# Kernel optimization log

Measured on AMD Instinct MI355X. Metric: run time of the kernel, lower is better.

The kernel has to match this reference:

```python
"""Hybrid bidirectional encoder layer (Hymba-style parallel head groups) applied to two request batches with shared weights.

Layer: x += W_out [DiffAttn(h) || AxialGQA(h)],  h = RMSNorm(x) @ W_in (one combined projection)
       x += PEER(RMSNorm(x))   (product-key retrieval of single-neuron experts)
Output: final RMSNorm.
Inputs : x_prompt (BATCH, SEQ, D_MODEL), x_sample (DEC_BATCH, DEC_SEQ, D_MODEL), weights.
Outputs: (y_prompt (BATCH, SEQ, D_MODEL), y_sample (DEC_BATCH, DEC_SEQ, D_MODEL)).
"""
import math
import jax, jax.numpy as jnp
from jax import lax

D_MODEL = 1024
BATCH = 2
SEQ = 8192
DEPTH = 1
DEC_BATCH = 4
DEC_SEQ = 8192

D_MIX = D_MODEL
A_HEADS = 4
A_DIM = 64
A_VDIM = 2 * A_DIM
B_HEADS = 8
B_KV_HEADS = 2
B_DIM = 64
B_GROUP = B_HEADS // B_KV_HEADS
A_Q_COLS = A_HEADS * 2 * A_DIM
A_K_COLS = A_HEADS * 2 * A_DIM
A_V_COLS = A_HEADS * A_VDIM
B_Q_COLS = B_HEADS * B_DIM
B_KV_COLS = B_KV_HEADS * B_DIM
OFF_AK = A_Q_COLS
OFF_AV = OFF_AK + A_K_COLS
OFF_BQ = OFF_AV + A_V_COLS
OFF_BK = OFF_BQ + B_Q_COLS
OFF_BV = OFF_BK + B_KV_COLS
IN_COLS = OFF_BV + B_KV_COLS
A_OUT = A_HEADS * A_VDIM
B_OUT = B_HEADS * B_DIM
ROPE_THETA = 10000.0
GRID_W = 64
Q_BLOCK = 128
NORM_EPS = 1e-6
PEER_HEADS = 8
PEER_N_KEYS = 128
PEER_N_EXPERTS = PEER_N_KEYS * PEER_N_KEYS
PEER_D_QUERY = 256
PEER_D_HALF = PEER_D_QUERY // 2
PEER_TOPK = 16
PEER_BLOCK = 128


def rms_norm(x, w):
    xf = x.astype(jnp.float32)
    xf = xf * lax.rsqrt(jnp.mean(xf * xf, axis=-1, keepdims=True) + NORM_EPS)
    return (xf * w.astype(jnp.float32)).astype(x.dtype)


def rope_tables(pos, dim):
    inv = ROPE_THETA ** (-jnp.arange(0, dim, 2, dtype=jnp.float32) / dim)
    ang = pos[:, None] * inv[None, :]
    ang = jnp.concatenate([ang, ang], axis=-1)
    return jnp.cos(ang), jnp.sin(ang)


def apply_rope(x, cos, sin):
    half = x.shape[-1] // 2
    xf = x.astype(jnp.float32)
    rot = jnp.concatenate([-xf[..., half:], xf[..., :half]], axis=-1)
    return (xf * cos[None, :, None, :] + rot * sin[None, :, None, :]).astype(x.dtype)


def apply_axial_rope(x, cos_r, sin_r, cos_c, sin_c):
    half = x.shape[-1] // 2
    return jnp.concatenate([apply_rope(x[..., :half], cos_r, sin_r),
                            apply_rope(x[..., half:], cos_c, sin_c)], axis=-1)


def to_qblocks(t):
    b, s = t.shape[:2]
    return jnp.moveaxis(t.reshape(b, s // Q_BLOCK, Q_BLOCK, *t.shape[2:]), 1, 0)


def from_qblocks(o):
    nb, b, q = o.shape[:3]
    return jnp.moveaxis(o, 0, 1).reshape(b, nb * q, *o.shape[3:])


def diff_attention(q1, q2, k1, k2, v, lam):
    scale = A_DIM ** -0.5

    def block(qs):
        qb1, qb2 = qs
        a1 = jax.nn.softmax(jnp.einsum('bqhd,bkhd->bhqk', qb1, k1).astype(jnp.float32) * scale, axis=-1)
        a2 = jax.nn.softmax(jnp.einsum('bqhd,bkhd->bhqk', qb2, k2).astype(jnp.float32) * scale, axis=-1)
        attn = (a1 - lam * a2).astype(v.dtype)
        return jnp.einsum('bhqk,bkhe->bqhe', attn, v)

    return from_qblocks(lax.map(block, (to_qblocks(q1), to_qblocks(q2))))


def gqa_attention(q, k, v):
    b, s = q.shape[:2]
    scale = B_DIM ** -0.5
    qg = q.reshape(b, s, B_KV_HEADS, B_GROUP, B_DIM)

    def block(qb):
        p = jax.nn.softmax(jnp.einsum('bqgrd,bkgd->bgrqk', qb, k).astype(jnp.float32) * scale, axis=-1)
        return jnp.einsum('bgrqk,bkgd->bqgrd', p.astype(v.dtype), v)

    out = from_qblocks(lax.map(block, to_qblocks(qg)))
    return out.reshape(b, s, B_OUT)


def peer_ffn(xn, wq, keys, u, v):
    b, s, d = xn.shape
    xt = xn.reshape((b * s) // PEER_BLOCK, PEER_BLOCK, d)

    def block(xb):
        q = (xb @ wq).reshape(PEER_BLOCK, PEER_HEADS, 2, PEER_D_HALF)
        sc = jnp.einsum('thcd,hcnd->thcn', q, keys).astype(jnp.float32)
        s1, i1 = lax.top_k(sc[:, :, 0], PEER_TOPK)
        s2, i2 = lax.top_k(sc[:, :, 1], PEER_TOPK)
        cand_s = (s1[..., :, None] + s2[..., None, :]).reshape(PEER_BLOCK, PEER_HEADS, PEER_TOPK * PEER_TOPK)
        cand_i = (i1[..., :, None] * PEER_N_KEYS + i2[..., None, :]).reshape(PEER_BLOCK, PEER_HEADS, PEER_TOPK * PEER_TOPK)
        top_s, pos = lax.top_k(cand_s, PEER_TOPK)
        idx = jnp.take_along_axis(cand_i, pos, axis=-1)
        g = jax.nn.softmax(top_s, axis=-1)
        act = jax.nn.gelu(jnp.einsum('thkd,td->thk', u[idx], xb).astype(jnp.float32), approximate=False)
        w = (g * act).astype(xb.dtype)
        return jnp.einsum('thk,thkd->td', w, v[idx])

    return lax.map(block, xt).reshape(b, s, d)


def encoder_layer(x, layer_idx, tables, attn_norm, w_in, lambda_q1, lambda_k1, lambda_q2, lambda_k2,
                  subln_w, q_norm_w, k_norm_w, w_out, ffn_norm, peer_wq, peer_keys, peer_u, peer_v):
    cos_a, sin_a, cos_r, sin_r, cos_c, sin_c = tables
    b, s, _ = x.shape
    lambda_init = 0.8 - 0.6 * math.exp(-0.3 * (layer_idx + 1))

    h = rms_norm(x, attn_norm)
    proj = h @ w_in
    qa = proj[..., :OFF_AK].reshape(b, s, A_HEADS, 2, A_DIM)
    ka = proj[..., OFF_AK:OFF_AV].reshape(b, s, A_HEADS, 2, A_DIM)
    va = proj[..., OFF_AV:OFF_BQ].reshape(b, s, A_HEADS, A_VDIM)
    qa1 = apply_rope(qa[..., 0, :], cos_a, sin_a)
    qa2 = apply_rope(qa[..., 1, :], cos_a, sin_a)
    ka1 = apply_rope(ka[..., 0, :], cos_a, sin_a)
    ka2 = apply_rope(ka[..., 1, :], cos_a, sin_a)
    lam = (jnp.exp(jnp.sum(lambda_q1.astype(jnp.float32) * lambda_k1.astype(jnp.float32)))
           - jnp.exp(jnp.sum(lambda_q2.astype(jnp.float32) * lambda_k2.astype(jnp.float32)))
           + lambda_init)
    out_a = diff_attention(qa1, qa2, ka1, ka2, va, lam)
    out_a = (rms_norm(out_a, subln_w) * (1.0 - lambda_init)).reshape(b, s, A_OUT)
    qb = proj[..., OFF_BQ:OFF_BK].reshape(b, s, B_HEADS, B_DIM)
    kb = proj[..., OFF_BK:OFF_BV].reshape(b, s, B_KV_HEADS, B_DIM)
    vb = proj[..., OFF_BV:].reshape(b, s, B_KV_HEADS, B_DIM)
    qb = apply_axial_rope(rms_norm(qb, q_norm_w), cos_r, sin_r, cos_c, sin_c)
    kb = apply_axial_rope(rms_norm(kb, k_norm_w), cos_r, sin_r, cos_c, sin_c)
    out_b = gqa_attention(qb, kb, vb)
    x = x + jnp.concatenate([out_a, out_b], axis=-1) @ w_out
    x = x + peer_ffn(rms_norm(x, ffn_norm), peer_wq, peer_keys, peer_u, peer_v)
    return x


def encoder_forward(x, attn_norm, w_in, lambda_q1, lambda_k1, lambda_q2, lambda_k2, subln_w,
                    q_norm_w, k_norm_w, w_out, ffn_norm, peer_wq, peer_keys, peer_u, peer_v, final_norm):
    s = x.shape[1]
    rows = s // GRID_W
    t = jnp.arange(s, dtype=jnp.float32)
    row = jnp.broadcast_to(jnp.arange(rows, dtype=jnp.float32)[:, None], (rows, GRID_W)).reshape(s)
    col = jnp.broadcast_to(jnp.arange(GRID_W, dtype=jnp.float32)[None, :], (rows, GRID_W)).reshape(s)
    cos_a, sin_a = rope_tables(t, A_DIM)
    cos_r, sin_r = rope_tables(row, B_DIM // 2)
    cos_c, sin_c = rope_tables(col, B_DIM // 2)
    tables = (cos_a, sin_a, cos_r, sin_r, cos_c, sin_c)
    for i in range(DEPTH):
        x = encoder_layer(x, i, tables, attn_norm[i], w_in[i], lambda_q1[i], lambda_k1[i], lambda_q2[i],
                          lambda_k2[i], subln_w[i], q_norm_w[i], k_norm_w[i], w_out[i], ffn_norm[i],
                          peer_wq[i], peer_keys[i], peer_u[i], peer_v[i])
    return rms_norm(x, final_norm)


def setup_inputs(seed: int = 0) -> dict:
    key = jax.random.key(seed)
    ks = jax.random.split(key, 19)
    f32 = jnp.float32

    def nrm(k, shape, scale):
        return jax.random.normal(k, shape, dtype=f32) * scale

    def gain(k, shape):
        return 1.0 + 0.01 * jax.random.normal(k, shape, dtype=f32)

    return {
        "x_prompt": nrm(ks[0], (BATCH, SEQ, D_MODEL), 1.0),
        "x_sample": nrm(ks[1], (DEC_BATCH, DEC_SEQ, D_MODEL), 1.0),
        "attn_norm": gain(ks[2], (DEPTH, D_MODEL)),
        "w_in": nrm(ks[3], (DEPTH, D_MODEL, IN_COLS), D_MODEL ** -0.5),
        "lambda_q1": nrm(ks[4], (DEPTH, A_DIM), 0.1),
        "lambda_k1": nrm(ks[5], (DEPTH, A_DIM), 0.1),
        "lambda_q2": nrm(ks[6], (DEPTH, A_DIM), 0.1),
        "lambda_k2": nrm(ks[7], (DEPTH, A_DIM), 0.1),
        "subln_w": gain(ks[8], (DEPTH, A_VDIM)),
        "q_norm_w": gain(ks[9], (DEPTH, B_DIM)),
        "k_norm_w": gain(ks[10], (DEPTH, B_DIM)),
        "w_out": nrm(ks[11], (DEPTH, D_MIX, D_MODEL), D_MIX ** -0.5),
        "ffn_norm": gain(ks[12], (DEPTH, D_MODEL)),
        "peer_wq": nrm(ks[13], (DEPTH, D_MODEL, PEER_HEADS * PEER_D_QUERY), D_MODEL ** -0.5),
        "peer_keys": nrm(ks[14], (DEPTH, PEER_HEADS, 2, PEER_N_KEYS, PEER_D_HALF), PEER_D_HALF ** -0.5),
        "peer_u": nrm(ks[15], (DEPTH, PEER_N_EXPERTS, D_MODEL), D_MODEL ** -0.5),
        "peer_v": nrm(ks[16], (DEPTH, PEER_N_EXPERTS, D_MODEL), (PEER_HEADS * PEER_TOPK) ** -0.5),
        "final_norm": gain(ks[17], (D_MODEL,)),
    }


def reference(x_prompt, x_sample, attn_norm, w_in, lambda_q1, lambda_k1, lambda_q2, lambda_k2, subln_w,
              q_norm_w, k_norm_w, w_out, ffn_norm, peer_wq, peer_keys, peer_u, peer_v, final_norm):
    y_prompt = encoder_forward(x_prompt, attn_norm, w_in, lambda_q1, lambda_k1, lambda_q2, lambda_k2, subln_w,
                               q_norm_w, k_norm_w, w_out, ffn_norm, peer_wq, peer_keys, peer_u, peer_v, final_norm)
    y_sample = encoder_forward(x_sample, attn_norm, w_in, lambda_q1, lambda_k1, lambda_q2, lambda_k2, subln_w,
                               q_norm_w, k_norm_w, w_out, ffn_norm, peer_wq, peer_keys, peer_u, peer_v, final_norm)
    return (y_prompt, y_sample)
```

## Files before the change

### kernel.hip

```cpp
#define PEER_NB 2
#define PEER_NBU 2
#include <hip/hip_runtime.h>
#include <hip/hip_bf16.h>
#include <hip/hip_cooperative_groups.h>
#include <cstdio>
#include <cstdint>
#include <math.h>
namespace cg = cooperative_groups;

constexpr int D = 1024, M = 49152, MP = 16384, SEQ = 8192, NCOL = 2304, NSEQ = 6;
constexpr float EPS = 1e-6f;
constexpr float LAMBDA_INIT = 0.35550906759f;
constexpr float C2 = 0.125f * 1.4426950408889634f;
constexpr int NEXP = 16384;

constexpr size_t MiB = 1u << 20;
constexpr size_t WS_WIN = 0, WS_WOUT = 5 * MiB, WS_WK = 8 * MiB, WS_ROPEA = 12 * MiB, WS_ROPER = 14 * MiB, WS_ROPEC = 14 * MiB + 65536, WS_CTL = 15 * MiB, WS_BAR = 15 * MiB + 65536;
constexpr size_t WS_U16 = 16 * MiB, WS_V16 = 48 * MiB, WS_XN = 80 * MiB  ;
constexpr size_t WS_QA = 176 * MiB, WS_KA = 224 * MiB, WS_VA = 272 * MiB, WS_QB = 320 * MiB, WS_KB = 368 * MiB, WS_VB = 380 * MiB;
constexpr size_t WS_X1B = 176 * MiB  ;
constexpr size_t WS_TKI = 392 * MiB, WS_TKS = 416 * MiB, WS_WG = 440 * MiB, WS_END = 464 * MiB;

__device__ __forceinline__ const float* xrow(const float* xp, const float* xs, int m) { return m < MP ? xp + (size_t)m * D : xs + (size_t)(m - MP) * D; }
template <int CTRL> __device__ __forceinline__ float dppf(float v) { return __uint_as_float((unsigned)__builtin_amdgcn_update_dpp(0, (int)__float_as_uint(v), CTRL, 0xF, 0xF, true)); }
__device__ __forceinline__ float swap_add32(float a, float b) { auto r = __builtin_amdgcn_permlane32_swap(__float_as_uint(a), __float_as_uint(b), false, false); return __uint_as_float(r[0]) + __uint_as_float(r[1]); }
__device__ __forceinline__ float swap_add16(float a, float b) { auto r = __builtin_amdgcn_permlane16_swap(__float_as_uint(a), __float_as_uint(b), false, false); return __uint_as_float(r[0]) + __uint_as_float(r[1]); }
__device__ __forceinline__ float row16_sum(float v) { v += dppf<0xB1>(v); v += dppf<0x4E>(v); v += dppf<0x141>(v); v += dppf<0x140>(v); return v; }
__device__ __forceinline__ float row16_max(float v) { v = fmaxf(v, dppf<0xB1>(v)); v = fmaxf(v, dppf<0x4E>(v)); v = fmaxf(v, dppf<0x141>(v)); v = fmaxf(v, dppf<0x140>(v)); return v; }
__device__ __forceinline__ float wave_sum(float v) { v = row16_sum(v); v = swap_add16(v, v); return swap_add32(v, v); }
namespace pg8 {
#define PG8_LAS __attribute__((address_space(3)))
typedef unsigned short bf16_t;
typedef short bf16x8 __attribute__((ext_vector_type(8)));
typedef float f32x4 __attribute__((ext_vector_type(4)));
typedef unsigned u32x4 __attribute__((ext_vector_type(4)));
constexpr int BM = 256, BK = 64, HALF = 128, HTB = HALF * BK * 2  , STAGE_BYTES = 8 * HTB, NXCD = 8, WGM = 8;

__host__ __device__ __forceinline__ int lds_byte(int r, int c) { const int st = (r >> 4) * 2 + (c >> 5), rr = r & 15, cc = c & 31, ob = rr * 64 + cc * 2; return st * 1024 + (ob ^ (((ob >> 9) & 1) << 5)); }
__host__ __device__ __forceinline__ void stage_rc(int b, int& R, int& C) { const int st = b / 1024, sb = b % 1024, swz = sb ^ (((sb >> 9) & 1) << 5); R = (st >> 1) * 16 + swz / 64; C = (st & 1) * 32 + (swz % 64) / 2; }
__host__ __device__ __forceinline__ int perm32(int rho) { const int n = rho >> 4, i = rho & 15; return 8 * (i >> 2) + 4 * n + (i & 3); }

struct Unit { int pm, pn; };
struct Gemm { const bf16_t* A; const bf16_t* Bt; int M, N, K; };

struct StaticOrder {
    int nM, nN, nwg, G, c;
    __host__ __device__ void init(int M, int N, int G_, int c_) { nM = M / BM; nN = N / BM; nwg = nM * nN; G = G_; c = c_; }
    __host__ __device__ bool next(int i, Unit& u) const {
        const long L = (long)i * G + c; if (L >= nwg) return false;
        int wgid = (int)L; { const int q = nwg / NXCD, r = nwg % NXCD, xcd = wgid % NXCD, off = wgid / NXCD; wgid = (xcd < r ? xcd * (q + 1) : r * (q + 1) + (xcd - r) * q) + off; }
        const int nig = WGM * nN, gid = wgid / nig, fm = gid * WGM, gsz = (nM - fm) < WGM ? (nM - fm) : WGM;
        u.pm = fm + ((wgid % nig) % gsz); u.pn = (wgid % nig) / gsz; return true;
    }
    __device__ __forceinline__ void a_ready(const Unit&) const {}
    __device__ __forceinline__ void done(const Unit&) const {}
};

__device__ __forceinline__ unsigned cvt_pk_bf16(float lo, float hi) { unsigned r; asm volatile("v_cvt_pk_bf16_f32 %0, %1, %2" : "=v"(r) : "v"(lo), "v"(hi)); return r; }
typedef float f32x2 __attribute__((ext_vector_type(2)));
__device__ __forceinline__ f32x2 gelu_pk(f32x2 v) {
    const f32x2 av = __builtin_elementwise_abs(v), d = av * 0.2316418882f + 1.0f;
    f32x2 t; t.x = __builtin_amdgcn_rcpf(d.x); t.y = __builtin_amdgcn_rcpf(d.y);
    f32x2 q = t * 0.5307027145f + (-0.7265760135f); q = q * t + 0.7107068705f; q = q * t + (-0.142248368f); q = q * t + 0.127414796f; q = q * t;
    const f32x2 s = (v * v) * (-0.72134752044f);
    f32x2 e; e.x = __builtin_amdgcn_exp2f(s.x); e.y = __builtin_amdgcn_exp2f(s.y);
    const f32x2 m = v * (q * e), r = v - m;
    f32x2 o; o.x = v.x < 0.f ? m.x : r.x; o.y = v.y < 0.f ? m.y : r.y; return o;
}

template <int ACT  > struct EpiBf16 {
    static constexpr bool PERM = true, AFTER_DRAIN = false; static_assert(ACT == 0 || ACT == 1, "EpiBf16: ACT is 0 (none) or 1 (gelu_pk)");
    bf16_t* O; int ldc; const float* bias; int split_cols; size_t split_stride; float scale0;
    __device__ __forceinline__ void operator()(const f32x4 (&acc)[2][2][4][2], const Unit& u, int wr, int wc, int fr, int fq) const {
        const int row0 = u.pm * BM + wr * 64 + fr; int colt = u.pn * BM; bf16_t* base = O;
        float sc = 1.f; if (split_cols) { const int t = colt / split_cols; base += (size_t)t * split_stride; colt -= t * split_cols; if (t == 0) sc = scale0; }
        const int col0 = colt + wc * 32 + 8 * fq, bcol0 = u.pn * BM + wc * 32 + 8 * fq;
        f32x4 bv[2][2];
#pragma unroll
        for (int bj = 0; bj < 2; ++bj)
#pragma unroll
            for (int n = 0; n < 2; ++n) bv[bj][n] = bias ? *(const f32x4*)(bias + bcol0 + bj * HALF + 4 * n) : (f32x4){0.f, 0.f, 0.f, 0.f};
#pragma unroll
        for (int ai = 0; ai < 2; ++ai)
#pragma unroll
            for (int m = 0; m < 4; ++m) { bf16_t* rowp = base + (size_t)(row0 + ai * HALF + m * 16) * ldc + col0;
#pragma unroll
                for (int bj = 0; bj < 2; ++bj) { f32x4 v0 = acc[ai][bj][m][0] + bv[bj][0], v1 = acc[ai][bj][m][1] + bv[bj][1];
                    if (ACT == 1) { f32x2 a = gelu_pk((f32x2){v0[0], v0[1]}), b = gelu_pk((f32x2){v0[2], v0[3]}), c = gelu_pk((f32x2){v1[0], v1[1]}), d = gelu_pk((f32x2){v1[2], v1[3]});
                        v0 = (f32x4){a.x, a.y, b.x, b.y}; v1 = (f32x4){c.x, c.y, d.x, d.y}; }
                    v0 = v0 * sc; v1 = v1 * sc; u32x4 w; w.x = cvt_pk_bf16(v0[0], v0[1]); w.y = cvt_pk_bf16(v0[2], v0[3]); w.z = cvt_pk_bf16(v1[0], v1[1]); w.w = cvt_pk_bf16(v1[2], v1[3]);
                    *(u32x4*)(rowp + bj * HALF) = w; } }
    }
};
typedef float f32x2g __attribute__((ext_vector_type(2)));
typedef unsigned u32x2 __attribute__((ext_vector_type(2)));
#ifdef GQA_DEBUG_BUILD
constexpr bool GQA_BF16 = true;
#else
constexpr bool GQA_BF16 = false;
#endif
__host__ __device__ __forceinline__ int win_col_of_slot(int pn, int j) {
    const int bj = j >> 7, wc = (j >> 5) & 3, s = j & 31;
    const int base = 256 * pn + 64 * wc;
    const bool axial = (base >= 1536 && base < 2176);
    return axial ? base + 32 * (s >> 4) + 16 * bj + (s & 15) : base + 32 * bj + s;
}
__host__ __device__ __forceinline__ int win_slot_of_col(int n) {
    const int pn = n >> 8, cw = n & 255, wc = cw >> 6, dd = cw & 63;
    const int base = 256 * pn + 64 * wc;
    const bool axial = (base >= 1536 && base < 2176);
    int bj, s;
    if (axial) { const int r = dd >> 5; bj = (dd >> 4) & 1; s = 16 * r + (dd & 15); } else { bj = dd >> 5; s = dd & 31; }
    return 256 * pn + 128 * bj + 32 * wc + s;
}
struct EpiProj {
    static constexpr bool PERM = true, AFTER_DRAIN = false;
    bf16_t *QA, *KA, *VA, *QB, *KB, *VB;
    const f32x2g *ropeA, *ropeR, *ropeC; const float *qnw, *knw;
    unsigned char *Q8, *K8, *V8T;
    static __device__ __forceinline__ unsigned pk8(float x0, float x1, float x2, float x3) { int w = 0; w = __builtin_amdgcn_cvt_pk_fp8_f32(x0, x1, w, false); w = __builtin_amdgcn_cvt_pk_fp8_f32(x2, x3, w, true); return (unsigned)w; }
    __device__ __forceinline__ void operator()(const f32x4 (&acc)[2][2][4][2], const Unit& u, int wr, int wc, int fr, int fq) const {
        const int pn = u.pn;
        int kind, pitch, chunk; bf16_t* dst;
        if (pn < 2) { kind = 0; dst = QA; pitch = 512; chunk = (pn & 1) * 4 + wc; }
        else if (pn < 4) { kind = 1; dst = KA; pitch = 512; chunk = (pn & 1) * 4 + wc; }
        else if (pn < 6) { kind = 2; dst = VA; pitch = 512; chunk = (pn & 1) * 4 + wc; }
        else if (pn < 8) { kind = 3; dst = QB; pitch = 512; chunk = (pn & 1) * 4 + wc; }
        else if (wc < 2) { kind = 4; dst = KB; pitch = 128; chunk = wc; }
        else { kind = 2; dst = VB; pitch = 128; chunk = wc - 2; }
        const float qs = (kind == 0) ? C2 : (kind == 3 && !GQA_BF16) ? 1.4426950408889634f : (kind == 3) ? C2 : 1.0f;
        float wa[8], wb[8];
        if (kind >= 3) { const float* nw = (kind == 3) ? qnw : knw; const int d0 = 32 * (fq >> 1) + 8 * (fq & 1);
#pragma unroll
            for (int e = 0; e < 8; ++e) { wa[e] = nw[d0 + e]; wb[e] = nw[d0 + 16 + e]; } }
#pragma unroll
        for (int ai = 0; ai < 2; ++ai)
#pragma unroll
            for (int m = 0; m < 4; ++m) {
                const int row = u.pm * BM + ai * HALF + wr * 64 + m * 16 + fr, t = row & (SEQ - 1);
                float a[8], b[8];
#pragma unroll
                for (int e = 0; e < 8; ++e) { a[e] = acc[ai][0][m][e >> 2][e & 3]; b[e] = acc[ai][1][m][e >> 2][e & 3]; }
                if (kind != 2) {
                    const f32x2g* tb;
                    if (kind < 2) tb = ropeA + t * 32 + 8 * fq;
                    else {
                        float ss = 0.f;
#pragma unroll
                        for (int e = 0; e < 8; ++e) ss += a[e] * a[e] + b[e] * b[e];
                        ss += __shfl_xor(ss, 16); ss += __shfl_xor(ss, 32);
                        const float rstd = 1.0f / sqrtf(ss * (1.0f / 64.0f) + EPS);
#pragma unroll
                        for (int e = 0; e < 8; ++e) { a[e] *= rstd * wa[e]; b[e] *= rstd * wb[e]; }
                        tb = ((fq >> 1) == 0 ? ropeR + (t >> 6) * 16 : ropeC + (t & 63) * 16) + 8 * (fq & 1);
                    }
#pragma unroll
                    for (int e = 0; e < 8; ++e) { const f32x2g cs = tb[e]; const float oa = a[e] * cs.x - b[e] * cs.y, ob = b[e] * cs.x + a[e] * cs.y; a[e] = oa * qs; b[e] = ob * qs; }
                }
                if (pn >= 6) {
                    const float f8s = (GQA_BF16 && kind == 3) ? 8.0f : 1.0f;
                    if (kind != 2) {
                        unsigned char* p8 = ((kind == 3) ? Q8 : K8) + ((size_t)chunk * M + row) * 64 + 8 * fq;
                        u32x2 wa8, wb8;
                        wa8.x = pk8(a[0] * f8s, a[1] * f8s, a[2] * f8s, a[3] * f8s); wa8.y = pk8(a[4] * f8s, a[5] * f8s, a[6] * f8s, a[7] * f8s);
                        wb8.x = pk8(b[0] * f8s, b[1] * f8s, b[2] * f8s, b[3] * f8s); wb8.y = pk8(b[4] * f8s, b[5] * f8s, b[6] * f8s, b[7] * f8s);
                        *(u32x2*)p8 = wa8; *(u32x2*)(p8 + 32) = wb8;
                    } else {
                        const int k6 = row & 63;
                        unsigned char* p8 = V8T + (((size_t)chunk * (M / 64) + (row >> 6)) * 64 + 8 * fq) * 64 + 32 * ((k6 >> 2) & 1) + 16 * (k6 >> 5) + 4 * ((k6 >> 3) & 3) + (k6 & 3);
                        const unsigned wa0 = pk8(a[0], a[1], a[2], a[3]), wa1 = pk8(a[4], a[5], a[6], a[7]), wb0 = pk8(b[0], b[1], b[2], b[3]), wb1 = pk8(b[4], b[5], b[6], b[7]);
#pragma unroll
                        for (int e = 0; e < 4; ++e) { p8[e * 64] = (unsigned char)(wa0 >> (8 * e)); p8[(4 + e) * 64] = (unsigned char)(wa1 >> (8 * e));
                                                      p8[(32 + e) * 64] = (unsigned char)(wb0 >> (8 * e)); p8[(36 + e) * 64] = (unsigned char)(wb1 >> (8 * e)); }
                    }
                    if (!GQA_BF16) continue;
                }
                bf16_t* p = dst + (size_t)row * pitch + chunk * 64 + 8 * fq;
                u32x4 w0, w1;
                w0.x = cvt_pk_bf16(a[0], a[1]); w0.y = cvt_pk_bf16(a[2], a[3]); w0.z = cvt_pk_bf16(a[4], a[5]); w0.w = cvt_pk_bf16(a[6], a[7]);
                w1.x = cvt_pk_bf16(b[0], b[1]); w1.y = cvt_pk_bf16(b[2], b[3]); w1.z = cvt_pk_bf16(b[4], b[5]); w1.w = cvt_pk_bf16(b[6], b[7]);
                *(u32x4*)p = w0; *(u32x4*)(p + 32) = w1;
            }
    }
};
struct EpiResid {
    static constexpr bool PERM = true, AFTER_DRAIN = false;
    const float *xp, *xs; float* X1; bf16_t* X1B;
    __device__ __forceinline__ void operator()(const f32x4 (&acc)[2][2][4][2], const Unit& u, int wr, int wc, int fr, int fq) const {
#pragma unroll
        for (int ai = 0; ai < 2; ++ai)
#pragma unroll
            for (int m = 0; m < 4; ++m) {
                const int row = u.pm * BM + ai * HALF + wr * 64 + m * 16 + fr;
                const float* xr = xrow(xp, xs, row);
#pragma unroll
                for (int bj = 0; bj < 2; ++bj) {
                    const int col = u.pn * BM + bj * HALF + wc * 32 + 8 * fq;
                    const f32x4 x0 = *(const f32x4*)(xr + col), x1v = *(const f32x4*)(xr + col + 4);
                    const f32x4 v0 = acc[ai][bj][m][0] + x0, v1 = acc[ai][bj][m][1] + x1v;
                    u32x4 w; w.x = cvt_pk_bf16(v0[0], v0[1]); w.y = cvt_pk_bf16(v0[2], v0[3]); w.z = cvt_pk_bf16(v1[0], v1[1]); w.w = cvt_pk_bf16(v1[2], v1[3]);
                    *(u32x4*)(X1B + (size_t)row * D + col) = w;
                }
            }
    }
};
struct OneUnit { Unit u;
    __host__ __device__ bool next(int i, Unit& o) const { if (i != 0) return false; o = u; return true; }
    __device__ __forceinline__ void a_ready(const Unit&) const {}
    __device__ __forceinline__ void done(const Unit&) const {}
};
__device__ __forceinline__ unsigned f2key(float f) { const unsigned u = __float_as_uint(f); return u ^ ((u >> 31) ? 0xFFFFFFFFu : 0x80000000u); }
__device__ __forceinline__ float key2f(unsigned k) { return __uint_as_float((k & 0x80000000u) ? (k ^ 0x80000000u) : ~k); }
__device__ __forceinline__ unsigned umax_(unsigned a, unsigned b) { return a > b ? a : b; }
__device__ __forceinline__ unsigned umin_(unsigned a, unsigned b) { return a < b ? a : b; }
#define CE(i, j) { const unsigned a_ = k[i], b_ = k[j]; k[i] = umax_(a_, b_); k[j] = umin_(a_, b_); }
__device__ __forceinline__ void sort16_desc(unsigned (&k)[16]) {
    CE(0,1) CE(2,3) CE(0,2) CE(1,3) CE(1,2) CE(4,5) CE(6,7) CE(4,6) CE(5,7) CE(5,6) CE(0,4) CE(2,6) CE(2,4) CE(1,5) CE(3,7) CE(3,5) CE(1,2) CE(3,4) CE(5,6) CE(8,9) CE(10,11) CE(8,10) CE(9,11) CE(9,10) CE(12,13) CE(14,15) CE(12,14) CE(13,15) CE(13,14) CE(8,12) CE(10,14) CE(10,12) CE(9,13) CE(11,15) CE(11,13) CE(9,10) CE(11,12) CE(13,14) CE(0,8) CE(4,12) CE(4,8) CE(2,10) CE(6,14) CE(6,10) CE(2,4) CE(6,8) CE(10,12) CE(1,9) CE(5,13) CE(5,9) CE(3,11) CE(7,15) CE(7,11) CE(3,5) CE(7,9) CE(11,13) CE(1,2) CE(3,4) CE(5,6) CE(7,8) CE(9,10) CE(11,12) CE(13,14)
}
#undef CE
__device__ __forceinline__ void merge16_desc(unsigned (&t)[16], const unsigned (&g)[16]) {
#pragma unroll
    for (int i = 0; i < 16; ++i) t[i] = umax_(t[i], g[15 - i]);
#pragma unroll
    for (int st = 8; st > 0; st >>= 1)
#pragma unroll
        for (int i = 0; i < 16; ++i) { const int l = i ^ st; if (l > i) { const unsigned a = t[i], b = t[l]; t[i] = umax_(a, b); t[l] = umin_(a, b); } }
}
struct EpiTopK {
    static constexpr bool PERM = false, AFTER_DRAIN = true;
    static constexpr int RP = 132, SC_BYTES = 256 * RP * 4, L1_OFF = SC_BYTES;
    int* tki; float* tks;
    __device__ __forceinline__ void fused(f32x4 (&acc)[2][2][4][2], const Unit& u, int wr, int wc, int fr, int fq, PG8_LAS unsigned char* lds, int wid, int lane) const {
        PG8_LAS float* sc = (PG8_LAS float*)lds;
        PG8_LAS unsigned* l1 = (PG8_LAS unsigned*)(lds + L1_OFF);
        const int tid = wid * 64 + lane, h = u.pn;
#pragma unroll
        for (int ai = 0; ai < 2; ++ai) {
#pragma unroll
            for (int m = 0; m < 4; ++m)
#pragma unroll
                for (int bj = 0; bj < 2; ++bj)
#pragma unroll
                    for (int n = 0; n < 2; ++n)
#pragma unroll
                        for (int j = 0; j < 4; ++j) sc[(bj * 128 + wc * 32 + n * 16 + fq * 4 + j) * RP + wr * 64 + m * 16 + fr] = acc[ai][bj][m][n][j];
            __syncthreads();
            {
                const int row = tid & 127, c = (tid >> 7) & 1, hh = tid >> 8;
                unsigned T[16], G[16];
                PG8_LAS const float* scp = sc + (c * 128 + 64 * hh) * RP + row;
                const unsigned tag0 = (unsigned)(127 - 64 * hh);
#pragma unroll
                for (int i = 0; i < 16; ++i) T[i] = (f2key(scp[i * RP]) & ~127u) | (tag0 - (unsigned)i);
                sort16_desc(T);
#pragma unroll 1
                for (int g = 1; g < 4; ++g) {
#pragma unroll
                    for (int i = 0; i < 16; ++i) G[i] = (f2key(scp[(g * 16 + i) * RP]) & ~127u) | (tag0 - (unsigned)(g * 16 + i));
                    sort16_desc(G); merge16_desc(T, G);
                }
                __syncthreads();
                PG8_LAS unsigned* hl = (PG8_LAS unsigned*)lds;
#pragma unroll
                for (int i = 0; i < 16; ++i) hl[(hh * 16 + i) * 256 + c * 128 + row] = T[i];
            }
            __syncthreads();
            if (tid < 256) {
                const int row = tid & 127, c = tid >> 7;
                PG8_LAS const unsigned* hl = (PG8_LAS const unsigned*)lds;
                unsigned A[16], B[16];
#pragma unroll
                for (int i = 0; i < 16; ++i) { A[i] = hl[i * 256 + c * 128 + row]; B[i] = hl[(16 + i) * 256 + c * 128 + row]; }
                merge16_desc(A, B);
#pragma unroll
                for (int i = 0; i < 16; ++i) l1[i * 256 + c * 128 + row] = A[i];
            }
            __syncthreads();
            if (tid < 256) {
                const int row = tid & 127, hw = tid >> 7;
                float fa[16], fb[16];
#pragma unroll
                for (int i = 0; i < 16; ++i) { fa[i] = key2f(l1[i * 256 + row] & ~127u); fb[i] = key2f(l1[i * 256 + 128 + row] & ~127u); }
                unsigned T[16], G[16];
                if (hw == 0) { T[0] = (f2key(fa[0] + fb[0]) & ~255u) | 0u; T[1] = (f2key(fa[0] + fb[1]) & ~255u) | 1u; T[2] = (f2key(fa[0] + fb[2]) & ~255u) | 2u; T[3] = (f2key(fa[0] + fb[3]) & ~255u) | 3u; T[4] = (f2key(fa[0] + fb[4]) & ~255u) | 4u; T[5] = (f2key(fa[0] + fb[5]) & ~255u) | 5u; T[6] = (f2key(fa[0] + fb[6]) & ~255u) | 6u; T[7] = (f2key(fa[0] + fb[7]) & ~255u) | 7u; T[8] = (f2key(fa[0] + fb[8]) & ~255u) | 8u; T[9] = (f2key(fa[0] + fb[9]) & ~255u) | 9u; T[10] = (f2key(fa[0] + fb[10]) & ~255u) | 10u; T[11] = (f2key(fa[0] + fb[11]) & ~255u) | 11u; T[12] = (f2key(fa[0] + fb[12]) & ~255u) | 12u; T[13] = (f2key(fa[0] + fb[13]) & ~255u) | 13u; T[14] = (f2key(fa[0] + fb[14]) & ~255u) | 14u; T[15] = (f2key(fa[0] + fb[15]) & ~255u) | 15u; G[0] = (f2key(fa[4] + fb[0]) & ~255u) | 64u; G[1] = (f2key(fa[4] + fb[1]) & ~255u) | 65u; G[2] = (f2key(fa[4] + fb[2]) & ~255u) | 66u; G[3] = (f2key(fa[5] + fb[0]) & ~255u) | 80u; G[4] = (f2key(fa[5] + fb[1]) & ~255u) | 81u; G[5] = (f2key(fa[6] + fb[0]) & ~255u) | 96u; G[6] = (f2key(fa[6] + fb[1]) & ~255u) | 97u; G[7] = (f2key(fa[7] + fb[0]) & ~255u) | 112u; G[8] = (f2key(fa[7] + fb[1]) & ~255u) | 113u; G[9] = 0u; G[10] = 0u; G[11] = 0u; G[12] = 0u; G[13] = 0u; G[14] = 0u; G[15] = 0u; }
                else { T[0] = (f2key(fa[1] + fb[0]) & ~255u) | 16u; T[1] = (f2key(fa[1] + fb[1]) & ~255u) | 17u; T[2] = (f2key(fa[1] + fb[2]) & ~255u) | 18u; T[3] = (f2key(fa[1] + fb[3]) & ~255u) | 19u; T[4] = (f2key(fa[1] + fb[4]) & ~255u) | 20u; T[5] = (f2key(fa[1] + fb[5]) & ~255u) | 21u; T[6] = (f2key(fa[1] + fb[6]) & ~255u) | 22u; T[7] = (f2key(fa[1] + fb[7]) & ~255u) | 23u; T[8] = (f2key(fa[2] + fb[0]) & ~255u) | 32u; T[9] = (f2key(fa[2] + fb[1]) & ~255u) | 33u; T[10] = (f2key(fa[2] + fb[2]) & ~255u) | 34u; T[11] = (f2key(fa[2] + fb[3]) & ~255u) | 35u; T[12] = (f2key(fa[2] + fb[4]) & ~255u) | 36u; T[13] = (f2key(fa[3] + fb[0]) & ~255u) | 48u; T[14] = (f2key(fa[3] + fb[1]) & ~255u) | 49u; T[15] = (f2key(fa[3] + fb[2]) & ~255u) | 50u; G[0] = (f2key(fa[3] + fb[3]) & ~255u) | 51u; G[1] = (f2key(fa[8] + fb[0]) & ~255u) | 128u; G[2] = (f2key(fa[9] + fb[0]) & ~255u) | 144u; G[3] = (f2key(fa[10] + fb[0]) & ~255u) | 160u; G[4] = (f2key(fa[11] + fb[0]) & ~255u) | 176u; G[5] = (f2key(fa[12] + fb[0]) & ~255u) | 192u; G[6] = (f2key(fa[13] + fb[0]) & ~255u) | 208u; G[7] = (f2key(fa[14] + fb[0]) & ~255u) | 224u; G[8] = (f2key(fa[15] + fb[0]) & ~255u) | 240u; G[9] = 0u; G[10] = 0u; G[11] = 0u; G[12] = 0u; G[13] = 0u; G[14] = 0u; G[15] = 0u; }
                sort16_desc(T); sort16_desc(G); merge16_desc(T, G);
                PG8_LAS unsigned* l2 = (PG8_LAS unsigned*)lds;
#pragma unroll
                for (int i = 0; i < 16; ++i) l2[(hw * 16 + i) * 128 + row] = T[i];
            }
            __syncthreads();
            if (tid < 256) {
                const int row = tid & 127, hw = tid >> 7;
                PG8_LAS const unsigned* l2 = (PG8_LAS const unsigned*)lds;
                unsigned T[16], G[16];
#pragma unroll
                for (int i = 0; i < 16; ++i) { T[i] = l2[i * 128 + row]; G[i] = l2[(16 + i) * 128 + row]; }
                merge16_desc(T, G);
                const size_t o = ((size_t)(u.pm * BM + ai * HALF + row) * 8 + h) * 16;
#pragma unroll
                for (int k = 0; k < 16; ++k) if ((k >> 3) == hw) {
                    const unsigned code = T[k] & 255u; const int i = code >> 4, j = code & 15;
                    const int i1 = 127 - (int)(l1[i * 256 + row] & 127u), i2 = 127 - (int)(l1[j * 256 + 128 + row] & 127u);
                    tki[o + k] = i1 * 128 + i2; tks[o + k] = key2f(T[k] & ~255u);
                }
            }
            __syncthreads();
        }
    }
};
template <class Epi, class Sched, bool ALIGN_EPI = false, bool SP2 = false>
__device__ __forceinline__ void gemm_phase(PG8_LAS unsigned char* lds, const Gemm g, const Sched& S, const Epi& E) {
    const int tid = threadIdx.x, wid = __builtin_amdgcn_readfirstlane(tid >> 6), lane = tid & 63, wr = wid >> 2, wc = wid & 3, fr = lane & 15, fq = lane >> 4;
    const int K = g.K, nt = K / BK;
    unsigned voffA[2], voffB[2];
#pragma unroll
    for (int i = 0; i < 2; ++i) { int R, C; stage_rc(tid * 16 + i * 8192, R, C); const int Rb = Epi::PERM ? ((R & ~31) + perm32(R & 31)) : R;
        voffA[i] = (unsigned)(R * K + C) * 2u; voffB[i] = (unsigned)(Rb * K + C) * 2u; }
    const size_t kstep = (size_t)(BK * 2);
    const size_t hstep = (size_t)HALF * K * 2;
    const size_t tstep = 2 * hstep;
    const unsigned ldsw = (unsigned)wid * 1024u;
    const int aoff = lds_byte(wr * 64 + fr, fq * 8), boff = lds_byte(wc * 32 + fr, fq * 8);
#define PG8_SA(b, h) (((b) * 2 + (h)) * HTB)
#define PG8_SB(b, h) ((4 + (b) * 2 + (h)) * HTB)
#define PG8_STAGE(bufoff, gbase, voff) do { _Pragma("unroll") for (int _i = 0; _i < 2; ++_i) \
        __builtin_amdgcn_global_load_lds((const unsigned*)((const char*)(gbase) + (voff)[_i]), (PG8_LAS unsigned*)(lds + (bufoff) + ldsw + _i * 8192), 16, 0, 0); } while (0)
#define PG8_LDA(dst, b, h) do { _Pragma("unroll") for (int m = 0; m < 4; ++m) _Pragma("unroll") for (int k = 0; k < 2; ++k) dst[m][k] = *(const PG8_LAS bf16x8*)(lds + PG8_SA(b, h) + aoff + m * 2048 + k * 1024); } while (0)
#define PG8_LDB(dst, b, h) do { _Pragma("unroll") for (int n = 0; n < 2; ++n) _Pragma("unroll") for (int k = 0; k < 2; ++k) dst[n][k] = *(const PG8_LAS bf16x8*)(lds + PG8_SB(b, h) + boff + n * 2048 + k * 1024); } while (0)
#define PG8_MMA(ai, bj, At, Bt) do { __builtin_amdgcn_s_setprio(1); _Pragma("unroll") for (int m = 0; m < 4; ++m) _Pragma("unroll") for (int n = 0; n < 2; ++n) _Pragma("unroll") for (int k = 0; k < 2; ++k) \
        acc[ai][bj][m][n] = __builtin_amdgcn_mfma_f32_16x16x32_bf16(Bt[n][k], At[m][k], acc[ai][bj][m][n], 0, 0, 0); __builtin_amdgcn_s_setprio(0); } while (0)
#define PG8_WAIT_V(n) asm volatile("s_waitcnt vmcnt(" #n ")" ::: "memory")
#define PG8_WAIT_L(n) asm volatile("s_waitcnt lgkmcnt(" #n ")" ::: "memory")
#define PG8_BAR __builtin_amdgcn_s_barrier()
#define PG8_SCHED __builtin_amdgcn_sched_barrier(0)
    Unit cur, nxt; int ui = 0;
    if (!S.next(0, cur)) return;
    f32x4 acc[2][2][4][2];
#pragma unroll
    for (int a = 0; a < 2; ++a)
#pragma unroll
        for (int b = 0; b < 2; ++b)
#pragma unroll
            for (int m = 0; m < 4; ++m)
#pragma unroll
                for (int n = 0; n < 2; ++n) acc[a][b][m][n] = (f32x4){0.f, 0.f, 0.f, 0.f};
    bf16x8 At[4][2], B0[2][2], B1[2][2];
    const char* cA = (const char*)g.A + (size_t)cur.pm * tstep; const char* cB = (const char*)g.Bt + (size_t)cur.pn * tstep;
    S.a_ready(cur);
    if constexpr (SP2) {
        PG8_STAGE(PG8_SB(0, 0), cB, voffB); PG8_STAGE(PG8_SB(0, 1), cB + hstep, voffB); PG8_STAGE(PG8_SA(0, 0), cA, voffA); PG8_STAGE(PG8_SA(0, 1), cA + hstep, voffA);
        if (wr == 1) PG8_BAR;
        PG8_WAIT_V(2); PG8_BAR;
        PG8_STAGE(PG8_SB(1, 0), cB + kstep, voffB); PG8_STAGE(PG8_SA(1, 0), cA + kstep, voffA); PG8_STAGE(PG8_SB(1, 1), cB + hstep + kstep, voffB);
        PG8_WAIT_V(6); PG8_BAR;
    } else {
        PG8_STAGE(PG8_SB(0, 0), cB, voffB); PG8_STAGE(PG8_SA(0, 0), cA, voffA); PG8_STAGE(PG8_SB(0, 1), cB + hstep, voffB); PG8_STAGE(PG8_SA(0, 1), cA + hstep, voffA);
        if (wr == 1) PG8_BAR;
        PG8_WAIT_V(4); PG8_BAR;
        PG8_STAGE(PG8_SB(1, 0), cB + kstep, voffB); PG8_STAGE(PG8_SA(1, 0), cA + kstep, voffA); PG8_STAGE(PG8_SB(1, 1), cB + hstep + kstep, voffB);
        PG8_WAIT_V(6); PG8_BAR;
    }
    for (;;) {
        const bool has_next = S.next(ui + 1, nxt);
        const char* nA = has_next ? (const char*)g.A + (size_t)nxt.pm * tstep : cA; const char* nB = has_next ? (const char*)g.Bt + (size_t)nxt.pn * tstep : cB;
        for (int t = 0; t < nt; t += 2) {
            const bool last = (t == nt - 2);
            const char* a1 = cA + (size_t)(t + 1) * kstep;
            const char* a2 = last ? nA : cA + (size_t)(t + 2) * kstep; const char* b2 = last ? nB : cB + (size_t)(t + 2) * kstep;
            const char* a3 = a2 + kstep; const char* b3 = b2 + kstep;
            if (last && has_next) S.a_ready(nxt);
            if constexpr (SP2) {
            PG8_LDB(B0, 0, 0); PG8_LDB(B1, 0, 1); PG8_SCHED; PG8_LDA(At, 0, 0); PG8_STAGE(PG8_SA(1, 1), a1 + hstep, voffA);
            PG8_WAIT_V(8); PG8_WAIT_L(0); PG8_BAR; PG8_MMA(0, 0, At, B0); PG8_MMA(0, 1, At, B1); PG8_BAR; PG8_SCHED;
            PG8_LDA(At, 0, 1); PG8_STAGE(PG8_SB(0, 0), b2, voffB); PG8_STAGE(PG8_SB(0, 1), b2 + hstep, voffB); PG8_STAGE(PG8_SA(0, 0), a2, voffA);
            PG8_WAIT_V(8); PG8_WAIT_L(0); PG8_BAR; PG8_MMA(1, 0, At, B0); PG8_MMA(1, 1, At, B1); PG8_BAR; PG8_SCHED;
            PG8_LDB(B0, 1, 0); PG8_LDB(B1, 1, 1); PG8_SCHED; PG8_LDA(At, 1, 0); PG8_STAGE(PG8_SA(0, 1), a2 + hstep, voffA);
            PG8_WAIT_V(8); PG8_WAIT_L(0); PG8_BAR; PG8_MMA(0, 0, At, B0); PG8_MMA(0, 1, At, B1); PG8_BAR; PG8_SCHED;
            PG8_LDA(At, 1, 1); PG8_STAGE(PG8_SB(1, 0), b3, voffB); PG8_STAGE(PG8_SB(1, 1), b3 + hstep, voffB); PG8_STAGE(PG8_SA(1, 0), a3, voffA);
            PG8_WAIT_V(8); PG8_WAIT_L(0); PG8_BAR; PG8_MMA(1, 0, At, B0); PG8_MMA(1, 1, At, B1); PG8_BAR; PG8_SCHED;
            } else {
            PG8_LDB(B0, 0, 0); PG8_SCHED; PG8_LDA(At, 0, 0); PG8_STAGE(PG8_SA(1, 1), a1 + hstep, voffA);
            PG8_WAIT_L(8); PG8_BAR; PG8_WAIT_L(0); PG8_MMA(0, 0, At, B0); PG8_BAR; PG8_SCHED;
            PG8_LDB(B1, 0, 1); PG8_STAGE(PG8_SB(0, 0), b2, voffB);
            PG8_BAR; PG8_WAIT_L(0); PG8_MMA(0, 1, At, B1); PG8_BAR;
            PG8_LDA(At, 0, 1); PG8_STAGE(PG8_SA(0, 0), a2, voffA);
            PG8_BAR; PG8_WAIT_L(0); PG8_MMA(1, 0, At, B0); PG8_BAR; PG8_SCHED;
            PG8_STAGE(PG8_SB(0, 1), b2 + hstep, voffB);
            PG8_WAIT_V(6); PG8_BAR; PG8_MMA(1, 1, At, B1); PG8_BAR;
            PG8_LDB(B0, 1, 0); PG8_SCHED; PG8_LDA(At, 1, 0); PG8_STAGE(PG8_SA(0, 1), a2 + hstep, voffA);
            PG8_WAIT_L(8); PG8_BAR; PG8_WAIT_L(0); PG8_MMA(0, 0, At, B0); PG8_BAR; PG8_SCHED;
            PG8_LDB(B1, 1, 1); PG8_STAGE(PG8_SB(1, 0), b3, voffB);
            PG8_BAR; PG8_WAIT_L(0); PG8_MMA(0, 1, At, B1); PG8_BAR;
            PG8_LDA(At, 1, 1); PG8_STAGE(PG8_SA(1, 0), a3, voffA);
            PG8_BAR; PG8_WAIT_L(0); PG8_MMA(1, 0, At, B0); PG8_BAR; PG8_SCHED;
            PG8_STAGE(PG8_SB(1, 1), b3 + hstep, voffB);
            PG8_WAIT_V(6); PG8_BAR; PG8_MMA(1, 1, At, B1); PG8_BAR;
            }
        }
        if constexpr (ALIGN_EPI) { if (wr == 0) PG8_BAR; }
        if constexpr (!Epi::AFTER_DRAIN) { E(acc, cur, wr, wc, fr, fq); S.done(cur); }
        if (!has_next) break;
#pragma unroll
        for (int a = 0; a < 2; ++a)
#pragma unroll
            for (int b = 0; b < 2; ++b)
#pragma unroll
                for (int m = 0; m < 4; ++m)
#pragma unroll
                    for (int n = 0; n < 2; ++n) acc[a][b][m][n] = (f32x4){0.f, 0.f, 0.f, 0.f};
        cur = nxt; cA = nA; cB = nB; ++ui;
        if constexpr (ALIGN_EPI) { if (wr == 1) PG8_BAR; }
    }
    PG8_WAIT_V(0);
    if constexpr (!ALIGN_EPI) { if (wr == 0) PG8_BAR; }
    PG8_BAR;
    if constexpr (Epi::AFTER_DRAIN) { E.fused(acc, cur, wr, wc, fr, fq, lds, wid, lane); S.done(cur); }
#undef PG8_SA
#undef PG8_SB
#undef PG8_STAGE
#undef PG8_LDA
#undef PG8_LDB
#undef PG8_MMA
#undef PG8_WAIT_V
#undef PG8_WAIT_L
#undef PG8_BAR
#undef PG8_SCHED
}
}
namespace attn {
typedef unsigned short bf16_t;
using bf16x8 = __attribute__((ext_vector_type(8))) short;
using s16x4 = __attribute__((ext_vector_type(4))) short;
using f32x16 = __attribute__((ext_vector_type(16))) float;
using f32x4 = __attribute__((ext_vector_type(4))) float;
using u32x4 = __attribute__((ext_vector_type(4))) unsigned;
typedef __attribute__((address_space(3))) const char* lds_cptr;
typedef __attribute__((address_space(3))) char* lds_ptr;
typedef short v4i16_t __attribute__((ext_vector_type(4)));
typedef float f32x2_t __attribute__((ext_vector_type(2))); typedef __bf16 bf16x2_t __attribute__((ext_vector_type(2)));
constexpr int NT = SEQ / 64;
constexpr int LDS_WSF = 9 * 16384;
constexpr int ATTN_LDS_BYTES = LDS_WSF + 8 * 256;
__device__ __forceinline__ int crow(int r, int hi) { return (r & 3) + 8 * (r >> 2) + 4 * hi; }
__device__ __forceinline__ unsigned cvtpk_s(float lo, float hi) { f32x2_t v = {lo, hi}; bf16x2_t b = __builtin_convertvector(v, bf16x2_t); return __builtin_bit_cast(unsigned, b); }
__device__ __forceinline__ void glds16(const void* gsrc, unsigned lds_dst) { unsigned keep;
    asm volatile("s_mov_b32 %0, m0\n\ts_mov_b32 m0, %2\n\ts_nop 0\n\tglobal_load_lds_dwordx4 %1, off\n\ts_mov_b32 m0, %0" : "=&s"(keep) : "v"(gsrc), "s"(lds_dst) : "memory"); }
__device__ __forceinline__ void glds16s(const void* sbase, unsigned voff, unsigned lds_dst) { unsigned keep;
    asm volatile("s_mov_b32 %0, m0\n\ts_mov_b32 m0, %3\n\ts_nop 0\n\tglobal_load_lds_dwordx4 %1, %2\n\ts_mov_b32 m0, %0" : "=&s"(keep) : "v"(voff), "s"(sbase), "s"(lds_dst) : "memory"); }
__device__ __forceinline__ s16x4 vtr(lds_cptr p) { return __builtin_bit_cast(s16x4, __builtin_amdgcn_ds_read_tr16_b64_v4i16((__attribute__((address_space(3))) v4i16_t*)p)); }
__device__ __forceinline__ float fadd_s(float a, float b) { float r; asm("v_add_f32_e32 %0, %1, %2" : "=v"(r) : "v"(a), "v"(b)); return r; }
__device__ __forceinline__ float bf2f(short s) { return __uint_as_float(((unsigned)(unsigned short)s) << 16); }
#define ATT_WAIT_BAR(N) asm volatile("s_waitcnt vmcnt(" #N ") lgkmcnt(0)\n\ts_barrier" ::: "memory")

struct UnitDesc {
    const bf16_t* Qw;
    const bf16_t* Kt; int KP;
    const bf16_t* Vt; int VP;
    bf16_t* Ow;
};

template <int DV>
__device__ __forceinline__ void attn_unit(const UnitDesc& U, char* shm, float lam, const float* subw) {
    constexpr int KCH = (DV == 64) ? 8 : 16, KS = KCH * 1024, ND = DV / 32, VS = ND * 4096, NPK = KCH / 8, NPV = ND / 2;
    constexpr int NKS = 4, VAH = 2, NVS = 4; constexpr int LDS_K = 0, LDS_V = NKS * KS;
    const int tid = threadIdx.x, lane = tid & 63, r32 = lane & 31, hi = lane >> 5; const int wid = __builtin_amdgcn_readfirstlane(tid >> 6);
    const unsigned lds0 = (unsigned)(uintptr_t)shm;
    const int map = (DV == 128) ? (wid >> 2) : 0;
    unsigned koff, voff; unsigned kdst[NPK], vdst[NPV];
    { const int key = 8 * wid + (lane >> 3), pp = lane & 7;
      koff = (unsigned)(key * U.KP + (pp ^ ((key >> 1) & 7)) * 8) * 2u; voff = (unsigned)(key * U.VP + ((((pp >> 2) ^ ((key >> 1) & 1)) << 2) + (pp & 3)) * 8) * 2u;
#pragma unroll
      for (int pc = 0; pc < NPK; ++pc) kdst[pc] = lds0 + LDS_K + pc * 8192 + wid * 1024;
#pragma unroll
      for (int pc = 0; pc < NPV; ++pc) vdst[pc] = lds0 + LDS_V + pc * 8192 + wid * 1024; }
#define DMA_K(t, slot) do { _Pragma("unroll") for (int pc_ = 0; pc_ < NPK; ++pc_) glds16s(U.Kt + (size_t)(t) * 64 * U.KP + pc_ * 64, koff, (unsigned)__builtin_amdgcn_readfirstlane(kdst[pc_] + (slot) * KS)); } while (0)
#define DMA_V(t, slot) do { _Pragma("unroll") for (int pc_ = 0; pc_ < NPV; ++pc_) glds16s(U.Vt + (size_t)(t) * 64 * U.VP + pc_ * 64, voff, (unsigned)__builtin_amdgcn_readfirstlane(vdst[pc_] + (slot) * VS)); } while (0)
    const lds_cptr shm3 = (lds_cptr)shm;
    lds_cptr kpb[4];
#pragma unroll
    for (int d0 = 0; d0 < 4; ++d0) kpb[d0] = shm3 + LDS_K + map * 8192 + r32 * 128 + (((2 * d0 + hi) ^ ((r32 >> 1) & 7)) << 4);
    lds_cptr vpb[2];
    { const int q4 = (lane & 15) >> 2, swz = (q4 >> 1) & 1;
#pragma unroll
      for (int h = 0; h < 2; ++h) vpb[h] = shm3 + LDS_V + (4 * hi + q4) * 128 + ((h ^ swz) << 6) + ((lane >> 4) & 1) * 32 + (lane & 3) * 8; }
    bf16x8 qr[4];
#pragma unroll
    for (int d0 = 0; d0 < 4; ++d0) qr[d0] = *reinterpret_cast<const bf16x8*>(U.Qw + (size_t)r32 * 512 + d0 * 16 + hi * 8);
    const f32x16 negm = f32x16{};
    f32x16 o[ND];
#pragma unroll
    for (int d = 0; d < ND; ++d) o[d] = f32x16{};
    f32x4 ls = {0.f, 0.f, 0.f, 0.f};
    const short one_ = (((lane >> 4) & 1) == ((lane & 15) >> 3)) ? (short)0x3F80 : (short)0;
    const bf16x8 onesb = {one_, one_, one_, one_, one_, one_, one_, one_};
    f32x16 p0, p1; u32x4 pw[4]; bf16x8 kf[8]; s16x4 vlo[4 * ND], vhi[4 * ND];
#define SBAR() __builtin_amdgcn_sched_barrier(0)
#define PIN(x) asm volatile("" : "+v"(x))
#define MF(a, b, c) __builtin_amdgcn_mfma_f32_32x32x16_bf16(a, b, c, 0, 0, 0)
#define EX(v) __builtin_amdgcn_exp2f(v)
#define MF16(a, b, c) __builtin_amdgcn_mfma_f32_16x16x32_bf16(a, b, c, 0, 0, 0)
#define VRD(i) do { vlo[i] = vtr(vpb[((i) % ND) & 1] + vo_ + (((i) % ND) >> 1) * 8192 + ((i) / ND) * 2048); vhi[i] = vtr(vpb[((i) % ND) & 1] + vo_ + (((i) % ND) >> 1) * 8192 + ((i) / ND) * 2048 + 1024); } while (0)
#define VFR(i) (bf16x8){vlo[i][0], vlo[i][1], vlo[i][2], vlo[i][3], vhi[i][0], vhi[i][1], vhi[i][2], vhi[i][3]}
#define KRD(j) do { kf[j] = *(const __attribute__((address_space(3))) bf16x8*)(kpb[(j) >> 1] + kn_ + ((j) & 1) * 4096); } while (0)
#define KRDC(j) do { kf[j] = *(const __attribute__((address_space(3))) bf16x8*)(kpb[(j) >> 1] + kc_ + ((j) & 1) * 4096); } while (0)
#define WB(n) do { if ((n) == 0) ATT_WAIT_BAR(0); else if ((n) == 1) ATT_WAIT_BAR(1); else if ((n) == 2) ATT_WAIT_BAR(2); else if ((n) == 3) ATT_WAIT_BAR(3); else if ((n) == 4) ATT_WAIT_BAR(4); else if ((n) == 5) ATT_WAIT_BAR(5); else ATT_WAIT_BAR(10); } while (0)
#define STEP64(t, GK, GV, GL, kq, k1, k3, vq, v3) do { SBAR(); \
    constexpr int vo_ = (vq) * VS, kc_ = (kq) * KS, kn_ = (k1) * KS; (void)kc_; (void)kn_; \
    VRD(0); SBAR(); p0 = MF(kf[0], qr[0], negm); SBAR(); \
    VRD(1); SBAR(); p1 = MF(kf[1], qr[0], negm); SBAR(); \
    VRD(2); SBAR(); p0 = MF(kf[2], qr[1], p0); SBAR(); \
    VRD(3); SBAR(); p1 = MF(kf[3], qr[1], p1); SBAR(); \
    VRD(4); SBAR(); p0 = MF(kf[4], qr[2], p0); SBAR(); \
    VRD(5); SBAR(); p1 = MF(kf[5], qr[2], p1); SBAR(); \
    VRD(6); SBAR(); p0 = MF(kf[6], qr[3], p0); SBAR(); \
    VRD(7); SBAR(); p1 = MF(kf[7], qr[3], p1); SBAR(); \
    if (GK) { DMA_K((t) + 3, k3); } if (GV) { DMA_V((t) + VAH, v3); } \
    if (GL) { KRD(0); } SBAR(); ls = MF16(__builtin_bit_cast(bf16x8, pw[0]), onesb, ls); o[0] = MF(__builtin_bit_cast(bf16x8, pw[0]), VFR(0), o[0]); p0[0] = EX(p0[0]); p0[1] = EX(p0[1]); p0[2] = EX(p0[2]); p0[3] = EX(p0[3]); PIN(p0); SBAR(); \
    if (GL) { KRD(1); } SBAR(); o[1] = MF(__builtin_bit_cast(bf16x8, pw[0]), VFR(1), o[1]); p0[4] = EX(p0[4]); p0[5] = EX(p0[5]); p0[6] = EX(p0[6]); p0[7] = EX(p0[7]); PIN(p0); SBAR(); \
    if (GL) { KRD(2); } SBAR(); ls = MF16(__builtin_bit_cast(bf16x8, pw[1]), onesb, ls); o[0] = MF(__builtin_bit_cast(bf16x8, pw[1]), VFR(2), o[0]); p0[8] = EX(p0[8]); p0[9] = EX(p0[9]); p0[10] = EX(p0[10]); p0[11] = EX(p0[11]); pw[0][0] = cvtpk_s(p0[0], p0[1]); pw[0][1] = cvtpk_s(p0[2], p0[3]); PIN(p0); PIN(pw[0]); SBAR(); \
    if (GL) { KRD(3); } SBAR(); o[1] = MF(__builtin_bit_cast(bf16x8, pw[1]), VFR(3), o[1]); p0[12] = EX(p0[12]); p0[13] = EX(p0[13]); p0[14] = EX(p0[14]); p0[15] = EX(p0[15]); pw[0][2] = cvtpk_s(p0[4], p0[5]); pw[0][3] = cvtpk_s(p0[6], p0[7]); PIN(p0); PIN(pw[0]); SBAR(); \
    if (GL) { KRD(4); } SBAR(); ls = MF16(__builtin_bit_cast(bf16x8, pw[2]), onesb, ls); o[0] = MF(__builtin_bit_cast(bf16x8, pw[2]), VFR(4), o[0]); p1[0] = EX(p1[0]); p1[1] = EX(p1[1]); p1[2] = EX(p1[2]); p1[3] = EX(p1[3]); pw[1][0] = cvtpk_s(p0[8], p0[9]); pw[1][1] = cvtpk_s(p0[10], p0[11]); PIN(p1); PIN(pw[1]); SBAR(); \
    if (GL) { KRD(5); } SBAR(); o[1] = MF(__builtin_bit_cast(bf16x8, pw[2]), VFR(5), o[1]); p1[4] = EX(p1[4]); p1[5] = EX(p1[5]); p1[6] = EX(p1[6]); p1[7] = EX(p1[7]); pw[1][2] = cvtpk_s(p0[12], p0[13]); pw[1][3] = cvtpk_s(p0[14], p0[15]); PIN(p1); PIN(pw[1]); SBAR(); \
    if (GL) { KRD(6); } SBAR(); ls = MF16(__builtin_bit_cast(bf16x8, pw[3]), onesb, ls); o[0] = MF(__builtin_bit_cast(bf16x8, pw[3]), VFR(6), o[0]); p1[8] = EX(p1[8]); p1[9] = EX(p1[9]); p1[10] = EX(p1[10]); p1[11] = EX(p1[11]); pw[2][0] = cvtpk_s(p1[0], p1[1]); pw[2][1] = cvtpk_s(p1[2], p1[3]); PIN(p1); PIN(pw[2]); SBAR(); \
    if (GL) { KRD(7); } SBAR(); o[1] = MF(__builtin_bit_cast(bf16x8, pw[3]), VFR(7), o[1]); p1[12] = EX(p1[12]); p1[13] = EX(p1[13]); p1[14] = EX(p1[14]); p1[15] = EX(p1[15]); pw[2][2] = cvtpk_s(p1[4], p1[5]); pw[2][3] = cvtpk_s(p1[6], p1[7]); PIN(p1); PIN(pw[2]); SBAR(); \
    pw[3][0] = cvtpk_s(p1[8], p1[9]); pw[3][1] = cvtpk_s(p1[10], p1[11]); pw[3][2] = cvtpk_s(p1[12], p1[13]); pw[3][3] = cvtpk_s(p1[14], p1[15]); SBAR(); \
  } while (0)
#define STEP128(t, GK, GV, GL, kq, k1, k3, vq, v3) do { SBAR(); \
    constexpr int vo_ = (vq) * VS, kc_ = (kq) * KS, kn_ = (k1) * KS; (void)kc_; (void)kn_; \
    SBAR(); p0 = MF(kf[0], qr[0], negm); SBAR(); \
    SBAR(); p1 = MF(kf[1], qr[0], negm); SBAR(); \
    SBAR(); p0 = MF(kf[2], qr[1], p0); SBAR(); \
    SBAR(); p1 = MF(kf[3], qr[1], p1); SBAR(); \
    VRD(0); SBAR(); p0 = MF(kf[4], qr[2], p0); SBAR(); \
    VRD(1); SBAR(); p1 = MF(kf[5], qr[2], p1); SBAR(); \
    VRD(2); SBAR(); p0 = MF(kf[6], qr[3], p0); SBAR(); \
    VRD(3); SBAR(); p1 = MF(kf[7], qr[3], p1); SBAR(); \
    if (GK) { DMA_K((t) + 3, k3); } if (GV) { DMA_V((t) + VAH, v3); } \
    VRD(4); SBAR(); ls = MF16(__builtin_bit_cast(bf16x8, pw[0]), onesb, ls); o[0] = MF(__builtin_bit_cast(bf16x8, pw[0]), VFR(0), o[0]); p0[0] = EX(p0[0]); p0[1] = EX(p0[1]); PIN(p0); SBAR(); \
    VRD(5); SBAR(); o[1] = MF(__builtin_bit_cast(bf16x8, pw[0]), VFR(1), o[1]); p0[2] = EX(p0[2]); p0[3] = EX(p0[3]); PIN(p0); SBAR(); \
    VRD(6); SBAR(); o[2] = MF(__builtin_bit_cast(bf16x8, pw[0]), VFR(2), o[2]); p0[4] = EX(p0[4]); p0[5] = EX(p0[5]); PIN(p0); SBAR(); \
    VRD(7); SBAR(); o[3] = MF(__builtin_bit_cast(bf16x8, pw[0]), VFR(3), o[3]); p0[6] = EX(p0[6]); p0[7] = EX(p0[7]); PIN(p0); SBAR(); \
    VRD(8); SBAR(); ls = MF16(__builtin_bit_cast(bf16x8, pw[1]), onesb, ls); o[0] = MF(__builtin_bit_cast(bf16x8, pw[1]), VFR(4), o[0]); p0[8] = EX(p0[8]); p0[9] = EX(p0[9]); pw[0][0] = cvtpk_s(p0[0], p0[1]); PIN(p0); PIN(pw[0]); SBAR(); \
    VRD(9); SBAR(); o[1] = MF(__builtin_bit_cast(bf16x8, pw[1]), VFR(5), o[1]); p0[10] = EX(p0[10]); p0[11] = EX(p0[11]); pw[0][1] = cvtpk_s(p0[2], p0[3]); PIN(p0); PIN(pw[0]); SBAR(); \
    VRD(10); SBAR(); o[2] = MF(__builtin_bit_cast(bf16x8, pw[1]), VFR(6), o[2]); p0[12] = EX(p0[12]); p0[13] = EX(p0[13]); pw[0][2] = cvtpk_s(p0[4], p0[5]); PIN(p0); PIN(pw[0]); SBAR(); \
    VRD(11); SBAR(); o[3] = MF(__builtin_bit_cast(bf16x8, pw[1]), VFR(7), o[3]); p0[14] = EX(p0[14]); p0[15] = EX(p0[15]); pw[0][3] = cvtpk_s(p0[6], p0[7]); PIN(p0); PIN(pw[0]); SBAR(); \
    VRD(12); if (GL) { KRD(0); } SBAR(); ls = MF16(__builtin_bit_cast(bf16x8, pw[2]), onesb, ls); o[0] = MF(__builtin_bit_cast(bf16x8, pw[2]), VFR(8), o[0]); p1[0] = EX(p1[0]); p1[1] = EX(p1[1]); pw[1][0] = cvtpk_s(p0[8], p0[9]); PIN(p1); PIN(pw[1]); SBAR(); \
    VRD(13); if (GL) { KRD(1); } SBAR(); o[1] = MF(__builtin_bit_cast(bf16x8, pw[2]), VFR(9), o[1]); p1[2] = EX(p1[2]); p1[3] = EX(p1[3]); pw[1][1] = cvtpk_s(p0[10], p0[11]); PIN(p1); PIN(pw[1]); SBAR(); \
    VRD(14); if (GL) { KRD(2); } SBAR(); o[2] = MF(__builtin_bit_cast(bf16x8, pw[2]), VFR(10), o[2]); p1[4] = EX(p1[4]); p1[5] = EX(p1[5]); pw[1][2] = cvtpk_s(p0[12], p0[13]); PIN(p1); PIN(pw[1]); SBAR(); \
    VRD(15); if (GL) { KRD(3); } SBAR(); o[3] = MF(__builtin_bit_cast(bf16x8, pw[2]), VFR(11), o[3]); p1[6] = EX(p1[6]); p1[7] = EX(p1[7]); pw[1][3] = cvtpk_s(p0[14], p0[15]); PIN(p1); PIN(pw[1]); SBAR(); \
    if (GL) { KRD(4); } SBAR(); ls = MF16(__builtin_bit_cast(bf16x8, pw[3]), onesb, ls); o[0] = MF(__builtin_bit_cast(bf16x8, pw[3]), VFR(12), o[0]); p1[8] = EX(p1[8]); p1[9] = EX(p1[9]); pw[2][0] = cvtpk_s(p1[0], p1[1]); PIN(p1); PIN(pw[2]); SBAR(); \
    if (GL) { KRD(5); } SBAR(); o[1] = MF(__builtin_bit_cast(bf16x8, pw[3]), VFR(13), o[1]); p1[10] = EX(p1[10]); p1[11] = EX(p1[11]); pw[2][1] = cvtpk_s(p1[2], p1[3]); PIN(p1); PIN(pw[2]); SBAR(); \
    if (GL) { KRD(6); } SBAR(); o[2] = MF(__builtin_bit_cast(bf16x8, pw[3]), VFR(14), o[2]); p1[12] = EX(p1[12]); p1[13] = EX(p1[13]); pw[2][2] = cvtpk_s(p1[4], p1[5]); PIN(p1); PIN(pw[2]); SBAR(); \
    if (GL) { KRD(7); } SBAR(); o[3] = MF(__builtin_bit_cast(bf16x8, pw[3]), VFR(15), o[3]); p1[14] = EX(p1[14]); p1[15] = EX(p1[15]); pw[2][3] = cvtpk_s(p1[6], p1[7]); PIN(p1); PIN(pw[2]); SBAR(); \
    pw[3][0] = cvtpk_s(p1[8], p1[9]); pw[3][1] = cvtpk_s(p1[10], p1[11]); pw[3][2] = cvtpk_s(p1[12], p1[13]); pw[3][3] = cvtpk_s(p1[14], p1[15]); SBAR(); \
  } while (0)
#define STEP64D(N0, N1, O0, O1, t, GK, GV, GL, kq, k1, k3, vq, v3) do { SBAR(); \
    constexpr int vo_ = (vq) * VS, kn_ = (k1) * KS; (void)kn_; \
    VRD(0); SBAR(); N0 = MF(kf[0], qr[0], negm); O1[0] = EX(O1[0]); O1[1] = EX(O1[1]); pw[1][2] = cvtpk_s(O0[12], O0[13]); PIN(pw[1]); PIN(O1); SBAR(); \
    VRD(1); SBAR(); N1 = MF(kf[1], qr[0], negm); O1[2] = EX(O1[2]); O1[3] = EX(O1[3]); pw[1][3] = cvtpk_s(O0[14], O0[15]); PIN(pw[1]); PIN(O1); SBAR(); \
    VRD(2); SBAR(); N0 = MF(kf[2], qr[1], N0); O1[4] = EX(O1[4]); O1[5] = EX(O1[5]); pw[2][0] = cvtpk_s(O1[0], O1[1]); PIN(pw[2]); PIN(O1); SBAR(); \
    VRD(3); SBAR(); N1 = MF(kf[3], qr[1], N1); O1[6] = EX(O1[6]); O1[7] = EX(O1[7]); pw[2][1] = cvtpk_s(O1[2], O1[3]); PIN(pw[2]); PIN(O1); SBAR(); \
    VRD(4); SBAR(); N0 = MF(kf[4], qr[2], N0); O1[8] = EX(O1[8]); O1[9] = EX(O1[9]); pw[2][2] = cvtpk_s(O1[4], O1[5]); PIN(pw[2]); PIN(O1); SBAR(); \
    VRD(5); SBAR(); N1 = MF(kf[5], qr[2], N1); O1[10] = EX(O1[10]); O1[11] = EX(O1[11]); pw[2][3] = cvtpk_s(O1[6], O1[7]); PIN(pw[2]); PIN(O1); SBAR(); \
    VRD(6); SBAR(); N0 = MF(kf[6], qr[3], N0); O1[12] = EX(O1[12]); O1[13] = EX(O1[13]); pw[3][0] = cvtpk_s(O1[8], O1[9]); PIN(pw[3]); PIN(O1); SBAR(); \
    VRD(7); SBAR(); N1 = MF(kf[7], qr[3], N1); O1[14] = EX(O1[14]); O1[15] = EX(O1[15]); pw[3][1] = cvtpk_s(O1[10], O1[11]); PIN(pw[3]); PIN(O1); SBAR(); \
    pw[3][2] = cvtpk_s(O1[12], O1[13]); pw[3][3] = cvtpk_s(O1[14], O1[15]); PIN(pw[3]); SBAR(); \
    if (GK) { DMA_K((t) + 3, k3); } if (GV) { DMA_V((t) + VAH, v3); } \
    if (GL) { KRD(0); } SBAR(); ls = MF16(__builtin_bit_cast(bf16x8, pw[0]), onesb, ls); o[0] = MF(__builtin_bit_cast(bf16x8, pw[0]), VFR(0), o[0]); N0[0] = EX(N0[0]); N0[1] = EX(N0[1]); PIN(N0); SBAR(); \
    if (GL) { KRD(1); } SBAR(); o[1] = MF(__builtin_bit_cast(bf16x8, pw[0]), VFR(1), o[1]); N0[2] = EX(N0[2]); N0[3] = EX(N0[3]); PIN(N0); SBAR(); \
    if (GL) { KRD(2); } SBAR(); ls = MF16(__builtin_bit_cast(bf16x8, pw[1]), onesb, ls); o[0] = MF(__builtin_bit_cast(bf16x8, pw[1]), VFR(2), o[0]); N0[4] = EX(N0[4]); N0[5] = EX(N0[5]); pw[0][0] = cvtpk_s(N0[0], N0[1]); PIN(pw[0]); PIN(N0); SBAR(); \
    if (GL) { KRD(3); } SBAR(); o[1] = MF(__builtin_bit_cast(bf16x8, pw[1]), VFR(3), o[1]); N0[6] = EX(N0[6]); N0[7] = EX(N0[7]); pw[0][1] = cvtpk_s(N0[2], N0[3]); PIN(pw[0]); PIN(N0); SBAR(); \
    if (GL) { KRD(4); } SBAR(); ls = MF16(__builtin_bit_cast(bf16x8, pw[2]), onesb, ls); o[0] = MF(__builtin_bit_cast(bf16x8, pw[2]), VFR(4), o[0]); N0[8] = EX(N0[8]); N0[9] = EX(N0[9]); pw[0][2] = cvtpk_s(N0[4], N0[5]); PIN(pw[0]); PIN(N0); SBAR(); \
    if (GL) { KRD(5); } SBAR(); o[1] = MF(__builtin_bit_cast(bf16x8, pw[2]), VFR(5), o[1]); N0[10] = EX(N0[10]); N0[11] = EX(N0[11]); pw[0][3] = cvtpk_s(N0[6], N0[7]); PIN(pw[0]); PIN(N0); SBAR(); \
    if (GL) { KRD(6); } SBAR(); ls = MF16(__builtin_bit_cast(bf16x8, pw[3]), onesb, ls); o[0] = MF(__builtin_bit_cast(bf16x8, pw[3]), VFR(6), o[0]); N0[12] = EX(N0[12]); N0[13] = EX(N0[13]); pw[1][0] = cvtpk_s(N0[8], N0[9]); PIN(pw[1]); PIN(N0); SBAR(); \
    if (GL) { KRD(7); } SBAR(); o[1] = MF(__builtin_bit_cast(bf16x8, pw[3]), VFR(7), o[1]); N0[14] = EX(N0[14]); N0[15] = EX(N0[15]); pw[1][1] = cvtpk_s(N0[10], N0[11]); PIN(pw[1]); PIN(N0); SBAR(); \
  } while (0)

    f32x16 pb0, pb1;
    DMA_K(0, 0); DMA_V(0, 0); DMA_K(1, 1); DMA_K(2, 2); DMA_V(1, 1);
    WB(2 * NPV + 2 * NPK);
    { const int kn_ = 0;
#pragma unroll
      for (int j = 0; j < 8; ++j) KRD(j); }
#pragma unroll
    for (int d0 = 0; d0 < 4; ++d0) {
        if (d0 == 0) { p0 = MF(kf[0], qr[0], negm); p1 = MF(kf[1], qr[0], negm); } else { p0 = MF(kf[2 * d0], qr[d0], p0); p1 = MF(kf[2 * d0 + 1], qr[d0], p1); } }
    if (DV == 64) {
#pragma unroll
      for (int r = 0; r < 16; ++r) p0[r] = EX(p0[r]);
#pragma unroll
      for (int w = 0; w < 6; ++w) pw[w >> 2][w & 3] = cvtpk_s(p0[2 * w], p0[2 * w + 1]);
    } else {
#pragma unroll
      for (int r = 0; r < 16; ++r) { p0[r] = EX(p0[r]); p1[r] = EX(p1[r]); }
#pragma unroll
      for (int w = 0; w < 8; ++w) { pw[w >> 2][w & 3] = cvtpk_s(p0[2 * w], p0[2 * w + 1]); pw[2 + (w >> 2)][w & 3] = cvtpk_s(p1[2 * w], p1[2 * w + 1]); } }
    WB(0);
    DMA_K(3, 3); DMA_V(VAH, 2);
    { const int kn_ = KS;
#pragma unroll
      for (int j = 0; j < 8; ++j) KRD(j); }
    WB(NPK + NPV);
    static_assert(DV == 64, "the generic body is instantiated for the GQA heads only (diff heads: attn_unit_d16)");
    for (int t = 1; t <= NT - 4; t += 4) {
        STEP64D(pb0, pb1, p0, p1, t, true, true, true, 1, 2, 0, 0, 3);     WB(NPK + NPV);
        STEP64D(p0, p1, pb0, pb1, t + 1, true, true, true, 2, 3, 1, 1, 0); WB(NPK + NPV);
        STEP64D(pb0, pb1, p0, p1, t + 2, true, true, true, 3, 0, 2, 2, 1); WB(NPK + NPV);
        STEP64D(p0, p1, pb0, pb1, t + 3, true, true, true, 0, 1, 3, 3, 2); WB(NPK + NPV);
    }
    STEP64D(pb0, pb1, p0, p1, NT - 3, false, true, true, 1, 2, 0, 0, 3);   WB(NPV);
    STEP64D(p0, p1, pb0, pb1, NT - 2, false, false, true, 2, 3, 1, 1, 0);  WB(0);
    STEP64D(pb0, pb1, p0, p1, NT - 1, false, false, false, 3, 0, 2, 2, 1); WB(0);
    if (DV == 64) {
#pragma unroll
      for (int r = 0; r < 16; ++r) pb1[r] = EX(pb1[r]);
      pw[1][2] = cvtpk_s(pb0[12], pb0[13]); pw[1][3] = cvtpk_s(pb0[14], pb0[15]);
#pragma unroll
      for (int w = 0; w < 8; ++w) pw[2 + (w >> 2)][w & 3] = cvtpk_s(pb1[2 * w], pb1[2 * w + 1]);
    }
    { constexpr int vo_ = 3 * VS;
#pragma unroll
      for (int i = 0; i < 4 * ND; ++i) { VRD(i); o[i % ND] = MF(__builtin_bit_cast(bf16x8, pw[i / ND]), VFR(i), o[i % ND]); }
#pragma unroll
      for (int ks = 0; ks < 4; ++ks) ls = MF16(__builtin_bit_cast(bf16x8, pw[ks]), onesb, ls); }
    int lane_e = lane; asm volatile("" : "+v"(lane_e));
    const int r32_e = lane_e & 31, hi_e = lane_e >> 5;
    float* wsf = (float*)(shm + LDS_WSF) + wid * 64;
    { const int c16 = lane_e & 15, rb = 4 * (lane_e >> 4);
      if ((c16 & 7) == 0) {
#pragma unroll
          for (int g = 0; g < 4; ++g) wsf[2 * c16 + rb + g] = ls[g]; } }
    asm volatile("s_waitcnt lgkmcnt(0)\n\ts_barrier" ::: "memory");
    float rli[16];
#pragma unroll
    for (int r = 0; r < 16; ++r) rli[r] = __builtin_amdgcn_rcpf(wsf[crow(r, hi_e)]);
    if (DV == 64) {
        bf16_t* stg = (bf16_t*)shm + wid * 2048;
#pragma unroll
        for (int r = 0; r < 16; ++r) { const int orow = crow(r, hi_e);
#pragma unroll
            for (int d0 = 0; d0 < ND; ++d0) stg[orow * 64 + d0 * 32 + r32_e] = (bf16_t)(cvtpk_s(o[d0][r] * rli[r], 0.f) & 0xffffu); }
        asm volatile("s_waitcnt lgkmcnt(0)" ::: "memory");
#pragma unroll
        for (int i = 0; i < 4; ++i) { const int row = i * 8 + (lane_e >> 3), ch = lane_e & 7; const u32x4 v = *(const u32x4*)(stg + row * 64 + ch * 8); *(u32x4*)(U.Ow + (size_t)row * D + ch * 8) = v; }
    } else {
        float* X = (float*)shm + (wid & 3) * 4096;
        if (wid >= 4) {
#pragma unroll
            for (int r = 0; r < 16; ++r) { const int orow = crow(r, hi_e);
#pragma unroll
                for (int d0 = 0; d0 < ND; ++d0) X[orow * 128 + d0 * 32 + r32_e] = o[d0][r] * rli[r] * lam; }
        }
        asm volatile("s_waitcnt lgkmcnt(0)\n\ts_barrier" ::: "memory");
        if (wid < 4) {
#pragma unroll
            for (int r = 0; r < 16; ++r) { const int orow = crow(r, hi_e);
#pragma unroll
                for (int d0 = 0; d0 < ND; ++d0) { const int a = orow * 128 + d0 * 32 + r32_e; X[a] = o[d0][r] * rli[r] - X[a]; } }
            asm volatile("s_waitcnt lgkmcnt(0)" ::: "memory");
            const int ch = lane_e & 15;
            const f32x4 w0 = *(const f32x4*)(subw + ch * 8), w1 = *(const f32x4*)(subw + ch * 8 + 4);
#pragma unroll
            for (int i = 0; i < 8; ++i) { const int row = i * 4 + (lane_e >> 4);
                const f32x4 v0 = *(const f32x4*)(X + row * 128 + ch * 8), v1 = *(const f32x4*)(X + row * 128 + ch * 8 + 4);
                float ss = v0[0] * v0[0] + v0[1] * v0[1] + v0[2] * v0[2] + v0[3] * v0[3] + v1[0] * v1[0] + v1[1] * v1[1] + v1[2] * v1[2] + v1[3] * v1[3];
                ss += __shfl_xor(ss, 1); ss += __shfl_xor(ss, 2); ss += __shfl_xor(ss, 4); ss += __shfl_xor(ss, 8);
                const float rs = (1.0f - LAMBDA_INIT) / sqrtf(ss * (1.0f / 128.0f) + EPS);
                u32x4 w; w.x = cvtpk_s(v0[0] * rs * w0[0], v0[1] * rs * w0[1]); w.y = cvtpk_s(v0[2] * rs * w0[2], v0[3] * rs * w0[3]);
                w.z = cvtpk_s(v1[0] * rs * w1[0], v1[1] * rs * w1[1]); w.w = cvtpk_s(v1[2] * rs * w1[2], v1[3] * rs * w1[3]);
                *(u32x4*)(U.Ow + (size_t)row * D + ch * 8) = w; }
        }
    }
    asm volatile("s_waitcnt lgkmcnt(0)\n\ts_barrier" ::: "memory");
#undef DMA_K
#undef DMA_V
#undef SBAR
#undef PIN
#undef MF
#undef EX
#undef MF16
#undef VRD
#undef VFR
#undef KRD
#undef KRDC
#undef WB
#undef STEP64
#undef STEP128
#undef STEP64D
}

__device__ __forceinline__ void attn_unit_d16(const UnitDesc& U, char* shm, float lam, const float* subw) {
    constexpr int KS = 16384, VS = 16384, NPK = 2, NPV = 2, NKS = 4, VAH = 2, LDS_K = 0, LDS_V = NKS * KS;
    typedef float f32x4v __attribute__((ext_vector_type(4)));
    const int tid = threadIdx.x, lane = tid & 63, c16 = lane & 15, g = lane >> 4; const int wid = __builtin_amdgcn_readfirstlane(tid >> 6);
    const unsigned lds0 = (unsigned)(uintptr_t)shm;
    const int map = wid >> 2;
    unsigned koff, voff; unsigned kdst[NPK], vdst[NPV];
    { const int key = 8 * wid + (lane >> 3), pp = lane & 7;
      koff = (unsigned)(key * U.KP + (pp ^ ((key >> 1) & 7)) * 8) * 2u; voff = (unsigned)(key * U.VP + ((((pp >> 1) ^ ((key >> 1) & 3)) << 1) + (pp & 1)) * 8) * 2u;
#pragma unroll
      for (int pc = 0; pc < NPK; ++pc) kdst[pc] = lds0 + LDS_K + pc * 8192 + wid * 1024;
#pragma unroll
      for (int pc = 0; pc < NPV; ++pc) vdst[pc] = lds0 + LDS_V + pc * 8192 + wid * 1024; }
#define DMA_K(t, slot) do { _Pragma("unroll") for (int pc_ = 0; pc_ < NPK; ++pc_) glds16s(U.Kt + (size_t)(t) * 64 * U.KP + pc_ * 64, koff, (unsigned)__builtin_amdgcn_readfirstlane(kdst[pc_] + (slot) * KS)); } while (0)
#define DMA_V(t, slot) do { _Pragma("unroll") for (int pc_ = 0; pc_ < NPV; ++pc_) glds16s(U.Vt + (size_t)(t) * 64 * U.VP + pc_ * 64, voff, (unsigned)__builtin_amdgcn_readfirstlane(vdst[pc_] + (slot) * VS)); } while (0)
    const lds_cptr shm3 = (lds_cptr)shm;
    lds_cptr kpb[2];
#pragma unroll
    for (int ds = 0; ds < 2; ++ds) kpb[ds] = shm3 + LDS_K + map * 8192 + c16 * 128 + (((4 * ds + g) ^ (c16 >> 1)) << 4);
    lds_cptr vpb[4];
    { const int q4 = c16 >> 2, p = c16 & 3, ko = 4 * g + q4, swz = (ko >> 1) & 3;
#pragma unroll
      for (int b = 0; b < 4; ++b) vpb[b] = shm3 + LDS_V + ko * 128 + ((b ^ swz) << 5) + p * 8; }
    bf16x8 qr[2][2];
#pragma unroll
    for (int qt = 0; qt < 2; ++qt)
#pragma unroll
        for (int ds = 0; ds < 2; ++ds) qr[qt][ds] = *reinterpret_cast<const bf16x8*>(U.Qw + (size_t)(16 * qt + c16) * 512 + 32 * ds + 8 * g);
    const f32x4v zero4 = {0.f, 0.f, 0.f, 0.f};
    f32x4v o[2][8], S[4][2], ls[2];
#pragma unroll
    for (int qt = 0; qt < 2; ++qt) { ls[qt] = zero4;
#pragma unroll
        for (int dt = 0; dt < 8; ++dt) o[qt][dt] = zero4; }
    const bf16x8 onesb = {(short)0x3F80, (short)0x3F80, (short)0x3F80, (short)0x3F80, (short)0x3F80, (short)0x3F80, (short)0x3F80, (short)0x3F80};
    u32x4 pa[2][2]; bf16x8 kf[4][2]; s16x4 vlo[16], vhi[16];
#define SBAR() __builtin_amdgcn_sched_barrier(0)
#define PIN(x) asm volatile("" : "+v"(x))
#define MF16(a, b, c) __builtin_amdgcn_mfma_f32_16x16x32_bf16(a, b, c, 0, 0, 0)
#define EX(v) __builtin_amdgcn_exp2f(v)
#define VRD16(f) do { vlo[f] = vtr(vpb[(f) & 3] + vo_ + (((f) >> 2) & 1) * 8192 + ((f) >> 3) * 4096); vhi[f] = vtr(vpb[(f) & 3] + vo_ + (((f) >> 2) & 1) * 8192 + ((f) >> 3) * 4096 + 2048); } while (0)
#define VFR16(f) (bf16x8){vlo[f][0], vlo[f][1], vlo[f][2], vlo[f][3], vhi[f][0], vhi[f][1], vhi[f][2], vhi[f][3]}
#define KRD16(j) do { kf[(j) >> 1][(j) & 1] = *(const __attribute__((address_space(3))) bf16x8*)(kpb[(j) & 1] + kn_ + ((j) >> 1) * 2048); } while (0)
#define STEP_D16(t, GK, GV, GL, kq, k1, k3, vq, v3) do { SBAR(); \
    constexpr int vo_ = (vq) * VS, kn_ = (k1) * KS; (void)kn_; \
    SBAR(); S[0][0] = MF16(kf[0][0], qr[0][0], zero4); SBAR(); \
    SBAR(); S[0][0] = MF16(kf[0][1], qr[0][1], S[0][0]); SBAR(); \
    SBAR(); S[0][1] = MF16(kf[0][0], qr[1][0], zero4); SBAR(); \
    SBAR(); S[0][1] = MF16(kf[0][1], qr[1][1], S[0][1]); SBAR(); \
    SBAR(); S[1][0] = MF16(kf[1][0], qr[0][0], zero4); SBAR(); \
    SBAR(); S[1][0] = MF16(kf[1][1], qr[0][1], S[1][0]); SBAR(); \
    SBAR(); S[1][1] = MF16(kf[1][0], qr[1][0], zero4); SBAR(); \
    SBAR(); S[1][1] = MF16(kf[1][1], qr[1][1], S[1][1]); SBAR(); \
    SBAR(); S[2][0] = MF16(kf[2][0], qr[0][0], zero4); SBAR(); \
    SBAR(); S[2][0] = MF16(kf[2][1], qr[0][1], S[2][0]); SBAR(); \
    VRD16(0); SBAR(); S[2][1] = MF16(kf[2][0], qr[1][0], zero4); SBAR(); \
    SBAR(); S[2][1] = MF16(kf[2][1], qr[1][1], S[2][1]); SBAR(); \
    VRD16(1); SBAR(); S[3][0] = MF16(kf[3][0], qr[0][0], zero4); SBAR(); \
    SBAR(); S[3][0] = MF16(kf[3][1], qr[0][1], S[3][0]); SBAR(); \
    VRD16(2); SBAR(); S[3][1] = MF16(kf[3][0], qr[1][0], zero4); SBAR(); \
    SBAR(); S[3][1] = MF16(kf[3][1], qr[1][1], S[3][1]); SBAR(); \
    if (GK) { DMA_K((t) + 3, k3); } if (GV) { DMA_V((t) + VAH, v3); } \
    VRD16(3); SBAR(); ls[0] = MF16(__builtin_bit_cast(bf16x8, pa[0][0]), onesb, ls[0]); o[0][0] = MF16(__builtin_bit_cast(bf16x8, pa[0][0]), VFR16(0), o[0][0]); S[0][0][0] = EX(S[0][0][0]); PIN(S[0][0]); SBAR(); \
    SBAR(); ls[1] = MF16(__builtin_bit_cast(bf16x8, pa[1][0]), onesb, ls[1]); o[1][0] = MF16(__builtin_bit_cast(bf16x8, pa[1][0]), VFR16(0), o[1][0]); S[0][0][1] = EX(S[0][0][1]); PIN(S[0][0]); SBAR(); \
    VRD16(4); SBAR(); o[0][1] = MF16(__builtin_bit_cast(bf16x8, pa[0][0]), VFR16(1), o[0][1]); S[0][0][2] = EX(S[0][0][2]); PIN(S[0][0]); SBAR(); \
    SBAR(); o[1][1] = MF16(__builtin_bit_cast(bf16x8, pa[1][0]), VFR16(1), o[1][1]); S[0][0][3] = EX(S[0][0][3]); PIN(S[0][0]); SBAR(); \
    VRD16(5); SBAR(); o[0][2] = MF16(__builtin_bit_cast(bf16x8, pa[0][0]), VFR16(2), o[0][2]); S[0][1][0] = EX(S[0][1][0]); PIN(S[0][1]); SBAR(); \
    SBAR(); o[1][2] = MF16(__builtin_bit_cast(bf16x8, pa[1][0]), VFR16(2), o[1][2]); S[0][1][1] = EX(S[0][1][1]); PIN(S[0][1]); SBAR(); \
    VRD16(6); SBAR(); o[0][3] = MF16(__builtin_bit_cast(bf16x8, pa[0][0]), VFR16(3), o[0][3]); S[0][1][2] = EX(S[0][1][2]); PIN(S[0][1]); SBAR(); \
    SBAR(); o[1][3] = MF16(__builtin_bit_cast(bf16x8, pa[1][0]), VFR16(3), o[1][3]); S[0][1][3] = EX(S[0][1][3]); PIN(S[0][1]); SBAR(); \
    VRD16(7); SBAR(); o[0][4] = MF16(__builtin_bit_cast(bf16x8, pa[0][0]), VFR16(4), o[0][4]); S[1][0][0] = EX(S[1][0][0]); PIN(S[1][0]); SBAR(); \
    SBAR(); o[1][4] = MF16(__builtin_bit_cast(bf16x8, pa[1][0]), VFR16(4), o[1][4]); S[1][0][1] = EX(S[1][0][1]); PIN(S[1][0]); SBAR(); \
    VRD16(8); SBAR(); o[0][5] = MF16(__builtin_bit_cast(bf16x8, pa[0][0]), VFR16(5), o[0][5]); S[1][0][2] = EX(S[1][0][2]); PIN(S[1][0]); SBAR(); \
    SBAR(); o[1][5] = MF16(__builtin_bit_cast(bf16x8, pa[1][0]), VFR16(5), o[1][5]); S[1][0][3] = EX(S[1][0][3]); PIN(S[1][0]); SBAR(); \
    VRD16(9); SBAR(); o[0][6] = MF16(__builtin_bit_cast(bf16x8, pa[0][0]), VFR16(6), o[0][6]); S[1][1][0] = EX(S[1][1][0]); PIN(S[1][1]); SBAR(); \
    SBAR(); o[1][6] = MF16(__builtin_bit_cast(bf16x8, pa[1][0]), VFR16(6), o[1][6]); S[1][1][1] = EX(S[1][1][1]); PIN(S[1][1]); SBAR(); \
    VRD16(10); SBAR(); o[0][7] = MF16(__builtin_bit_cast(bf16x8, pa[0][0]), VFR16(7), o[0][7]); S[1][1][2] = EX(S[1][1][2]); PIN(S[1][1]); SBAR(); \
    SBAR(); o[1][7] = MF16(__builtin_bit_cast(bf16x8, pa[1][0]), VFR16(7), o[1][7]); S[1][1][3] = EX(S[1][1][3]); PIN(S[1][1]); SBAR(); \
    VRD16(11); if (GL) { KRD16(0); } SBAR(); ls[0] = MF16(__builtin_bit_cast(bf16x8, pa[0][1]), onesb, ls[0]); o[0][0] = MF16(__builtin_bit_cast(bf16x8, pa[0][1]), VFR16(8), o[0][0]); S[2][0][0] = EX(S[2][0][0]); pa[0][0][0] = cvtpk_s(S[0][0][0], S[0][0][1]); PIN(S[2][0]); PIN(pa[0][0]); SBAR(); \
    SBAR(); ls[1] = MF16(__builtin_bit_cast(bf16x8, pa[1][1]), onesb, ls[1]); o[1][0] = MF16(__builtin_bit_cast(bf16x8, pa[1][1]), VFR16(8), o[1][0]); S[2][0][1] = EX(S[2][0][1]); pa[0][0][1] = cvtpk_s(S[0][0][2], S[0][0][3]); PIN(S[2][0]); PIN(pa[0][0]); SBAR(); \
    VRD16(12); if (GL) { KRD16(1); } SBAR(); o[0][1] = MF16(__builtin_bit_cast(bf16x8, pa[0][1]), VFR16(9), o[0][1]); S[2][0][2] = EX(S[2][0][2]); pa[0][0][2] = cvtpk_s(S[1][0][0], S[1][0][1]); PIN(S[2][0]); PIN(pa[0][0]); SBAR(); \
    SBAR(); o[1][1] = MF16(__builtin_bit_cast(bf16x8, pa[1][1]), VFR16(9), o[1][1]); S[2][0][3] = EX(S[2][0][3]); pa[0][0][3] = cvtpk_s(S[1][0][2], S[1][0][3]); PIN(S[2][0]); PIN(pa[0][0]); SBAR(); \
    VRD16(13); if (GL) { KRD16(2); } SBAR(); o[0][2] = MF16(__builtin_bit_cast(bf16x8, pa[0][1]), VFR16(10), o[0][2]); S[2][1][0] = EX(S[2][1][0]); pa[1][0][0] = cvtpk_s(S[0][1][0], S[0][1][1]); PIN(S[2][1]); PIN(pa[1][0]); SBAR(); \
    SBAR(); o[1][2] = MF16(__builtin_bit_cast(bf16x8, pa[1][1]), VFR16(10), o[1][2]); S[2][1][1] = EX(S[2][1][1]); pa[1][0][1] = cvtpk_s(S[0][1][2], S[0][1][3]); PIN(S[2][1]); PIN(pa[1][0]); SBAR(); \
    VRD16(14); if (GL) { KRD16(3); } SBAR(); o[0][3] = MF16(__builtin_bit_cast(bf16x8, pa[0][1]), VFR16(11), o[0][3]); S[2][1][2] = EX(S[2][1][2]); pa[1][0][2] = cvtpk_s(S[1][1][0], S[1][1][1]); PIN(S[2][1]); PIN(pa[1][0]); SBAR(); \
    SBAR(); o[1][3] = MF16(__builtin_bit_cast(bf16x8, pa[1][1]), VFR16(11), o[1][3]); S[2][1][3] = EX(S[2][1][3]); pa[1][0][3] = cvtpk_s(S[1][1][2], S[1][1][3]); PIN(S[2][1]); PIN(pa[1][0]); SBAR(); \
    VRD16(15); if (GL) { KRD16(4); } SBAR(); o[0][4] = MF16(__builtin_bit_cast(bf16x8, pa[0][1]), VFR16(12), o[0][4]); S[3][0][0] = EX(S[3][0][0]); PIN(S[3][0]); SBAR(); \
    SBAR(); o[1][4] = MF16(__builtin_bit_cast(bf16x8, pa[1][1]), VFR16(12), o[1][4]); S[3][0][1] = EX(S[3][0][1]); PIN(S[3][0]); SBAR(); \
    if (GL) { KRD16(5); } SBAR(); o[0][5] = MF16(__builtin_bit_cast(bf16x8, pa[0][1]), VFR16(13), o[0][5]); S[3][0][2] = EX(S[3][0][2]); PIN(S[3][0]); SBAR(); \
    SBAR(); o[1][5] = MF16(__builtin_bit_cast(bf16x8, pa[1][1]), VFR16(13), o[1][5]); S[3][0][3] = EX(S[3][0][3]); PIN(S[3][0]); SBAR(); \
    if (GL) { KRD16(6); } SBAR(); o[0][6] = MF16(__builtin_bit_cast(bf16x8, pa[0][1]), VFR16(14), o[0][6]); S[3][1][0] = EX(S[3][1][0]); PIN(S[3][1]); SBAR(); \
    SBAR(); o[1][6] = MF16(__builtin_bit_cast(bf16x8, pa[1][1]), VFR16(14), o[1][6]); S[3][1][1] = EX(S[3][1][1]); PIN(S[3][1]); SBAR(); \
    if (GL) { KRD16(7); } SBAR(); o[0][7] = MF16(__builtin_bit_cast(bf16x8, pa[0][1]), VFR16(15), o[0][7]); S[3][1][2] = EX(S[3][1][2]); PIN(S[3][1]); SBAR(); \
    SBAR(); o[1][7] = MF16(__builtin_bit_cast(bf16x8, pa[1][1]), VFR16(15), o[1][7]); S[3][1][3] = EX(S[3][1][3]); PIN(S[3][1]); SBAR(); \
    pa[0][1][0] = cvtpk_s(S[2][0][0], S[2][0][1]); pa[0][1][1] = cvtpk_s(S[2][0][2], S[2][0][3]); pa[0][1][2] = cvtpk_s(S[3][0][0], S[3][0][1]); pa[0][1][3] = cvtpk_s(S[3][0][2], S[3][0][3]); pa[1][1][0] = cvtpk_s(S[2][1][0], S[2][1][1]); pa[1][1][1] = cvtpk_s(S[2][1][2], S[2][1][3]); pa[1][1][2] = cvtpk_s(S[3][1][0], S[3][1][1]); pa[1][1][3] = cvtpk_s(S[3][1][2], S[3][1][3]); PIN(pa[0][1]); PIN(pa[1][1]); SBAR(); \
  } while (0)

    DMA_K(0, 0); DMA_V(0, 0); DMA_K(1, 1); DMA_K(2, 2); DMA_V(1, 1);
    ATT_WAIT_BAR(8);
    { const int kn_ = 0;
#pragma unroll
      for (int j = 0; j < 8; ++j) KRD16(j); }
#pragma unroll
    for (int kt = 0; kt < 4; ++kt)
#pragma unroll
        for (int qt = 0; qt < 2; ++qt) { S[kt][qt] = MF16(kf[kt][0], qr[qt][0], zero4); S[kt][qt] = MF16(kf[kt][1], qr[qt][1], S[kt][qt]); }
#pragma unroll
    for (int kt = 0; kt < 4; ++kt)
#pragma unroll
        for (int qt = 0; qt < 2; ++qt)
#pragma unroll
            for (int r = 0; r < 4; ++r) S[kt][qt][r] = EX(S[kt][qt][r]);
#pragma unroll
    for (int qt = 0; qt < 2; ++qt)
#pragma unroll
        for (int ks = 0; ks < 2; ++ks) { pa[qt][ks][0] = cvtpk_s(S[2 * ks][qt][0], S[2 * ks][qt][1]); pa[qt][ks][1] = cvtpk_s(S[2 * ks][qt][2], S[2 * ks][qt][3]);
                                         pa[qt][ks][2] = cvtpk_s(S[2 * ks + 1][qt][0], S[2 * ks + 1][qt][1]); pa[qt][ks][3] = cvtpk_s(S[2 * ks + 1][qt][2], S[2 * ks + 1][qt][3]); }
    ATT_WAIT_BAR(0);
    DMA_K(3, 3); DMA_V(VAH, 2);
    { const int kn_ = KS;
#pragma unroll
      for (int j = 0; j < 8; ++j) KRD16(j); }
    ATT_WAIT_BAR(4);
    for (int t = 1; t <= NT - 4; t += 4) {
        STEP_D16(t, true, true, true, 1, 2, 0, 0, 3);     ATT_WAIT_BAR(4);
        STEP_D16(t + 1, true, true, true, 2, 3, 1, 1, 0); ATT_WAIT_BAR(4);
        STEP_D16(t + 2, true, true, true, 3, 0, 2, 2, 1); ATT_WAIT_BAR(4);
        STEP_D16(t + 3, true, true, true, 0, 1, 3, 3, 2); ATT_WAIT_BAR(4);
    }
    STEP_D16(NT - 3, false, true, true, 1, 2, 0, 0, 3);   ATT_WAIT_BAR(2);
    STEP_D16(NT - 2, false, false, true, 2, 3, 1, 1, 0);  ATT_WAIT_BAR(0);
    STEP_D16(NT - 1, false, false, false, 3, 0, 2, 2, 1); ATT_WAIT_BAR(0);
    { constexpr int vo_ = 3 * VS;
#pragma unroll
      for (int f = 0; f < 16; ++f) { VRD16(f);
#pragma unroll
          for (int qt = 0; qt < 2; ++qt) o[qt][f & 7] = MF16(__builtin_bit_cast(bf16x8, pa[qt][f >> 3]), VFR16(f), o[qt][f & 7]); }
#pragma unroll
      for (int qt = 0; qt < 2; ++qt)
#pragma unroll
          for (int ks = 0; ks < 2; ++ks) ls[qt] = MF16(__builtin_bit_cast(bf16x8, pa[qt][ks]), onesb, ls[qt]); }
    int lane_e = lane; asm volatile("" : "+v"(lane_e));
    const int c16_e = lane_e & 15, g_e = lane_e >> 4;
    asm volatile("s_waitcnt lgkmcnt(0)\n\ts_barrier" ::: "memory");
    float* X = (float*)shm + (wid & 3) * 4096;
    if (wid >= 4) {
#pragma unroll
        for (int qt = 0; qt < 2; ++qt)
#pragma unroll
            for (int r = 0; r < 4; ++r) { const float sc = __builtin_amdgcn_rcpf(ls[qt][r]) * lam; const int row = 16 * qt + 4 * g_e + r;
#pragma unroll
                for (int dt = 0; dt < 8; ++dt) X[row * 128 + 16 * dt + c16_e] = o[qt][dt][r] * sc; }
    }
    asm volatile("s_waitcnt lgkmcnt(0)\n\ts_barrier" ::: "memory");
    if (wid < 4) {
#pragma unroll
        for (int qt = 0; qt < 2; ++qt)
#pragma unroll
            for (int r = 0; r < 4; ++r) { const float sc = __builtin_amdgcn_rcpf(ls[qt][r]); const int row = 16 * qt + 4 * g_e + r;
#pragma unroll
                for (int dt = 0; dt < 8; ++dt) { const int a = row * 128 + 16 * dt + c16_e; X[a] = o[qt][dt][r] * sc - X[a]; } }
        asm volatile("s_waitcnt lgkmcnt(0)" ::: "memory");
        const int ch = lane_e & 15;
        const f32x4 w0 = *(const f32x4*)(subw + ch * 8), w1 = *(const f32x4*)(subw + ch * 8 + 4);
#pragma unroll
        for (int i = 0; i < 8; ++i) { const int row = i * 4 + (lane_e >> 4);
            const f32x4 v0 = *(const f32x4*)(X + row * 128 + ch * 8), v1 = *(const f32x4*)(X + row * 128 + ch * 8 + 4);
            float ss = v0[0] * v0[0] + v0[1] * v0[1] + v0[2] * v0[2] + v0[3] * v0[3] + v1[0] * v1[0] + v1[1] * v1[1] + v1[2] * v1[2] + v1[3] * v1[3];
            ss += __shfl_xor(ss, 1); ss += __shfl_xor(ss, 2); ss += __shfl_xor(ss, 4); ss += __shfl_xor(ss, 8);
            const float rs = (1.0f - LAMBDA_INIT) / sqrtf(ss * (1.0f / 128.0f) + EPS);
            u32x4 w; w.x = cvtpk_s(v0[0] * rs * w0[0], v0[1] * rs * w0[1]); w.y = cvtpk_s(v0[2] * rs * w0[2], v0[3] * rs * w0[3]);
            w.z = cvtpk_s(v1[0] * rs * w1[0], v1[1] * rs * w1[1]); w.w = cvtpk_s(v1[2] * rs * w1[2], v1[3] * rs * w1[3]);
            *(u32x4*)(U.Ow + (size_t)row * D + ch * 8) = w; }
    }
    asm volatile("s_waitcnt lgkmcnt(0)\n\ts_barrier" ::: "memory");
#undef DMA_K
#undef DMA_V
#undef SBAR
#undef PIN
#undef MF16
#undef EX
#undef VRD16
#undef VFR16
#undef KRD16
#undef STEP_D16
}
}
namespace attn {
typedef int i32x8 __attribute__((ext_vector_type(8)));
typedef int i32x4 __attribute__((ext_vector_type(4)));
struct UnitDesc8 {
    const unsigned char* Qw;
    const unsigned char* Kt;
    const unsigned char* Vt;
    bf16_t* Ow; int OP;
};
__device__ __forceinline__ int pk8(int old, float x0, float x1, float x2, float x3) { int w = __builtin_amdgcn_cvt_pk_fp8_f32(x0, x1, old, false); w = __builtin_amdgcn_cvt_pk_fp8_f32(x2, x3, w, true); return w; }

__device__ __forceinline__ void attn_unit_f8(const UnitDesc8& U, char* shm) {
    constexpr int TS = 4096, LDS_K = 0, LDS_V = 4 * TS, VAH = 2;
    const int tid = threadIdx.x, lane = tid & 63, r32 = lane & 31, hi = lane >> 5; const int wid = __builtin_amdgcn_readfirstlane(tid >> 6);
    const unsigned lds0 = (unsigned)(uintptr_t)shm;
    const bool kw = wid < 4; const int piece = wid & 3;
    const unsigned char* dsrc = kw ? U.Kt : U.Vt;
    unsigned dvoff; { const int r = 16 * piece + (lane >> 2), ps = lane & 3; dvoff = (unsigned)(r * 64 + ((ps ^ ((r >> 2) & 3)) << 4)); }
    const unsigned ddst = lds0 + (kw ? LDS_K : LDS_V) + piece * 1024;
    const int dlead = kw ? 3 : VAH;
#define DMA8(t, slot) glds16s(dsrc + (size_t)((t) + dlead) * TS, dvoff, (unsigned)__builtin_amdgcn_readfirstlane(ddst + (slot) * TS))
    const lds_cptr shm3 = (lds_cptr)shm;
    const int sw = (r32 >> 2) & 3;
    const lds_cptr fb0 = shm3 + r32 * 64 + (((2 * hi) ^ sw) << 4), fb1 = shm3 + r32 * 64 + (((2 * hi + 1) ^ sw) << 4);
#define RD16(p, off) (*(const __attribute__((address_space(3))) i32x4*)((p) + (off)))
#define FRAG(dst, off) do { const i32x4 lo_ = RD16(fb0, off), hi_ = RD16(fb1, off); dst = (i32x8){lo_[0], lo_[1], lo_[2], lo_[3], hi_[0], hi_[1], hi_[2], hi_[3]}; } while (0)
    i32x8 qf; { const i32x4 a_ = *(const i32x4*)(U.Qw + r32 * 64 + 32 * hi), b_ = *(const i32x4*)(U.Qw + r32 * 64 + 32 * hi + 16); qf = (i32x8){a_[0], a_[1], a_[2], a_[3], b_[0], b_[1], b_[2], b_[3]}; }
    f32x16 cb = {-4.f, -4.f, -4.f, -4.f, -4.f, -4.f, -4.f, -4.f, -4.f, -4.f, -4.f, -4.f, -4.f, -4.f, -4.f, -4.f};
    i32x8 ones8 = {0x38383838, 0x38383838, 0x38383838, 0x38383838, 0x38383838, 0x38383838, 0x38383838, 0x38383838};
    asm volatile("" : "+v"(cb)); asm volatile("" : "+v"(ones8));
    constexpr int SC1 = 0x7F7F7F7F, SCQ = 0x7C7C7C7C;
#define MFQK(a) __builtin_amdgcn_mfma_scale_f32_32x32x64_f8f6f4(a, qf, cb, 0, 0, 0, SC1, 0, SCQ)
#define MFPV(p, v, c) __builtin_amdgcn_mfma_scale_f32_32x32x64_f8f6f4(p, v, c, 0, 0, 0, SC1, 0, SC1)
    f32x16 o[2] = {f32x16{}, f32x16{}}, ls = f32x16{};
    f32x16 p0, p1, pb0, pb1; i32x8 pfA = {0, 0, 0, 0, 0, 0, 0, 0}, pfB = {0, 0, 0, 0, 0, 0, 0, 0}, kf[2], vf[2];
#define SBAR() __builtin_amdgcn_sched_barrier(0)
#define PIN(x) asm volatile("" : "+v"(x))
#define EX(v) __builtin_amdgcn_exp2f(v)
#define WB(n) do { if ((n) == 0) ATT_WAIT_BAR(0); else if ((n) == 1) ATT_WAIT_BAR(1); else ATT_WAIT_BAR(2); } while (0)
#define STEP_F8(N0, N1, O0, O1, PN, PO, t, GK, GV, GL, k1, k3, vq, v3) do { SBAR(); \
    FRAG(vf[0], LDS_V + (vq) * TS); FRAG(vf[1], LDS_V + (vq) * TS + 2048); SBAR(); \
    N0 = MFQK(kf[0]); \
    O1[4] = EX(O1[4]); O1[5] = EX(O1[5]); O1[6] = EX(O1[6]); O1[7] = EX(O1[7]); O1[8] = EX(O1[8]); O1[9] = EX(O1[9]); PO[3] = pk8(PO[3], O0[12], O0[13], O0[14], O0[15]); PIN(O1); PIN(PO); SBAR(); \
    N1 = MFQK(kf[1]); \
    O1[10] = EX(O1[10]); O1[11] = EX(O1[11]); O1[12] = EX(O1[12]); O1[13] = EX(O1[13]); O1[14] = EX(O1[14]); O1[15] = EX(O1[15]); PO[4] = pk8(PO[4], O1[0], O1[1], O1[2], O1[3]); PO[5] = pk8(PO[5], O1[4], O1[5], O1[6], O1[7]); PIN(O1); PIN(PO); SBAR(); \
    PO[6] = pk8(PO[6], O1[8], O1[9], O1[10], O1[11]); PO[7] = pk8(PO[7], O1[12], O1[13], O1[14], O1[15]); PIN(PO); SBAR(); \
    if (kw ? (GK) : (GV)) DMA8(t, kw ? (k3) : (v3)); \
    if (GL) { FRAG(kf[0], LDS_K + (k1) * TS); FRAG(kf[1], LDS_K + (k1) * TS + 2048); } SBAR(); \
    o[0] = MFPV(PO, vf[0], o[0]); \
    N0[0] = EX(N0[0]); N0[1] = EX(N0[1]); N0[2] = EX(N0[2]); N0[3] = EX(N0[3]); N0[4] = EX(N0[4]); N0[5] = EX(N0[5]); N0[6] = EX(N0[6]); PIN(N0); SBAR(); \
    o[1] = MFPV(PO, vf[1], o[1]); \
    N0[7] = EX(N0[7]); N0[8] = EX(N0[8]); N0[9] = EX(N0[9]); N0[10] = EX(N0[10]); N0[11] = EX(N0[11]); N0[12] = EX(N0[12]); N0[13] = EX(N0[13]); PN[0] = pk8(PN[0], N0[0], N0[1], N0[2], N0[3]); PIN(N0); PIN(PN); SBAR(); \
    ls = MFPV(PO, ones8, ls); \
    N0[14] = EX(N0[14]); N0[15] = EX(N0[15]); N1[0] = EX(N1[0]); N1[1] = EX(N1[1]); N1[2] = EX(N1[2]); N1[3] = EX(N1[3]); PN[1] = pk8(PN[1], N0[4], N0[5], N0[6], N0[7]); PN[2] = pk8(PN[2], N0[8], N0[9], N0[10], N0[11]); PIN(N0); PIN(N1); PIN(PN); SBAR(); \
  } while (0)

    if (kw) { glds16s(dsrc, dvoff, (unsigned)__builtin_amdgcn_readfirstlane(ddst)); glds16s(dsrc + TS, dvoff, (unsigned)__builtin_amdgcn_readfirstlane(ddst + TS)); glds16s(dsrc + 2 * TS, dvoff, (unsigned)__builtin_amdgcn_readfirstlane(ddst + 2 * TS)); }
    else { glds16s(dsrc, dvoff, (unsigned)__builtin_amdgcn_readfirstlane(ddst)); glds16s(dsrc + TS, dvoff, (unsigned)__builtin_amdgcn_readfirstlane(ddst + TS)); }
    WB(2);
    FRAG(kf[0], LDS_K); FRAG(kf[1], LDS_K + 2048);
    p0 = MFQK(kf[0]); p1 = MFQK(kf[1]);
#pragma unroll
    for (int r = 0; r < 16; ++r) p0[r] = EX(p0[r]);
#pragma unroll
    for (int r = 0; r < 4; ++r) p1[r] = EX(p1[r]);
#pragma unroll
    for (int w = 0; w < 3; ++w) pfA[w] = pk8(pfA[w], p0[4 * w], p0[4 * w + 1], p0[4 * w + 2], p0[4 * w + 3]);
    WB(0);
    DMA8(0, kw ? 3 : 2);
    FRAG(kf[0], LDS_K + TS); FRAG(kf[1], LDS_K + TS + 2048);
    WB(1);
    for (int t = 1; t <= NT - 4; t += 4) {
        STEP_F8(pb0, pb1, p0, p1, pfB, pfA, t, true, true, true, 2, 0, 0, 3);     WB(1);
        STEP_F8(p0, p1, pb0, pb1, pfA, pfB, t + 1, true, true, true, 3, 1, 1, 0); WB(1);
        STEP_F8(pb0, pb1, p0, p1, pfB, pfA, t + 2, true, true, true, 0, 2, 2, 1); WB(1);
        STEP_F8(p0, p1, pb0, pb1, pfA, pfB, t + 3, true, true, true, 1, 3, 3, 2); WB(1);
    }
    STEP_F8(pb0, pb1, p0, p1, pfB, pfA, NT - 3, false, true, true, 2, 0, 0, 3);   WB(0);
    STEP_F8(p0, p1, pb0, pb1, pfA, pfB, NT - 2, false, false, true, 3, 1, 1, 0);  WB(0);
    STEP_F8(pb0, pb1, p0, p1, pfB, pfA, NT - 1, false, false, false, 0, 2, 2, 1); WB(0);
#pragma unroll
    for (int r = 4; r < 16; ++r) pb1[r] = EX(pb1[r]);
    pfB[3] = pk8(pfB[3], pb0[12], pb0[13], pb0[14], pb0[15]);
#pragma unroll
    for (int w = 0; w < 4; ++w) pfB[4 + w] = pk8(pfB[4 + w], pb1[4 * w], pb1[4 * w + 1], pb1[4 * w + 2], pb1[4 * w + 3]);
    FRAG(vf[0], LDS_V + 3 * TS); FRAG(vf[1], LDS_V + 3 * TS + 2048);
    o[0] = MFPV(pfB, vf[0], o[0]); o[1] = MFPV(pfB, vf[1], o[1]); ls = MFPV(pfB, ones8, ls);
    int lane_e = lane; asm volatile("" : "+v"(lane_e));
    const int r32_e = lane_e & 31, hi_e = lane_e >> 5;
    asm volatile("s_waitcnt lgkmcnt(0)\n\ts_barrier" ::: "memory");
    bf16_t* stg = (bf16_t*)shm + wid * 2048;
#pragma unroll
    for (int r = 0; r < 16; ++r) { const int orow = crow(r, hi_e); const float rl = __builtin_amdgcn_rcpf(ls[r]);
#pragma unroll
        for (int d0 = 0; d0 < 2; ++d0) stg[orow * 64 + d0 * 32 + r32_e] = (bf16_t)(cvtpk_s(o[d0][r] * rl, 0.f) & 0xffffu); }
    asm volatile("s_waitcnt lgkmcnt(0)" ::: "memory");
#pragma unroll
    for (int i = 0; i < 4; ++i) { const int row = i * 8 + (lane_e >> 3), ch = lane_e & 7; const u32x4 v = *(const u32x4*)(stg + row * 64 + ch * 8); *(u32x4*)(U.Ow + (size_t)row * U.OP + ch * 8) = v; }
    asm volatile("s_waitcnt lgkmcnt(0)\n\ts_barrier" ::: "memory");
#undef DMA8
#undef RD16
#undef FRAG
#undef MFQK
#undef MFPV
#undef SBAR
#undef PIN
#undef EX
#undef WB
#undef STEP_F8
}
}
constexpr int NWAVES = 8;
constexpr int LDS_BYTES = 155648;
#define LAS __attribute__((address_space(3)))
typedef unsigned short bf16;
typedef unsigned v4u __attribute__((ext_vector_type(4)));
typedef float f32x4 __attribute__((ext_vector_type(4)));
typedef float f32x2 __attribute__((ext_vector_type(2)));
__device__ __forceinline__ unsigned f2bf(float f) { unsigned u = __builtin_bit_cast(unsigned, f); return (u + 0x7fffu + ((u >> 16) & 1u)) >> 16; }
__device__ __forceinline__ unsigned pk2(float lo, float hi) { return f2bf(lo) | (f2bf(hi) << 16); }
#define LDS_WAIT() asm volatile("s_waitcnt lgkmcnt(0)" ::: "memory")

#define GAS __attribute__((address_space(1)))
typedef GAS unsigned gu32;
#define XB_TMO      128
#define XB_XCNT(j)  (256  + 64 * (j))
#define XB_XSUB(j)  (1280 + 64 * (j))
#define XB_XGEN(j)  (2304 + 64 * (j))
#define XB_TOP      3328
#define XB_TOPGEN   3392
#define XCD_BAR_WORDS 3456
#define XB_SPIN_CAP (1u << 18)

__device__ __forceinline__ unsigned xb_ld(unsigned* p)              { return __hip_atomic_load(p, __ATOMIC_RELAXED, __HIP_MEMORY_SCOPE_AGENT); }
__device__ __forceinline__ unsigned xb_add(unsigned* p, unsigned v) { return __hip_atomic_fetch_add(p, v, __ATOMIC_RELAXED, __HIP_MEMORY_SCOPE_AGENT); }
__device__ __forceinline__ unsigned xb_xcc_id() { return (unsigned)__builtin_amdgcn_s_getreg((3 << 11) | 20) & 0xFu; }
#define XB_SPIN(cond, bar) do { unsigned _sp = 0; while (cond) { __builtin_amdgcn_s_sleep(1); \
    if ((++_sp & 255u) == 0u) { if (xb_ld(&(bar)[XB_TMO])) break; if (_sp > XB_SPIN_CAP) { atomicAdd(&(bar)[XB_TMO], 1u); break; } } } } while (0)

struct XcdBarrier {
    unsigned* bar; unsigned x;
    volatile LAS unsigned* st;
};

__device__ __forceinline__ XcdBarrier xcd_barrier_post(unsigned* bar, volatile LAS unsigned* st) {
    XcdBarrier b; b.bar = bar; b.x = xb_xcc_id(); b.st = st;
    if (threadIdx.x == 0) (void)xb_add(&bar[XB_XCNT(b.x)], 1u);
    return b;
}
__device__ __forceinline__ void xcd_barrier_complete(unsigned* bar, unsigned x, unsigned& nloc, unsigned& nx) {
    const unsigned G = gridDim.x * gridDim.y * gridDim.z;
    unsigned sum, cnt, mine, sp = 0u;
    for (;;) {
        sum = 0u; cnt = 0u; mine = 0u;
#pragma unroll
        for (unsigned j = 0; j < 16; ++j) { const unsigned c = xb_ld(&bar[XB_XCNT(j)]); sum += c; cnt += (c > 0u) ? 1u : 0u; mine = (j == x) ? c : mine; }
        if (sum == G) break;
        __builtin_amdgcn_s_sleep(1);
        if ((++sp & 255u) == 0u) { if (xb_ld(&bar[XB_TMO])) break; if (sp > XB_SPIN_CAP) { atomicAdd(&bar[XB_TMO], 1u); break; } }
    }
    nloc = mine > 0u ? mine : 1u; nx = cnt > 0u ? cnt : 1u;
}

__device__ __forceinline__ void xcd_barrier(const XcdBarrier& b) {
    asm volatile("s_waitcnt vmcnt(0)" ::: "memory");
    __syncthreads();
    if (threadIdx.x == 0) {
        unsigned* bar = b.bar;
        __builtin_amdgcn_s_waitcnt(0);
        unsigned nloc = b.st[0], nx = b.st[1];
        if (nloc == 0u) { xcd_barrier_complete(bar, b.x, nloc, nx); b.st[0] = nloc; b.st[1] = nx; }
        const unsigned old = xb_add(&bar[XB_XSUB(b.x)], 1u);
        const unsigned gen = old / nloc;
        if (old + 1u == (gen + 1u) * nloc) {
            __builtin_amdgcn_fence(__ATOMIC_RELEASE, "agent");
            asm volatile("s_waitcnt vmcnt(0)" ::: "memory");
            const unsigned og = xb_add(&bar[XB_TOP], 1u);
            const unsigned tg = og / nx;
            if (og + 1u == (tg + 1u) * nx) xb_add(&bar[XB_TOPGEN], 1u);
            else XB_SPIN(xb_ld(&bar[XB_TOPGEN]) == tg, bar);
            __builtin_amdgcn_fence(__ATOMIC_ACQUIRE, "agent");
            xb_add(&bar[XB_XGEN(b.x)], 1u);
            asm volatile("s_waitcnt vmcnt(0)" ::: "memory");
        } else {
            XB_SPIN(xb_ld(&bar[XB_XGEN(b.x)]) == gen, bar);
            __builtin_amdgcn_fence(__ATOMIC_ACQUIRE, "agent");
            asm volatile("s_waitcnt vmcnt(0)" ::: "memory");
        }
    }
    __syncthreads();
}

struct Params {
    const float *xp, *xs, *attn_norm, *w_in, *lq1, *lk1, *lq2, *lk2, *subw, *qnw, *knw, *w_out, *ffn_norm, *wq, *keys, *pu, *pv, *finw;
    float* out; unsigned char* ws; int ph_lo, ph_hi;
};

template <bool WIN>
__device__ __forceinline__ void p0_transpose_item(const float* W, int K, int N, bf16* WT, LAS float* scr, int item, int lane) {
    const int nblk = N / 32, kb = item / nblk, nb = item % nblk, k0 = 64 * kb, n0 = 32 * nb;
#pragma unroll 8
    for (int i = 0; i < 32; ++i) { const int kk = 2 * i + (lane >> 5); scr[kk * 33 + (lane & 31)] = W[(size_t)(k0 + kk) * N + n0 + (lane & 31)]; }
    LDS_WAIT(); asm volatile("" ::: "memory");
    const int c = lane & 7;
#pragma unroll
    for (int j = 0; j < 4; ++j) { const int n = (lane >> 3) + 8 * j; const LAS float* s = scr + (8 * c) * 33 + n;
        v4u o; o.x = pk2(s[0 * 33], s[1 * 33]); o.y = pk2(s[2 * 33], s[3 * 33]); o.z = pk2(s[4 * 33], s[5 * 33]); o.w = pk2(s[6 * 33], s[7 * 33]);
        const int rowo = WIN ? pg8::win_slot_of_col(n0 + n) : (n0 + n);
        *(v4u*)(WT + (size_t)rowo * K + k0 + 8 * c) = o; }
    LDS_WAIT(); asm volatile("" ::: "memory");
}
__device__ __forceinline__ void p0_wk_item(const float* wq, const float* keys, const float* fnw, bf16* WKt, LAS float* lds, int item, int tid) {
    const int hc = item >> 4, k0 = (item & 15) * 64;
    LAS float* wqs = lds;
    LAS float* kys = lds + 64 * 128;
    for (int e = tid; e < 64 * 128; e += 512) { const int kk = e >> 7, d = e & 127; wqs[e] = wq[(size_t)(k0 + kk) * 2048 + hc * 128 + d]; }
    for (int e = tid; e < 128 * 128; e += 512) { const int nn = e >> 7, d = e & 127; kys[nn * 129 + d] = keys[(size_t)(hc * 128 + nn) * 128 + d]; }
    __syncthreads();
    const int nn = tid & 127, kq = tid >> 7;
    float acc[16];
#pragma unroll
    for (int i = 0; i < 16; ++i) acc[i] = 0.f;
    for (int d = 0; d < 128; ++d) { const float kv = kys[nn * 129 + d];
#pragma unroll
        for (int i = 0; i < 16; ++i) acc[i] += wqs[(kq * 16 + i) * 128 + d] * kv; }
    bf16* o = WKt + (size_t)(hc * 128 + nn) * D + k0 + kq * 16;
    const float* fw = fnw + k0 + kq * 16;
    v4u w0, w1;
    w0.x = pk2(acc[0] * fw[0], acc[1] * fw[1]); w0.y = pk2(acc[2] * fw[2], acc[3] * fw[3]); w0.z = pk2(acc[4] * fw[4], acc[5] * fw[5]); w0.w = pk2(acc[6] * fw[6], acc[7] * fw[7]);
    w1.x = pk2(acc[8] * fw[8], acc[9] * fw[9]); w1.y = pk2(acc[10] * fw[10], acc[11] * fw[11]); w1.z = pk2(acc[12] * fw[12], acc[13] * fw[13]); w1.w = pk2(acc[14] * fw[14], acc[15] * fw[15]);
    *(v4u*)o = w0; *(v4u*)(o + 8) = w1;
    __syncthreads();
}
__device__ __forceinline__ f32x2 cs_of(float ang) {
    const double rev = (double)ang * 0.15915494309189533577; const float fr = (float)(rev - floor(rev));
    f32x2 r; r.x = __builtin_amdgcn_cosf(fr); r.y = __builtin_amdgcn_sinf(fr); return r;
}
typedef float f32x2c __attribute__((ext_vector_type(2)));
typedef unsigned v6u __attribute__((ext_vector_type(6)));
typedef unsigned v4u __attribute__((ext_vector_type(4)));
typedef unsigned v2u __attribute__((ext_vector_type(2)));
typedef float v32f __attribute__((ext_vector_type(32)));
typedef int i32x4g __attribute__((ext_vector_type(4)));
constexpr int ROWS6 = 192;
constexpr int SLB = NEXP * ROWS6;
constexpr int SLU = NEXP * 128, NSU = 8, NBU = PEER_NBU;
constexpr int PT = 6;
constexpr int NPB = 4, NQ = 16 / NPB, NB = PEER_NB;
static_assert(NQ % NB == 0 && NB >= 2, "ring");
constexpr int PW_REC = 0, PW_ACT = PT * 512, PW_R = 2 * PT * 512, PW_Y = 2 * PT * 512 + 64, PW_BYTES = PW_Y + PT * 2048;
static_assert(NWAVES * PW_BYTES <= LDS_BYTES - 64, "per-wave PEER scratch does not fit");
struct Row6 { v6u d; };
typedef LAS char* pw_ptr;
struct P16x2 { f32x2c p[16]; };
__device__ __forceinline__ P16x2 peer_cvt6(const Row6& r) { return __builtin_bit_cast(P16x2, __builtin_amdgcn_cvt_scalef32_pk32_f32_fp6(r.d, 1.0f)); }
typedef _Float16 h2g __attribute__((ext_vector_type(2)));
struct H16x2 { h2g p[16]; };
__device__ __forceinline__ H16x2 peer_cvt6h(const Row6& r) { return __builtin_bit_cast(H16x2, __builtin_amdgcn_cvt_scalef32_pk32_f16_fp6(r.d, 1.0f)); }
__device__ __forceinline__ void peer_axpy(const Row6& r, h2g w2, h2g (&acc)[16]) {
    const H16x2 v = peer_cvt6h(r);
#pragma unroll
    for (int k = 0; k < 16; ++k) acc[k] = __builtin_elementwise_fma(w2, v.p[k], acc[k]);
}
template <int N> struct RecT;
template <> struct RecT<4> { typedef i32x4g type; };
template <> struct RecT<2> { typedef int type __attribute__((ext_vector_type(2))); };
template <> struct RecT<8> { typedef int type __attribute__((ext_vector_type(8))); };
typedef RecT<NPB>::type recv_t;
#define PB_RECS(rv, t, q) do { rv = *(const LAS recv_t*)(L + PW_REC + (t) * 512 + (g16 + NPB * (q)) * 4); } while (0)
#define PB_LOAD(buf, T6, rv, soff) do { _Pragma("unroll") for (int i_ = 0; i_ < NPB; ++i_) { \
      int oa_, ob_; asm("v_mad_u32_u16 %0, %1, %2, %3" : "=v"(oa_) : "v"(rv[i_]), "s"(128), "v"(lo16)); asm("v_mad_u32_u16 %0, %1, %2, %3" : "=v"(ob_) : "v"(rv[i_]), "s"(64), "v"(hi8));     \
      const v4u lo_ = __builtin_bit_cast(v4u, __builtin_amdgcn_raw_buffer_load_b128(T6, oa_, soff, 0)); const v2u hi_ = __builtin_bit_cast(v2u, __builtin_amdgcn_raw_buffer_load_b64(T6, ob_, soff, 0)); \
      buf[i_].d = (v6u){lo_[0], lo_[1], lo_[2], lo_[3], hi_[0], hi_[1]}; } } while (0)
__device__ __forceinline__ float sum8(float v) { v += dppf<0xB1>(v); v += dppf<0x4E>(v); v += dppf<0x141>(v); return v; }
template <int CTRL> __device__ __forceinline__ int dppi(int v) { return __builtin_amdgcn_update_dpp(0, v, CTRL, 0xF, 0xF, true); }
#define PB_LOADU(buf, T8, rv, soff) do { _Pragma("unroll") for (int i_ = 0; i_ < 4; ++i_) { \
      int oa_; asm("v_mad_u32_u16 %0, %1, %2, %3" : "=v"(oa_) : "v"(rv[i_]), "s"(128), "v"(lo16)); \
      buf[i_] = __builtin_bit_cast(v4u, __builtin_amdgcn_raw_buffer_load_b128(T8, oa_, soff, 0)); } } while (0)
__device__ __forceinline__ int pb_u_part(const v4u (&buf)[4], const v4u& xq, int m) {
    int d[4];
#pragma unroll
    for (int i = 0; i < 4; ++i) { int a = __builtin_amdgcn_sdot4((int)buf[i][0], (int)xq[0], 0, false); a = __builtin_amdgcn_sdot4((int)buf[i][1], (int)xq[1], a, false);
        a = __builtin_amdgcn_sdot4((int)buf[i][2], (int)xq[2], a, false); d[i] = __builtin_amdgcn_sdot4((int)buf[i][3], (int)xq[3], a, false); }
    const bool b2 = (m & 4) != 0, b1 = (m & 2) != 0;
    const int e0 = (b2 ? d[2] : d[0]) + dppi<0x141>(b2 ? d[0] : d[2]), e1 = (b2 ? d[3] : d[1]) + dppi<0x141>(b2 ? d[1] : d[3]);
    const int f0 = (b1 ? e1 : e0) + dppi<0x4E>(b1 ? e0 : e1);
    return f0 + dppi<0xB1>(f0);
}
typedef unsigned wv_t __attribute__((ext_vector_type(NPB)));
template <bool FIRST>
__device__ __forceinline__ void pb_v_part(const Row6 (&buf)[NPB], const wv_t& rv, h2g (&acc)[16]) {
#pragma unroll
    for (int i = 0; i < NPB; ++i) { Row6 rr = buf[i]; const unsigned wu = rv[i]; const h2g w2 = __builtin_bit_cast(h2g, wu);
        if (FIRST && i == 0) {
            const H16x2 v = peer_cvt6h(rr);
#pragma unroll
            for (int k = 0; k < 16; ++k) acc[k] = w2 * v.p[k];
        } else {
            asm volatile("" : "+v"(rr.d) : "v"(acc[0]), "v"(acc[1]), "v"(acc[2]), "v"(acc[3]), "v"(acc[4]), "v"(acc[5]), "v"(acc[6]), "v"(acc[7]), "v"(acc[8]), "v"(acc[9]), "v"(acc[10]), "v"(acc[11]), "v"(acc[12]), "v"(acc[13]), "v"(acc[14]), "v"(acc[15]));
            peer_axpy(rr, w2, acc); }
        __builtin_amdgcn_sched_barrier(0); }
}
__device__ __forceinline__ h2g hswap_add32(h2g a, h2g b) { auto r = __builtin_amdgcn_permlane32_swap(__builtin_bit_cast(unsigned, a), __builtin_bit_cast(unsigned, b), false, false); return __builtin_bit_cast(h2g, (unsigned)r[0]) + __builtin_bit_cast(h2g, (unsigned)r[1]); }
__device__ __forceinline__ h2g hswap_add16(h2g a, h2g b) { auto r = __builtin_amdgcn_permlane16_swap(__builtin_bit_cast(unsigned, a), __builtin_bit_cast(unsigned, b), false, false); return __builtin_bit_cast(h2g, (unsigned)r[0]) + __builtin_bit_cast(h2g, (unsigned)r[1]); }
__device__ __forceinline__ void peer_block(int tok0, float* X1, const unsigned short* X1B, const int* TKI, const float* TKS, __amdgpu_buffer_rsrc_t U8r, __amdgpu_buffer_rsrc_t V6, const float* USC, const float* VSC,
                                           const float* finw, pw_ptr L, int lane) {
    const int g = lane >> 3, m = lane & 7, g16 = 16 * g, lo16 = 16 * m, hi8 = NEXP * 128 + 8 * m;
    {
        int tia[PT], tib[PT]; v4u xba[PT], xbb[PT];
#pragma unroll
        for (int t = 0; t < PT; ++t) { const size_t tk = (size_t)(tok0 + t); tia[t] = TKI[tk * 128 + lane]; tib[t] = TKI[tk * 128 + 64 + lane];
            const v4u* xb = (const v4u*)(X1B + tk * D + 16 * lane); xba[t] = xb[0]; xbb[t] = xb[1]; }
#pragma unroll
        for (int t = 0; t < PT; ++t) {
            *(LAS int*)(L + PW_REC + t * 512 + lane * 4) = tia[t]; *(LAS int*)(L + PW_REC + t * 512 + 256 + lane * 4) = tib[t];
            *(LAS int*)(L + PW_ACT + t * 512 + lane * 4) = 0; *(LAS int*)(L + PW_ACT + t * 512 + 256 + lane * 4) = 0;
            float ss = 0.f, am = 0.f; float xv[16];
            const v4u xb0 = xba[t], xb1 = xbb[t];
#pragma unroll
            for (int q = 0; q < 4; ++q) { const unsigned w0 = (q < 2) ? xb0[2 * (q & 1)] : xb1[2 * (q & 1)], w1 = (q < 2) ? xb0[2 * (q & 1) + 1] : xb1[2 * (q & 1) + 1];
                const f32x4 a = {__uint_as_float(w0 << 16), __uint_as_float(w0 & 0xffff0000u), __uint_as_float(w1 << 16), __uint_as_float(w1 & 0xffff0000u)};
                ss += a[0] * a[0] + a[1] * a[1] + a[2] * a[2] + a[3] * a[3];
                am = fmaxf(am, fmaxf(fmaxf(fabsf(a[0]), fabsf(a[1])), fmaxf(fabsf(a[2]), fabsf(a[3])))); xv[4 * q] = a[0]; xv[4 * q + 1] = a[1]; xv[4 * q + 2] = a[2]; xv[4 * q + 3] = a[3]; }
            am = row16_max(am); am = fmaxf(am, __shfl_xor(am, 16)); am = fmaxf(am, __shfl_xor(am, 32)); am = fmaxf(am, 1e-30f);
            const float qs = 127.0f / am; v4u xq;
#pragma unroll
            for (int q = 0; q < 4; ++q) { unsigned w = 0u;
#pragma unroll
                for (int j = 0; j < 4; ++j) w |= ((unsigned)(int)rintf(xv[4 * q + j] * qs) & 0xffu) << (8 * j);
                xq[q] = w; }
            *(LAS v4u*)(L + PW_Y + t * 1024 + 16 * lane) = xq;
            const float r = 1.0f / sqrtf(wave_sum(ss) * (1.0f / D) + EPS);
            *(LAS float*)(L + PW_R + t * 8) = r; *(LAS float*)(L + PW_R + t * 8 + 4) = r * am * (1.0f / 127.0f);
        }
    }
    Row6 bb[NB][NPB]; recv_t rv;
    {
        v4u bu[NBU][4]; v4u xq;
#pragma unroll
        for (int q = 0; q < NBU - 1; ++q) { PB_RECS(rv, 0, q); PB_LOADU(bu[q], U8r, rv, 0); }
        for (int it = 0; it < NSU * PT; ++it) {
            const int c = it / PT, t = it - c * PT; const int soff = c * SLU;
            const int itn = it + 1, cn = itn / PT, tn = itn - cn * PT;
            int rq[4];
            xq = *(const LAS v4u*)(L + PW_Y + t * 1024 + 128 * c + 16 * m);
#pragma unroll
            for (int q = 0; q < 4; ++q) {
                const int qa = q + NBU - 1;
                if (qa < 4) { PB_RECS(rv, t, qa); PB_LOADU(bu[qa % NBU], U8r, rv, soff); }
                else if (itn < NSU * PT) { PB_RECS(rv, tn, qa - 4); PB_LOADU(bu[qa % NBU], U8r, rv, cn * SLU); }
                rq[q] = pb_u_part(bu[q % NBU], xq, m);
            }
            LAS int* ap = (LAS int*)(L + PW_ACT + t * 512 + (g16 + 8 * (m & 1) + (m >> 1)) * 4);
            ap[0] += (m & 1) ? rq[2] : rq[0]; ap[4] += (m & 1) ? rq[3] : rq[1];
        }
    }
    {
        float sa[PT], sb[PT], ua[PT], ub[PT], va[PT], vb[PT]; int ia[PT], ib[PT];
#pragma unroll
        for (int t = 0; t < PT; ++t) { const size_t tk = (size_t)(tok0 + t);
            ia[t] = *(const LAS int*)(L + PW_REC + t * 512 + lane * 4); ib[t] = *(const LAS int*)(L + PW_REC + t * 512 + 256 + lane * 4);
            sa[t] = TKS[tk * 128 + lane]; sb[t] = TKS[tk * 128 + 64 + lane]; }
#pragma unroll
        for (int t = 0; t < PT; ++t) { ua[t] = USC[ia[t]]; ub[t] = USC[ib[t]]; va[t] = VSC[ia[t]]; vb[t] = VSC[ib[t]]; }
#pragma unroll
        for (int t = 0; t < PT; ++t) {
            const float r = *(const LAS float*)(L + PW_R + t * 8), rx = *(const LAS float*)(L + PW_R + t * 8 + 4);
            const float s0 = sa[t] * r, s1 = sb[t] * r;
            const float e0 = __expf(s0 - row16_max(s0)), e1 = __expf(s1 - row16_max(s1));
            const float g0 = e0 / row16_sum(e0), g1 = e1 / row16_sum(e1);
            const float a0 = (float)*(const LAS int*)(L + PW_ACT + t * 512 + lane * 4) * rx * ua[t], a1 = (float)*(const LAS int*)(L + PW_ACT + t * 512 + 256 + lane * 4) * rx * ub[t];
            const float w0 = g0 * 0.5f * a0 * (1.0f + erff(a0 * 0.70710678118654752f)) * va[t], w1 = g1 * 0.5f * a1 * (1.0f + erff(a1 * 0.70710678118654752f)) * vb[t];
            { const h2g h0 = {(_Float16)w0, (_Float16)w0}, h1 = {(_Float16)w1, (_Float16)w1};
              *(LAS unsigned*)(L + PW_ACT + t * 512 + lane * 4) = __builtin_bit_cast(unsigned, h0); *(LAS unsigned*)(L + PW_ACT + t * 512 + 256 + lane * 4) = __builtin_bit_cast(unsigned, h1); }
        }
    }
    {
#pragma unroll
        for (int q = 0; q < NB - 1; ++q) { PB_RECS(rv, 0, q); PB_LOAD(bb[q], V6, rv, 0); }
        const bool up = (lane & 8) != 0;
        for (int it = 0; it < 4 * PT; ++it) {
            const int c = it / PT, t = it - c * PT; const int soff = c * SLB;
            const int itn = it + 1, cn = itn / PT, tn = itn - cn * PT;
            h2g acc[16];
#pragma unroll
            for (int q = 0; q < NQ; ++q) {
                const int qa = q + NB - 1;
                if (qa < NQ) { PB_RECS(rv, t, qa); PB_LOAD(bb[qa % NB], V6, rv, soff); }
                else if (itn < 4 * PT) { PB_RECS(rv, tn, qa - NQ); PB_LOAD(bb[qa % NB], V6, rv, cn * SLB); }
                wv_t rw = *(const LAS wv_t*)(L + PW_ACT + t * 512 + (g16 + NPB * q) * 4); if (q == 0) pb_v_part<true>(bb[q % NB], rw, acc); else pb_v_part<false>(bb[q % NB], rw, acc);
            }
            h2g q8[8], q4[4], o2[2];
#pragma unroll
            for (int k = 0; k < 8; ++k) q8[k] = hswap_add32(acc[k], acc[k + 8]);
#pragma unroll
            for (int j = 0; j < 4; ++j) q4[j] = hswap_add16(q8[j], q8[j + 4]);
#pragma unroll
            for (int i = 0; i < 2; ++i) { const h2g keep = up ? q4[i + 2] : q4[i], send = up ? q4[i] : q4[i + 2];
                o2[i] = keep + __builtin_bit_cast(h2g, (unsigned)__builtin_amdgcn_update_dpp(0, (int)__builtin_bit_cast(unsigned, send), 0x128, 0xF, 0xF, true)); }
            *(LAS v2u*)(L + PW_Y + t * 2048 + (256 * c + 32 * m + 4 * g) * 2) = (v2u){__builtin_bit_cast(unsigned, o2[0]), __builtin_bit_cast(unsigned, o2[1])};
        }
    }
    {
        v4u xba[PT], xbb[PT]; f32x4 fw[4];
#pragma unroll
        for (int t = 0; t < PT; ++t) { const v4u* xb = (const v4u*)(X1B + (size_t)(tok0 + t) * D + 16 * lane); xba[t] = xb[0]; xbb[t] = xb[1]; }
#pragma unroll
        for (int q = 0; q < 4; ++q) fw[q] = *(const f32x4*)(finw + 16 * lane + 4 * q);
#pragma unroll
        for (int t = 0; t < PT; ++t) {
            float* xr = X1 + (size_t)(tok0 + t) * D + 16 * lane;
            const v4u xb0 = xba[t], xb1 = xbb[t];
            float x2[16]; float s2 = 0.f;
#pragma unroll
            for (int q = 0; q < 4; ++q) { const unsigned w0 = (q < 2) ? xb0[2 * (q & 1)] : xb1[2 * (q & 1)], w1 = (q < 2) ? xb0[2 * (q & 1) + 1] : xb1[2 * (q & 1) + 1];
                const f32x4 a = {__uint_as_float(w0 << 16), __uint_as_float(w0 & 0xffff0000u), __uint_as_float(w1 << 16), __uint_as_float(w1 & 0xffff0000u)}; const v2u yb = *(const LAS v2u*)(L + PW_Y + t * 2048 + (16 * lane + 4 * q) * 2);
                const unsigned yu0 = yb[0], yu1 = yb[1]; const h2g y0 = __builtin_bit_cast(h2g, yu0), y1 = __builtin_bit_cast(h2g, yu1); const f32x4 y = {(float)y0.x, (float)y0.y, (float)y1.x, (float)y1.y};
                x2[4 * q] = a[0] + y[0]; x2[4 * q + 1] = a[1] + y[1]; x2[4 * q + 2] = a[2] + y[2]; x2[4 * q + 3] = a[3] + y[3];
                s2 += x2[4 * q] * x2[4 * q] + x2[4 * q + 1] * x2[4 * q + 1] + x2[4 * q + 2] * x2[4 * q + 2] + x2[4 * q + 3] * x2[4 * q + 3]; }
            const float r2 = 1.0f / sqrtf(wave_sum(s2) * (1.0f / D) + EPS);
#pragma unroll
            for (int q = 0; q < 4; ++q) { const f32x4 a = fw[q]; f32x4 o; o[0] = x2[4 * q] * r2 * a[0]; o[1] = x2[4 * q + 1] * r2 * a[1]; o[2] = x2[4 * q + 2] * r2 * a[2]; o[3] = x2[4 * q + 3] * r2 * a[3]; *(f32x4*)(xr + 4 * q) = o; }
        }
    }
}
__global__ void __launch_bounds__(NWAVES * 64, 2) mk_fwd(Params P) {
    extern __shared__ __attribute__((aligned(16))) unsigned char lds[];
    cg::grid_group grid = cg::this_grid();
    const int tid = threadIdx.x, lane = tid & 63, wave = __builtin_amdgcn_readfirstlane(tid >> 6);
    const int G = gridDim.x, bx = blockIdx.x, vcu = (G % 8 == 0) ? (bx % 8) * (G / 8) + bx / 8 : bx;
    unsigned char* ws = P.ws;
    bf16* WIN_T = (bf16*)(ws + WS_WIN); bf16* WOUT_T = (bf16*)(ws + WS_WOUT); bf16* WK_T = (bf16*)(ws + WS_WK);
    f32x2* ROPEA = (f32x2*)(ws + WS_ROPEA); f32x2* ROPER = (f32x2*)(ws + WS_ROPER); f32x2* ROPEC = (f32x2*)(ws + WS_ROPEC);
    float* CTL = (float*)(ws + WS_CTL);
    unsigned char* U8 = ws + WS_U16; unsigned char* V8 = ws + WS_V16; float* USC = (float*)(ws + WS_V16 + 16 * MiB); float* VSC = USC + NEXP; bf16* XN = (bf16*)(ws + WS_XN); bf16* ACAT = XN;
    bf16* QA = (bf16*)(ws + WS_QA); bf16* KA = (bf16*)(ws + WS_KA); bf16* VA = (bf16*)(ws + WS_VA); bf16* QB = (bf16*)(ws + WS_QB); bf16* KB = (bf16*)(ws + WS_KB); bf16* VB = (bf16*)(ws + WS_VB);
#ifdef GQA_DEBUG_BUILD
    unsigned char* Q8 = (unsigned char*)(ws + WS_TKI); unsigned char* K8 = (unsigned char*)(ws + WS_TKI + 24 * MiB); unsigned char* V8T = (unsigned char*)(ws + WS_TKI + 30 * MiB);
    bf16* DBG = (bf16*)(ws + WS_QA);
#else
    unsigned char* Q8 = (unsigned char*)(ws + WS_QB); unsigned char* K8 = (unsigned char*)(ws + WS_KB); unsigned char* V8T = (unsigned char*)(ws + WS_VB);
#endif
    bf16* X1B = (bf16*)(ws + WS_X1B); int* TKI = (int*)(ws + WS_TKI); float* TKS = (float*)(ws + WS_TKS);
    const int lo = P.ph_lo, hi = P.ph_hi;
    volatile LAS unsigned* xbst = (volatile LAS unsigned*)((LAS unsigned char*)lds + LDS_BYTES - 16);
    if (tid < 2) xbst[tid] = 0u;
    __syncthreads();
    const XcdBarrier bar = xcd_barrier_post((unsigned*)(ws + WS_BAR), xbst);
#define IN(k) (lo <= (k) && (k) < hi)
#define BOTH(k) (IN(k) && IN((k) + 1))
    if (IN(0)) {
        const int gw = vcu * NWAVES + wave, NGW = G * NWAVES, gt = bx * (NWAVES * 64) + tid, NGT = G * NWAVES * 64;
        for (int it = bx; it < 256; it += G) p0_wk_item(P.wq, P.keys, P.ffn_norm, WK_T, (LAS float*)lds, it, tid);
        { LAS float* scr = (LAS float*)(lds + wave * 16384);
          constexpr int I_IN = (D / 64) * (NCOL / 32), I_OUT = (D / 64) * (D / 32);
          for (int it = gw; it < I_IN + I_OUT; it += NGW) {
              if (it < I_IN) p0_transpose_item<true>(P.w_in, D, NCOL, WIN_T, scr, it, lane);
              else p0_transpose_item<false>(P.w_out, D, D, WOUT_T, scr, it - I_IN, lane);
          } }
        for (int rw = gw; rw < 2 * NEXP; rw += NGW) {
            const bool isv = rw >= NEXP; const int row = isv ? rw - NEXP : rw;
            const float* src = (isv ? P.pv : P.pu) + (size_t)row * D + 16 * lane;
            float v[16]; float am = 0.f;
#pragma unroll
            for (int q = 0; q < 4; ++q) { f32x4 t = *(const f32x4*)(src + 4 * q);
                if (!isv) t = t * *(const f32x4*)(P.ffn_norm + 16 * lane + 4 * q);
                v[4 * q] = t[0]; v[4 * q + 1] = t[1]; v[4 * q + 2] = t[2]; v[4 * q + 3] = t[3];
                am = fmaxf(am, fmaxf(fmaxf(fabsf(t[0]), fabsf(t[1])), fmaxf(fabsf(t[2]), fabsf(t[3])))); }
#pragma unroll
            for (int o = 1; o < 64; o <<= 1) am = fmaxf(am, __shfl_xor(am, o));
            if (!isv) {
                const float a1 = fmaxf(am, 1e-30f), qs = 127.0f / a1; unsigned w4[4];
#pragma unroll
                for (int q = 0; q < 4; ++q) { unsigned w = 0u;
#pragma unroll
                    for (int j = 0; j < 4; ++j) w |= ((unsigned)(int)rintf(v[4 * q + j] * qs) & 0xffu) << (8 * j);
                    w4[q] = w; }
                unsigned* dst = (unsigned*)(U8 + (size_t)(lane >> 3) * NEXP * 128 + (size_t)row * 128 + 16 * (lane & 7));
                dst[0] = w4[0]; dst[1] = w4[1]; dst[2] = w4[2]; dst[3] = w4[3];
                if (lane == 0) USC[row] = a1 * (1.0f / 127.0f);
                continue;
            }
            const float sc = (am > 1e-30f) ? exp2f(floorf(log2f(7.5f / am))) : 1.0f;
            unsigned long long W0 = 0ull; unsigned W1 = 0u;
#pragma unroll
            for (int i = 0; i < 16; ++i) {
                const float y = v[i] * sc, a = fabsf(y);
                float c = (a < 2.0f) ? rintf(a * 8.0f) : ((a < 4.0f) ? 16.0f + rintf((a - 2.0f) * 4.0f) : 24.0f + rintf((a - 4.0f) * 2.0f));
                c = fminf(c, 31.0f);
                const unsigned long long code = (unsigned long long)(((y < 0.f) ? 32u : 0u) | (unsigned)c);
                const int bit = 6 * i;
                if (bit < 64) { W0 |= code << bit; if (bit > 58) W1 |= (unsigned)(code >> (64 - bit)); }
                else W1 |= (unsigned)(code << (bit - 64));
            }
            unsigned char* sl = V8 + (size_t)(lane >> 4) * NEXP * 192;
            unsigned char* sa = sl + (size_t)row * 128; unsigned char* sb = sl + (size_t)NEXP * 128 + (size_t)row * 64;
            const int j8 = (lane >> 1) & 7;
            if ((lane & 1) == 0) { unsigned* dst = (unsigned*)(sa + 16 * j8); dst[0] = (unsigned)W0; dst[1] = (unsigned)(W0 >> 32); dst[2] = W1; }
            else { *(unsigned*)(sa + 16 * j8 + 12) = (unsigned)W0; unsigned* dst = (unsigned*)(sb + 8 * j8); dst[0] = (unsigned)(W0 >> 32); dst[1] = W1; }
            if (lane == 0) VSC[row] = 1.0f / sc;
        }
        for (int i = gt; i < SEQ * 32 + 128 * 16 + 64 * 16; i += NGT) {
            if (i < SEQ * 32) { const int t = i >> 5, k = i & 31; const float inv = (float)pow(10000.0, -(double)(2 * k) / 64.0); ROPEA[i] = cs_of((float)t * inv); }
            else { const int j = i - SEQ * 32; const int pos = (j < 2048) ? (j >> 4) : ((j - 2048) >> 4); const int k = j & 15;
                   const float inv = (float)pow(10000.0, -(double)(2 * k) / 32.0); const f32x2 v = cs_of((float)pos * inv);
                   if (j < 2048) ROPER[j] = v; else ROPEC[j - 2048] = v; }
        }
        { f32x4 wn[4];
#pragma unroll
          for (int j = 0; j < 4; ++j) wn[j] = *((const f32x4*)P.attn_norm + lane + 64 * j);
          for (int m0 = gw * 4; m0 < M; m0 += NGW * 4) {
            f32x4 v[4][4];
#pragma unroll
            for (int q = 0; q < 4; ++q) { const f32x4* xr = (const f32x4*)xrow(P.xp, P.xs, m0 + q) + lane;
#pragma unroll
                for (int j = 0; j < 4; ++j) v[q][j] = xr[64 * j]; }
#pragma unroll
            for (int q = 0; q < 4; ++q) { float s = 0.f;
#pragma unroll
                for (int j = 0; j < 4; ++j) s += (v[q][j][0] * v[q][j][0] + v[q][j][1] * v[q][j][1]) + (v[q][j][2] * v[q][j][2] + v[q][j][3] * v[q][j][3]);
                const float rstd = 1.0f / sqrtf(wave_sum(s) * (1.0f / D) + EPS);
                unsigned long long* o8 = (unsigned long long*)(XN + (size_t)(m0 + q) * D) + lane;
#pragma unroll
                for (int j = 0; j < 4; ++j) o8[64 * j] = (unsigned long long)pk2(v[q][j][0] * rstd * wn[j][0], v[q][j][1] * rstd * wn[j][1]) | ((unsigned long long)pk2(v[q][j][2] * rstd * wn[j][2], v[q][j][3] * rstd * wn[j][3]) << 32); }
          } }
        if (bx == 0 && tid < 128) CTL[tid] = 0.f;
        if (bx == 0 && wave == 2) { float a = P.lq1[lane] * P.lk1[lane], b = P.lq2[lane] * P.lk2[lane]; a = wave_sum(a); b = wave_sum(b); if (lane == 0) CTL[128] = expf(a) - expf(b) + LAMBDA_INIT; }
        if (BOTH(0)) grid.sync();
    }
    if (IN(1)) {
        pg8::Gemm g{XN, WIN_T, M, NCOL, D}; pg8::StaticOrder S; S.init(M, NCOL, G, bx);
        pg8::EpiProj E{QA, KA, VA, QB, KB, VB, (const pg8::f32x2g*)ROPEA, (const pg8::f32x2g*)ROPER, (const pg8::f32x2g*)ROPEC, P.qnw, P.knw, Q8, K8, V8T};
        pg8::gemm_phase<pg8::EpiProj, pg8::StaticOrder, true, true>((LAS unsigned char*)lds, g, S, E);
        if (BOTH(1)) xcd_barrier(bar);
    }
    if (IN(2)) {
        const float lam = CTL[128];
        if (wave >= 4) __builtin_amdgcn_s_setprio(1);
        for (int w0 = vcu; w0 < 12 * 256; w0 += G) {
            const int i0 = w0 >> 8, i = (((i0 ^ w0) & 1) ? 6 : 0) + (i0 >> 1), w = (i << 8) | (w0 & 255);
            const int xcd = (w & 255) >> 5, j = w & 31;
            attn::UnitDesc U;
            if (i < 6) {
                const int pair = 3 * xcd + (i >> 1), seq = pair >> 2, ha = pair & 3, qb = j + 32 * (i & 1);
                const int map = wave >> 2; const size_t r0 = (size_t)seq * SEQ;
                U.Qw = QA + (r0 + qb * 128 + (wave & 3) * 32) * 512 + ha * 128 + map * 64;
                U.Kt = KA + r0 * 512 + ha * 128; U.KP = 512; U.Vt = VA + r0 * 512 + ha * 128; U.VP = 512;
                U.Ow = ACAT + (r0 + qb * 128 + (wave & 3) * 32) * D + ha * 128;
                attn::attn_unit_d16(U, (char*)lds, lam, P.subw);
            } else {
                const int k = i - 6; int pair, un;
                if (k < 4) { pair = xcd; un = j * 4 + k; } else { pair = 8 + (xcd >> 1); un = (xcd & 1) * 64 + j * 2 + (k - 4); }
                const int seq = pair >> 1, kvh = pair & 1, hq = kvh * 4 + (un >> 5), qb = un & 31; const size_t r0 = (size_t)seq * SEQ;
#ifdef GQA_DEBUG_BUILD
                U.Qw = QB + (r0 + qb * 256 + wave * 32) * 512 + hq * 64;
                U.Kt = KB + r0 * 128 + kvh * 64; U.KP = 128; U.Vt = VB + r0 * 128 + kvh * 64; U.VP = 128;
                U.Ow = ACAT + (r0 + qb * 256 + wave * 32) * D + 512 + hq * 64;
                attn::attn_unit<64>(U, (char*)lds, lam, P.subw);
#else
                attn::UnitDesc8 Ud;
                Ud.Qw = Q8 + ((size_t)hq * M + r0 + qb * 256 + wave * 32) * 64;
                Ud.Kt = K8 + ((size_t)kvh * M + r0) * 64; Ud.Vt = V8T + ((size_t)kvh * (M / 64) + (r0 >> 6)) * 4096;
                Ud.Ow = ACAT + (r0 + qb * 256 + wave * 32) * D + 512 + hq * 64; Ud.OP = D;
                attn::attn_unit_f8(Ud, (char*)lds);
#endif
            }
        }
#ifdef GQA_DEBUG_BUILD
        xcd_barrier(bar);
        for (int w = vcu; w < 12 * 256; w += G) {
            const int i = w >> 8, xcd = (w & 255) >> 5, j = w & 31;
            if (i < 6) continue;
            const int k = i - 6; int pair, un;
            if (k < 4) { pair = xcd; un = j * 4 + k; } else { pair = 8 + (xcd >> 1); un = (xcd & 1) * 64 + j * 2 + (k - 4); }
            const int seq = pair >> 1, kvh = pair & 1, hq = kvh * 4 + (un >> 5), qb = un & 31; const size_t r0 = (size_t)seq * SEQ;
            attn::UnitDesc8 Ud;
            Ud.Qw = Q8 + ((size_t)hq * M + r0 + qb * 256 + wave * 32) * 64;
            Ud.Kt = K8 + ((size_t)kvh * M + r0) * 64; Ud.Vt = V8T + ((size_t)kvh * (M / 64) + (r0 >> 6)) * 4096;
            Ud.Ow = DBG + (r0 + qb * 256 + wave * 32) * 512 + hq * 64; Ud.OP = 512;
            attn::attn_unit_f8(Ud, (char*)lds);
        }
        xcd_barrier(bar);
        for (size_t e = (size_t)bx * 512 + tid; e < (size_t)M * 512; e += (size_t)G * 512) {
            const size_t row = e >> 9; const int c = (int)(e & 511);
            const float a = __uint_as_float((unsigned)ACAT[row * D + 512 + c] << 16), b = __uint_as_float((unsigned)DBG[row * 512 + c] << 16);
            ACAT[row * D + 512 + c] = (bf16)(attn::cvtpk_s(a + 10.0f * (b - a), 0.f) & 0xffffu);
        }
#endif
        __builtin_amdgcn_s_setprio(0);
        if (BOTH(2)) xcd_barrier(bar);
    }
    if (IN(3)) {
        pg8::Gemm g{ACAT, WOUT_T, M, D, D}; pg8::StaticOrder S; S.init(M, D, G, bx);
        pg8::EpiResid E{P.xp, P.xs, P.out, X1B};
        pg8::gemm_phase<pg8::EpiResid, pg8::StaticOrder, true, true>((LAS unsigned char*)lds, g, S, E);
        if (BOTH(3)) xcd_barrier(bar);
    }
    if (IN(4)) {
        pg8::Gemm g{X1B, WK_T, M, 2048, D}; pg8::StaticOrder S; S.init(M, 2048, G, bx);
        pg8::EpiTopK E{TKI, TKS};
        for (int i = 0;; ++i) { pg8::Unit u; if (!S.next(i, u)) break; pg8::OneUnit O{u};
            pg8::gemm_phase<pg8::EpiTopK, pg8::OneUnit, false, true>((LAS unsigned char*)lds, g, O, E); }
        if (BOTH(4)) xcd_barrier(bar);
    }
    if (IN(5)) {
        const int gw = vcu * NWAVES + wave, NGW = G * NWAVES;
        const unsigned long long ub_ = (unsigned long long)(uintptr_t)U8, vb_ = (unsigned long long)(uintptr_t)V8;
        const unsigned long long ubu_ = ((unsigned long long)(unsigned)__builtin_amdgcn_readfirstlane((int)(ub_ >> 32)) << 32) | (unsigned)__builtin_amdgcn_readfirstlane((int)ub_);
        const unsigned long long vbu_ = ((unsigned long long)(unsigned)__builtin_amdgcn_readfirstlane((int)(vb_ >> 32)) << 32) | (unsigned)__builtin_amdgcn_readfirstlane((int)vb_);
        const __amdgpu_buffer_rsrc_t U6r = __builtin_amdgcn_make_buffer_rsrc((void*)(uintptr_t)ubu_, 0, NEXP * 1024, 0x00020000), V6r = __builtin_amdgcn_make_buffer_rsrc((void*)(uintptr_t)vbu_, 0, NEXP * 768, 0x00020000);
        pw_ptr L = (pw_ptr)((LAS char*)lds + wave * PW_BYTES);
        for (int tok0 = gw * PT; tok0 < M; tok0 += NGW * PT) peer_block(tok0, P.out, X1B, TKI, TKS, U6r, V6r, USC, VSC, P.finw, L, lane);
    }
#undef IN
#undef BOTH
}
static int mk_grid() {
    static int grid = 0;
    if (grid == 0) {
        int dev = 0, cus = 0, per_cu = 0;
        if (hipGetDevice(&dev) != hipSuccess || hipDeviceGetAttribute(&cus, hipDeviceAttributeMultiprocessorCount, dev) != hipSuccess) { grid = -1; return grid; }
        if (hipFuncSetAttribute((const void*)mk_fwd, hipFuncAttributeMaxDynamicSharedMemorySize, LDS_BYTES) != hipSuccess) { fprintf(stderr, "hipFuncSetAttribute failed\n"); grid = -1; return grid; }
        if (hipOccupancyMaxActiveBlocksPerMultiprocessor(&per_cu, (const void*)mk_fwd, NWAVES * 64, LDS_BYTES) != hipSuccess || per_cu < 1) { fprintf(stderr, "occupancy query: %d\n", per_cu); per_cu = 1; }
        (void)hipGetLastError();
        grid = cus;
    }
    return grid;
}
static void mk_launch(Params& p, int lo, int hi, hipStream_t stream) {
    const int grid = mk_grid(); if (grid <= 0) return;
    p.ph_lo = lo; p.ph_hi = hi;
    void* args[] = {&p};
    hipError_t e = hipLaunchCooperativeKernel((const void*)mk_fwd, dim3(grid), dim3(NWAVES * 64), args, LDS_BYTES, stream);
    if (e != hipSuccess) fprintf(stderr, "cooperative launch failed: %s (grid %d)\n", hipGetErrorString(e), grid);
}
extern "C" void kernel_launch(void* const* d_in, const int* in_sizes, int n_in, void* d_out, int out_size, void* d_ws, size_t ws_size, hipStream_t stream) {
    if (n_in != 18 || ws_size < WS_END) { fprintf(stderr, "kernel_launch: unexpected inputs (n_in %d ws %zu)\n", n_in, ws_size); return; }
    Params p{};
    p.xp = (const float*)d_in[0]; p.xs = (const float*)d_in[1]; p.attn_norm = (const float*)d_in[2]; p.w_in = (const float*)d_in[3];
    p.lq1 = (const float*)d_in[4]; p.lk1 = (const float*)d_in[5]; p.lq2 = (const float*)d_in[6]; p.lk2 = (const float*)d_in[7];
    p.subw = (const float*)d_in[8]; p.qnw = (const float*)d_in[9]; p.knw = (const float*)d_in[10]; p.w_out = (const float*)d_in[11];
    p.ffn_norm = (const float*)d_in[12]; p.wq = (const float*)d_in[13]; p.keys = (const float*)d_in[14]; p.pu = (const float*)d_in[15]; p.pv = (const float*)d_in[16]; p.finw = (const float*)d_in[17];
    p.out = (float*)d_out; p.ws = (unsigned char*)d_ws;
    unsigned char* ws = (unsigned char*)d_ws; float* out = (float*)d_out;
    const float* lam = (const float*)(ws + WS_CTL) + 128;
    if (hipMemsetAsync(ws + WS_BAR, 0, 16384, stream) != hipSuccess) { fprintf(stderr, "memset failed\n"); return; }
    mk_launch(p, 0, 6, stream);
}
```

Measured before the change: 3.220 ms.

## Retune top-k keys, attention V-read schedule, and PEER scale/index memory layouts

Replaces the order-preserving float-to-key transform with raw float bits compared through v_max_f32/v_min_f32. Tags are now baked into the scores when they are stored to LDS, so the sorting loads need no extra arithmetic. The top-k index and score outputs move to a head-major layout with vectorized 16-byte stores. The U and V scales are interleaved into one array so each lookup is a single paired load. Other edits move the V fragment LDS reads earlier in the attention step, stage expert rows through LDS for coalesced global loads, and switch the final norm to a strided coalesced access pattern. The float-min/max ordering on tagged bit patterns relies on sign and NaN handling and changes tie-breaking, which risks ordering differences for negative scores.

```diff
diff --git a/kernel.hip b/kernel.hip
--- a/kernel.hip
+++ b/kernel.hip
@@ -209,10 +209,10 @@
     __device__ __forceinline__ void a_ready(const Unit&) const {}
     __device__ __forceinline__ void done(const Unit&) const {}
 };
-__device__ __forceinline__ unsigned f2key(float f) { const unsigned u = __float_as_uint(f); return u ^ ((u >> 31) ? 0xFFFFFFFFu : 0x80000000u); }
-__device__ __forceinline__ float key2f(unsigned k) { return __uint_as_float((k & 0x80000000u) ? (k ^ 0x80000000u) : ~k); }
-__device__ __forceinline__ unsigned umax_(unsigned a, unsigned b) { return a > b ? a : b; }
-__device__ __forceinline__ unsigned umin_(unsigned a, unsigned b) { return a < b ? a : b; }
+__device__ __forceinline__ unsigned f2key(float f) { return __float_as_uint(f); }
+__device__ __forceinline__ float key2f(unsigned k) { return __uint_as_float(k); }
+__device__ __forceinline__ unsigned umax_(unsigned a, unsigned b) { unsigned r; asm("v_max_f32 %0, %1, %2" : "=v"(r) : "v"(a), "v"(b)); return r; }
+__device__ __forceinline__ unsigned umin_(unsigned a, unsigned b) { unsigned r; asm("v_min_f32 %0, %1, %2" : "=v"(r) : "v"(a), "v"(b)); return r; }
 #define CE(i, j) { const unsigned a_ = k[i], b_ = k[j]; k[i] = umax_(a_, b_); k[j] = umin_(a_, b_); }
 __device__ __forceinline__ void sort16_desc(unsigned (&k)[16]) {
     CE(0,1) CE(2,3) CE(0,2) CE(1,3) CE(1,2) CE(4,5) CE(6,7) CE(4,6) CE(5,7) CE(5,6) CE(0,4) CE(2,6) CE(2,4) CE(1,5) CE(3,7) CE(3,5) CE(1,2) CE(3,4) CE(5,6) CE(8,9) CE(10,11) CE(8,10) CE(9,11) CE(9,10) CE(12,13) CE(14,15) CE(12,14) CE(13,15) CE(13,14) CE(8,12) CE(10,14) CE(10,12) CE(9,13) CE(11,15) CE(11,13) CE(9,10) CE(11,12) CE(13,14) CE(0,8) CE(4,12) CE(4,8) CE(2,10) CE(6,14) CE(6,10) CE(2,4) CE(6,8) CE(10,12) CE(1,9) CE(5,13) CE(5,9) CE(3,11) CE(7,15) CE(7,11) CE(3,5) CE(7,9) CE(11,13) CE(1,2) CE(3,4) CE(5,6) CE(7,8) CE(9,10) CE(11,12) CE(13,14)
@@ -226,6 +226,7 @@
 #pragma unroll
         for (int i = 0; i < 16; ++i) { const int l = i ^ st; if (l > i) { const unsigned a = t[i], b = t[l]; t[i] = umax_(a, b); t[l] = umin_(a, b); } }
 }
+typedef int i32x4e __attribute__((ext_vector_type(4)));
 struct EpiTopK {
     static constexpr bool PERM = false, AFTER_DRAIN = true;
     static constexpr int RP = 132, SC_BYTES = 256 * RP * 4, L1_OFF = SC_BYTES;
@@ -234,6 +235,11 @@
         PG8_LAS float* sc = (PG8_LAS float*)lds;
         PG8_LAS unsigned* l1 = (PG8_LAS unsigned*)(lds + L1_OFF);
         const int tid = wid * 64 + lane, h = u.pn;
+        PG8_LAS unsigned* scu = (PG8_LAS unsigned*)lds; unsigned tg[2][4];
+#pragma unroll
+        for (int n = 0; n < 2; ++n)
+#pragma unroll
+            for (int j = 0; j < 4; ++j) tg[n][j] = (unsigned)(127 - (wc * 32 + n * 16 + fq * 4 + j));
 #pragma unroll
         for (int ai = 0; ai < 2; ++ai) {
 #pragma unroll
@@ -243,20 +249,19 @@
 #pragma unroll
                     for (int n = 0; n < 2; ++n)
 #pragma unroll
-                        for (int j = 0; j < 4; ++j) sc[(bj * 128 + wc * 32 + n * 16 + fq * 4 + j) * RP + wr * 64 + m * 16 + fr] = acc[ai][bj][m][n][j];
+                        for (int j = 0; j < 4; ++j) scu[(bj * 128 + wc * 32 + n * 16 + fq * 4 + j) * RP + wr * 64 + m * 16 + fr] = (__float_as_uint(acc[ai][bj][m][n][j]) & ~127u) | tg[n][j];
             __syncthreads();
             {
                 const int row = tid & 127, c = (tid >> 7) & 1, hh = tid >> 8;
                 unsigned T[16], G[16];
-                PG8_LAS const float* scp = sc + (c * 128 + 64 * hh) * RP + row;
-                const unsigned tag0 = (unsigned)(127 - 64 * hh);
-#pragma unroll
-                for (int i = 0; i < 16; ++i) T[i] = (f2key(scp[i * RP]) & ~127u) | (tag0 - (unsigned)i);
+                PG8_LAS const unsigned* scp = scu + (c * 128 + 64 * hh) * RP + row;
+#pragma unroll
+                for (int i = 0; i < 16; ++i) T[i] = scp[i * RP];
                 sort16_desc(T);
 #pragma unroll 1
                 for (int g = 1; g < 4; ++g) {
 #pragma unroll
-                    for (int i = 0; i < 16; ++i) G[i] = (f2key(scp[(g * 16 + i) * RP]) & ~127u) | (tag0 - (unsigned)(g * 16 + i));
+                    for (int i = 0; i < 16; ++i) G[i] = scp[(g * 16 + i) * RP];
                     sort16_desc(G); merge16_desc(T, G);
                 }
                 __syncthreads();
@@ -282,8 +287,8 @@
 #pragma unroll
                 for (int i = 0; i < 16; ++i) { fa[i] = key2f(l1[i * 256 + row] & ~127u); fb[i] = key2f(l1[i * 256 + 128 + row] & ~127u); }
                 unsigned T[16], G[16];
-                if (hw == 0) { T[0] = (f2key(fa[0] + fb[0]) & ~255u) | 0u; T[1] = (f2key(fa[0] + fb[1]) & ~255u) | 1u; T[2] = (f2key(fa[0] + fb[2]) & ~255u) | 2u; T[3] = (f2key(fa[0] + fb[3]) & ~255u) | 3u; T[4] = (f2key(fa[0] + fb[4]) & ~255u) | 4u; T[5] = (f2key(fa[0] + fb[5]) & ~255u) | 5u; T[6] = (f2key(fa[0] + fb[6]) & ~255u) | 6u; T[7] = (f2key(fa[0] + fb[7]) & ~255u) | 7u; T[8] = (f2key(fa[0] + fb[8]) & ~255u) | 8u; T[9] = (f2key(fa[0] + fb[9]) & ~255u) | 9u; T[10] = (f2key(fa[0] + fb[10]) & ~255u) | 10u; T[11] = (f2key(fa[0] + fb[11]) & ~255u) | 11u; T[12] = (f2key(fa[0] + fb[12]) & ~255u) | 12u; T[13] = (f2key(fa[0] + fb[13]) & ~255u) | 13u; T[14] = (f2key(fa[0] + fb[14]) & ~255u) | 14u; T[15] = (f2key(fa[0] + fb[15]) & ~255u) | 15u; G[0] = (f2key(fa[4] + fb[0]) & ~255u) | 64u; G[1] = (f2key(fa[4] + fb[1]) & ~255u) | 65u; G[2] = (f2key(fa[4] + fb[2]) & ~255u) | 66u; G[3] = (f2key(fa[5] + fb[0]) & ~255u) | 80u; G[4] = (f2key(fa[5] + fb[1]) & ~255u) | 81u; G[5] = (f2key(fa[6] + fb[0]) & ~255u) | 96u; G[6] = (f2key(fa[6] + fb[1]) & ~255u) | 97u; G[7] = (f2key(fa[7] + fb[0]) & ~255u) | 112u; G[8] = (f2key(fa[7] + fb[1]) & ~255u) | 113u; G[9] = 0u; G[10] = 0u; G[11] = 0u; G[12] = 0u; G[13] = 0u; G[14] = 0u; G[15] = 0u; }
-                else { T[0] = (f2key(fa[1] + fb[0]) & ~255u) | 16u; T[1] = (f2key(fa[1] + fb[1]) & ~255u) | 17u; T[2] = (f2key(fa[1] + fb[2]) & ~255u) | 18u; T[3] = (f2key(fa[1] + fb[3]) & ~255u) | 19u; T[4] = (f2key(fa[1] + fb[4]) & ~255u) | 20u; T[5] = (f2key(fa[1] + fb[5]) & ~255u) | 21u; T[6] = (f2key(fa[1] + fb[6]) & ~255u) | 22u; T[7] = (f2key(fa[1] + fb[7]) & ~255u) | 23u; T[8] = (f2key(fa[2] + fb[0]) & ~255u) | 32u; T[9] = (f2key(fa[2] + fb[1]) & ~255u) | 33u; T[10] = (f2key(fa[2] + fb[2]) & ~255u) | 34u; T[11] = (f2key(fa[2] + fb[3]) & ~255u) | 35u; T[12] = (f2key(fa[2] + fb[4]) & ~255u) | 36u; T[13] = (f2key(fa[3] + fb[0]) & ~255u) | 48u; T[14] = (f2key(fa[3] + fb[1]) & ~255u) | 49u; T[15] = (f2key(fa[3] + fb[2]) & ~255u) | 50u; G[0] = (f2key(fa[3] + fb[3]) & ~255u) | 51u; G[1] = (f2key(fa[8] + fb[0]) & ~255u) | 128u; G[2] = (f2key(fa[9] + fb[0]) & ~255u) | 144u; G[3] = (f2key(fa[10] + fb[0]) & ~255u) | 160u; G[4] = (f2key(fa[11] + fb[0]) & ~255u) | 176u; G[5] = (f2key(fa[12] + fb[0]) & ~255u) | 192u; G[6] = (f2key(fa[13] + fb[0]) & ~255u) | 208u; G[7] = (f2key(fa[14] + fb[0]) & ~255u) | 224u; G[8] = (f2key(fa[15] + fb[0]) & ~255u) | 240u; G[9] = 0u; G[10] = 0u; G[11] = 0u; G[12] = 0u; G[13] = 0u; G[14] = 0u; G[15] = 0u; }
+                if (hw == 0) { T[0] = (f2key(fa[0] + fb[0]) & ~255u) | 0u; T[1] = (f2key(fa[0] + fb[1]) & ~255u) | 1u; T[2] = (f2key(fa[0] + fb[2]) & ~255u) | 2u; T[3] = (f2key(fa[0] + fb[3]) & ~255u) | 3u; T[4] = (f2key(fa[0] + fb[4]) & ~255u) | 4u; T[5] = (f2key(fa[0] + fb[5]) & ~255u) | 5u; T[6] = (f2key(fa[0] + fb[6]) & ~255u) | 6u; T[7] = (f2key(fa[0] + fb[7]) & ~255u) | 7u; T[8] = (f2key(fa[0] + fb[8]) & ~255u) | 8u; T[9] = (f2key(fa[0] + fb[9]) & ~255u) | 9u; T[10] = (f2key(fa[0] + fb[10]) & ~255u) | 10u; T[11] = (f2key(fa[0] + fb[11]) & ~255u) | 11u; T[12] = (f2key(fa[0] + fb[12]) & ~255u) | 12u; T[13] = (f2key(fa[0] + fb[13]) & ~255u) | 13u; T[14] = (f2key(fa[0] + fb[14]) & ~255u) | 14u; T[15] = (f2key(fa[0] + fb[15]) & ~255u) | 15u; G[0] = (f2key(fa[4] + fb[0]) & ~255u) | 64u; G[1] = (f2key(fa[4] + fb[1]) & ~255u) | 65u; G[2] = (f2key(fa[4] + fb[2]) & ~255u) | 66u; G[3] = (f2key(fa[5] + fb[0]) & ~255u) | 80u; G[4] = (f2key(fa[5] + fb[1]) & ~255u) | 81u; G[5] = (f2key(fa[6] + fb[0]) & ~255u) | 96u; G[6] = (f2key(fa[6] + fb[1]) & ~255u) | 97u; G[7] = (f2key(fa[7] + fb[0]) & ~255u) | 112u; G[8] = (f2key(fa[7] + fb[1]) & ~255u) | 113u; G[9] = 0xFF800000u; G[10] = 0xFF800000u; G[11] = 0xFF800000u; G[12] = 0xFF800000u; G[13] = 0xFF800000u; G[14] = 0xFF800000u; G[15] = 0xFF800000u;     }
+                else { T[0] = (f2key(fa[1] + fb[0]) & ~255u) | 16u; T[1] = (f2key(fa[1] + fb[1]) & ~255u) | 17u; T[2] = (f2key(fa[1] + fb[2]) & ~255u) | 18u; T[3] = (f2key(fa[1] + fb[3]) & ~255u) | 19u; T[4] = (f2key(fa[1] + fb[4]) & ~255u) | 20u; T[5] = (f2key(fa[1] + fb[5]) & ~255u) | 21u; T[6] = (f2key(fa[1] + fb[6]) & ~255u) | 22u; T[7] = (f2key(fa[1] + fb[7]) & ~255u) | 23u; T[8] = (f2key(fa[2] + fb[0]) & ~255u) | 32u; T[9] = (f2key(fa[2] + fb[1]) & ~255u) | 33u; T[10] = (f2key(fa[2] + fb[2]) & ~255u) | 34u; T[11] = (f2key(fa[2] + fb[3]) & ~255u) | 35u; T[12] = (f2key(fa[2] + fb[4]) & ~255u) | 36u; T[13] = (f2key(fa[3] + fb[0]) & ~255u) | 48u; T[14] = (f2key(fa[3] + fb[1]) & ~255u) | 49u; T[15] = (f2key(fa[3] + fb[2]) & ~255u) | 50u; G[0] = (f2key(fa[3] + fb[3]) & ~255u) | 51u; G[1] = (f2key(fa[8] + fb[0]) & ~255u) | 128u; G[2] = (f2key(fa[9] + fb[0]) & ~255u) | 144u; G[3] = (f2key(fa[10] + fb[0]) & ~255u) | 160u; G[4] = (f2key(fa[11] + fb[0]) & ~255u) | 176u; G[5] = (f2key(fa[12] + fb[0]) & ~255u) | 192u; G[6] = (f2key(fa[13] + fb[0]) & ~255u) | 208u; G[7] = (f2key(fa[14] + fb[0]) & ~255u) | 224u; G[8] = (f2key(fa[15] + fb[0]) & ~255u) | 240u; G[9] = 0xFF800000u; G[10] = 0xFF800000u; G[11] = 0xFF800000u; G[12] = 0xFF800000u; G[13] = 0xFF800000u; G[14] = 0xFF800000u; G[15] = 0xFF800000u;     }
                 sort16_desc(T); sort16_desc(G); merge16_desc(T, G);
                 PG8_LAS unsigned* l2 = (PG8_LAS unsigned*)lds;
 #pragma unroll
@@ -297,13 +302,15 @@
 #pragma unroll
                 for (int i = 0; i < 16; ++i) { T[i] = l2[i * 128 + row]; G[i] = l2[(16 + i) * 128 + row]; }
                 merge16_desc(T, G);
-                const size_t o = ((size_t)(u.pm * BM + ai * HALF + row) * 8 + h) * 16;
-#pragma unroll
-                for (int k = 0; k < 16; ++k) if ((k >> 3) == hw) {
-                    const unsigned code = T[k] & 255u; const int i = code >> 4, j = code & 15;
-                    const int i1 = 127 - (int)(l1[i * 256 + row] & 127u), i2 = 127 - (int)(l1[j * 256 + 128 + row] & 127u);
-                    tki[o + k] = i1 * 128 + i2; tks[o + k] = key2f(T[k] & ~255u);
-                }
+                const size_t o = ((size_t)h * M + (size_t)(u.pm * BM + ai * HALF + row)) * 16;
+#define TOPK_EMIT8(B_) do { int ix_[8]; float sv_[8]; _Pragma("unroll") for (int k = 0; k < 8; ++k) { \
+                        const unsigned code = T[(B_) + k] & 255u; const int i = code >> 4, j = code & 15; \
+                        const int i1 = 127 - (int)(l1[i * 256 + row] & 127u), i2 = 127 - (int)(l1[j * 256 + 128 + row] & 127u); \
+                        ix_[k] = i1 * 128 + i2; sv_[k] = key2f(T[(B_) + k] & ~255u); } \
+                    *(i32x4e*)(tki + o + (B_)) = (i32x4e){ix_[0], ix_[1], ix_[2], ix_[3]}; *(i32x4e*)(tki + o + (B_) + 4) = (i32x4e){ix_[4], ix_[5], ix_[6], ix_[7]}; \
+                    *(f32x4*)(tks + o + (B_)) = (f32x4){sv_[0], sv_[1], sv_[2], sv_[3]}; *(f32x4*)(tks + o + (B_) + 4) = (f32x4){sv_[4], sv_[5], sv_[6], sv_[7]}; } while (0)
+                if (hw == 0) TOPK_EMIT8(0); else TOPK_EMIT8(8);
+#undef TOPK_EMIT8
             }
             __syncthreads();
         }
@@ -452,6 +459,7 @@
 __device__ __forceinline__ float fadd_s(float a, float b) { float r; asm("v_add_f32_e32 %0, %1, %2" : "=v"(r) : "v"(a), "v"(b)); return r; }
 __device__ __forceinline__ float bf2f(short s) { return __uint_as_float(((unsigned)(unsigned short)s) << 16); }
 #define ATT_WAIT_BAR(N) asm volatile("s_waitcnt vmcnt(" #N ") lgkmcnt(0)\n\ts_barrier" ::: "memory")
+#define ATT_WAIT_BARV(N) asm volatile("s_waitcnt vmcnt(" #N ")\n\ts_barrier" ::: "memory")
 
 struct UnitDesc {
     const bf16_t* Qw;
@@ -735,48 +743,48 @@
 #define KRD16(j) do { kf[(j) >> 1][(j) & 1] = *(const __attribute__((address_space(3))) bf16x8*)(kpb[(j) & 1] + kn_ + ((j) >> 1) * 2048); } while (0)
 #define STEP_D16(t, GK, GV, GL, kq, k1, k3, vq, v3) do { SBAR(); \
     constexpr int vo_ = (vq) * VS, kn_ = (k1) * KS; (void)kn_; \
-    SBAR(); S[0][0] = MF16(kf[0][0], qr[0][0], zero4); SBAR(); \
+    VRD16(0); SBAR(); S[0][0] = MF16(kf[0][0], qr[0][0], zero4); SBAR(); \
     SBAR(); S[0][0] = MF16(kf[0][1], qr[0][1], S[0][0]); SBAR(); \
-    SBAR(); S[0][1] = MF16(kf[0][0], qr[1][0], zero4); SBAR(); \
+    VRD16(1); SBAR(); S[0][1] = MF16(kf[0][0], qr[1][0], zero4); SBAR(); \
     SBAR(); S[0][1] = MF16(kf[0][1], qr[1][1], S[0][1]); SBAR(); \
-    SBAR(); S[1][0] = MF16(kf[1][0], qr[0][0], zero4); SBAR(); \
+    VRD16(2); SBAR(); S[1][0] = MF16(kf[1][0], qr[0][0], zero4); SBAR(); \
     SBAR(); S[1][0] = MF16(kf[1][1], qr[0][1], S[1][0]); SBAR(); \
-    SBAR(); S[1][1] = MF16(kf[1][0], qr[1][0], zero4); SBAR(); \
+    VRD16(3); SBAR(); S[1][1] = MF16(kf[1][0], qr[1][0], zero4); SBAR(); \
     SBAR(); S[1][1] = MF16(kf[1][1], qr[1][1], S[1][1]); SBAR(); \
-    SBAR(); S[2][0] = MF16(kf[2][0], qr[0][0], zero4); SBAR(); \
+    VRD16(4); SBAR(); S[2][0] = MF16(kf[2][0], qr[0][0], zero4); SBAR(); \
     SBAR(); S[2][0] = MF16(kf[2][1], qr[0][1], S[2][0]); SBAR(); \
-    VRD16(0); SBAR(); S[2][1] = MF16(kf[2][0], qr[1][0], zero4); SBAR(); \
+    VRD16(5); SBAR(); S[2][1] = MF16(kf[2][0], qr[1][0], zero4); SBAR(); \
     SBAR(); S[2][1] = MF16(kf[2][1], qr[1][1], S[2][1]); SBAR(); \
-    VRD16(1); SBAR(); S[3][0] = MF16(kf[3][0], qr[0][0], zero4); SBAR(); \
+    VRD16(6); SBAR(); S[3][0] = MF16(kf[3][0], qr[0][0], zero4); SBAR(); \
     SBAR(); S[3][0] = MF16(kf[3][1], qr[0][1], S[3][0]); SBAR(); \
-    VRD16(2); SBAR(); S[3][1] = MF16(kf[3][0], qr[1][0], zero4); SBAR(); \
+    VRD16(7); SBAR(); S[3][1] = MF16(kf[3][0], qr[1][0], zero4); SBAR(); \
     SBAR(); S[3][1] = MF16(kf[3][1], qr[1][1], S[3][1]); SBAR(); \
     if (GK) { DMA_K((t) + 3, k3); } if (GV) { DMA_V((t) + VAH, v3); } \
-    VRD16(3); SBAR(); ls[0] = MF16(__builtin_bit_cast(bf16x8, pa[0][0]), onesb, ls[0]); o[0][0] = MF16(__builtin_bit_cast(bf16x8, pa[0][0]), VFR16(0), o[0][0]); S[0][0][0] = EX(S[0][0][0]); PIN(S[0][0]); SBAR(); \
+    VRD16(8); SBAR(); ls[0] = MF16(__builtin_bit_cast(bf16x8, pa[0][0]), onesb, ls[0]); o[0][0] = MF16(__builtin_bit_cast(bf16x8, pa[0][0]), VFR16(0), o[0][0]); S[0][0][0] = EX(S[0][0][0]); PIN(S[0][0]); SBAR(); \
     SBAR(); ls[1] = MF16(__builtin_bit_cast(bf16x8, pa[1][0]), onesb, ls[1]); o[1][0] = MF16(__builtin_bit_cast(bf16x8, pa[1][0]), VFR16(0), o[1][0]); S[0][0][1] = EX(S[0][0][1]); PIN(S[0][0]); SBAR(); \
-    VRD16(4); SBAR(); o[0][1] = MF16(__builtin_bit_cast(bf16x8, pa[0][0]), VFR16(1), o[0][1]); S[0][0][2] = EX(S[0][0][2]); PIN(S[0][0]); SBAR(); \
+    VRD16(9); SBAR(); o[0][1] = MF16(__builtin_bit_cast(bf16x8, pa[0][0]), VFR16(1), o[0][1]); S[0][0][2] = EX(S[0][0][2]); PIN(S[0][0]); SBAR(); \
     SBAR(); o[1][1] = MF16(__builtin_bit_cast(bf16x8, pa[1][0]), VFR16(1), o[1][1]); S[0][0][3] = EX(S[0][0][3]); PIN(S[0][0]); SBAR(); \
-    VRD16(5); SBAR(); o[0][2] = MF16(__builtin_bit_cast(bf16x8, pa[0][0]), VFR16(2), o[0][2]); S[0][1][0] = EX(S[0][1][0]); PIN(S[0][1]); SBAR(); \
+    VRD16(10); SBAR(); o[0][2] = MF16(__builtin_bit_cast(bf16x8, pa[0][0]), VFR16(2), o[0][2]); S[0][1][0] = EX(S[0][1][0]); PIN(S[0][1]); SBAR(); \
     SBAR(); o[1][2] = MF16(__builtin_bit_cast(bf16x8, pa[1][0]), VFR16(2), o[1][2]); S[0][1][1] = EX(S[0][1][1]); PIN(S[0][1]); SBAR(); \
-    VRD16(6); SBAR(); o[0][3] = MF16(__builtin_bit_cast(bf16x8, pa[0][0]), VFR16(3), o[0][3]); S[0][1][2] = EX(S[0][1][2]); PIN(S[0][1]); SBAR(); \
+    VRD16(11); SBAR(); o[0][3] = MF16(__builtin_bit_cast(bf16x8, pa[0][0]), VFR16(3), o[0][3]); S[0][1][2] = EX(S[0][1][2]); PIN(S[0][1]); SBAR(); \
     SBAR(); o[1][3] = MF16(__builtin_bit_cast(bf16x8, pa[1][0]), VFR16(3), o[1][3]); S[0][1][3] = EX(S[0][1][3]); PIN(S[0][1]); SBAR(); \
-    VRD16(7); SBAR(); o[0][4] = MF16(__builtin_bit_cast(bf16x8, pa[0][0]), VFR16(4), o[0][4]); S[1][0][0] = EX(S[1][0][0]); PIN(S[1][0]); SBAR(); \
+    VRD16(12); SBAR(); o[0][4] = MF16(__builtin_bit_cast(bf16x8, pa[0][0]), VFR16(4), o[0][4]); S[1][0][0] = EX(S[1][0][0]); PIN(S[1][0]); SBAR(); \
     SBAR(); o[1][4] = MF16(__builtin_bit_cast(bf16x8, pa[1][0]), VFR16(4), o[1][4]); S[1][0][1] = EX(S[1][0][1]); PIN(S[1][0]); SBAR(); \
-    VRD16(8); SBAR(); o[0][5] = MF16(__builtin_bit_cast(bf16x8, pa[0][0]), VFR16(5), o[0][5]); S[1][0][2] = EX(S[1][0][2]); PIN(S[1][0]); SBAR(); \
+    VRD16(13); SBAR(); o[0][5] = MF16(__builtin_bit_cast(bf16x8, pa[0][0]), VFR16(5), o[0][5]); S[1][0][2] = EX(S[1][0][2]); PIN(S[1][0]); SBAR(); \
     SBAR(); o[1][5] = MF16(__builtin_bit_cast(bf16x8, pa[1][0]), VFR16(5), o[1][5]); S[1][0][3] = EX(S[1][0][3]); PIN(S[1][0]); SBAR(); \
-    VRD16(9); SBAR(); o[0][6] = MF16(__builtin_bit_cast(bf16x8, pa[0][0]), VFR16(6), o[0][6]); S[1][1][0] = EX(S[1][1][0]); PIN(S[1][1]); SBAR(); \
+    VRD16(14); SBAR(); o[0][6] = MF16(__builtin_bit_cast(bf16x8, pa[0][0]), VFR16(6), o[0][6]); S[1][1][0] = EX(S[1][1][0]); PIN(S[1][1]); SBAR(); \
     SBAR(); o[1][6] = MF16(__builtin_bit_cast(bf16x8, pa[1][0]), VFR16(6), o[1][6]); S[1][1][1] = EX(S[1][1][1]); PIN(S[1][1]); SBAR(); \
-    VRD16(10); SBAR(); o[0][7] = MF16(__builtin_bit_cast(bf16x8, pa[0][0]), VFR16(7), o[0][7]); S[1][1][2] = EX(S[1][1][2]); PIN(S[1][1]); SBAR(); \
+    VRD16(15); SBAR(); o[0][7] = MF16(__builtin_bit_cast(bf16x8, pa[0][0]), VFR16(7), o[0][7]); S[1][1][2] = EX(S[1][1][2]); PIN(S[1][1]); SBAR(); \
     SBAR(); o[1][7] = MF16(__builtin_bit_cast(bf16x8, pa[1][0]), VFR16(7), o[1][7]); S[1][1][3] = EX(S[1][1][3]); PIN(S[1][1]); SBAR(); \
-    VRD16(11); if (GL) { KRD16(0); } SBAR(); ls[0] = MF16(__builtin_bit_cast(bf16x8, pa[0][1]), onesb, ls[0]); o[0][0] = MF16(__builtin_bit_cast(bf16x8, pa[0][1]), VFR16(8), o[0][0]); S[2][0][0] = EX(S[2][0][0]); pa[0][0][0] = cvtpk_s(S[0][0][0], S[0][0][1]); PIN(S[2][0]); PIN(pa[0][0]); SBAR(); \
+    if (GL) { KRD16(0); } SBAR(); ls[0] = MF16(__builtin_bit_cast(bf16x8, pa[0][1]), onesb, ls[0]); o[0][0] = MF16(__builtin_bit_cast(bf16x8, pa[0][1]), VFR16(8), o[0][0]); S[2][0][0] = EX(S[2][0][0]); pa[0][0][0] = cvtpk_s(S[0][0][0], S[0][0][1]); PIN(S[2][0]); PIN(pa[0][0]); SBAR(); \
     SBAR(); ls[1] = MF16(__builtin_bit_cast(bf16x8, pa[1][1]), onesb, ls[1]); o[1][0] = MF16(__builtin_bit_cast(bf16x8, pa[1][1]), VFR16(8), o[1][0]); S[2][0][1] = EX(S[2][0][1]); pa[0][0][1] = cvtpk_s(S[0][0][2], S[0][0][3]); PIN(S[2][0]); PIN(pa[0][0]); SBAR(); \
-    VRD16(12); if (GL) { KRD16(1); } SBAR(); o[0][1] = MF16(__builtin_bit_cast(bf16x8, pa[0][1]), VFR16(9), o[0][1]); S[2][0][2] = EX(S[2][0][2]); pa[0][0][2] = cvtpk_s(S[1][0][0], S[1][0][1]); PIN(S[2][0]); PIN(pa[0][0]); SBAR(); \
+    if (GL) { KRD16(1); } SBAR(); o[0][1] = MF16(__builtin_bit_cast(bf16x8, pa[0][1]), VFR16(9), o[0][1]); S[2][0][2] = EX(S[2][0][2]); pa[0][0][2] = cvtpk_s(S[1][0][0], S[1][0][1]); PIN(S[2][0]); PIN(pa[0][0]); SBAR(); \
     SBAR(); o[1][1] = MF16(__builtin_bit_cast(bf16x8, pa[1][1]), VFR16(9), o[1][1]); S[2][0][3] = EX(S[2][0][3]); pa[0][0][3] = cvtpk_s(S[1][0][2], S[1][0][3]); PIN(S[2][0]); PIN(pa[0][0]); SBAR(); \
-    VRD16(13); if (GL) { KRD16(2); } SBAR(); o[0][2] = MF16(__builtin_bit_cast(bf16x8, pa[0][1]), VFR16(10), o[0][2]); S[2][1][0] = EX(S[2][1][0]); pa[1][0][0] = cvtpk_s(S[0][1][0], S[0][1][1]); PIN(S[2][1]); PIN(pa[1][0]); SBAR(); \
+    if (GL) { KRD16(2); } SBAR(); o[0][2] = MF16(__builtin_bit_cast(bf16x8, pa[0][1]), VFR16(10), o[0][2]); S[2][1][0] = EX(S[2][1][0]); pa[1][0][0] = cvtpk_s(S[0][1][0], S[0][1][1]); PIN(S[2][1]); PIN(pa[1][0]); SBAR(); \
     SBAR(); o[1][2] = MF16(__builtin_bit_cast(bf16x8, pa[1][1]), VFR16(10), o[1][2]); S[2][1][1] = EX(S[2][1][1]); pa[1][0][1] = cvtpk_s(S[0][1][2], S[0][1][3]); PIN(S[2][1]); PIN(pa[1][0]); SBAR(); \
-    VRD16(14); if (GL) { KRD16(3); } SBAR(); o[0][3] = MF16(__builtin_bit_cast(bf16x8, pa[0][1]), VFR16(11), o[0][3]); S[2][1][2] = EX(S[2][1][2]); pa[1][0][2] = cvtpk_s(S[1][1][0], S[1][1][1]); PIN(S[2][1]); PIN(pa[1][0]); SBAR(); \
+    if (GL) { KRD16(3); } SBAR(); o[0][3] = MF16(__builtin_bit_cast(bf16x8, pa[0][1]), VFR16(11), o[0][3]); S[2][1][2] = EX(S[2][1][2]); pa[1][0][2] = cvtpk_s(S[1][1][0], S[1][1][1]); PIN(S[2][1]); PIN(pa[1][0]); SBAR(); \
     SBAR(); o[1][3] = MF16(__builtin_bit_cast(bf16x8, pa[1][1]), VFR16(11), o[1][3]); S[2][1][3] = EX(S[2][1][3]); pa[1][0][3] = cvtpk_s(S[1][1][2], S[1][1][3]); PIN(S[2][1]); PIN(pa[1][0]); SBAR(); \
-    VRD16(15); if (GL) { KRD16(4); } SBAR(); o[0][4] = MF16(__builtin_bit_cast(bf16x8, pa[0][1]), VFR16(12), o[0][4]); S[3][0][0] = EX(S[3][0][0]); PIN(S[3][0]); SBAR(); \
+    if (GL) { KRD16(4); } SBAR(); o[0][4] = MF16(__builtin_bit_cast(bf16x8, pa[0][1]), VFR16(12), o[0][4]); S[3][0][0] = EX(S[3][0][0]); PIN(S[3][0]); SBAR(); \
     SBAR(); o[1][4] = MF16(__builtin_bit_cast(bf16x8, pa[1][1]), VFR16(12), o[1][4]); S[3][0][1] = EX(S[3][0][1]); PIN(S[3][0]); SBAR(); \
     if (GL) { KRD16(5); } SBAR(); o[0][5] = MF16(__builtin_bit_cast(bf16x8, pa[0][1]), VFR16(13), o[0][5]); S[3][0][2] = EX(S[3][0][2]); PIN(S[3][0]); SBAR(); \
     SBAR(); o[1][5] = MF16(__builtin_bit_cast(bf16x8, pa[1][1]), VFR16(13), o[1][5]); S[3][0][3] = EX(S[3][0][3]); PIN(S[3][0]); SBAR(); \
@@ -814,10 +822,10 @@
       for (int j = 0; j < 8; ++j) KRD16(j); }
     ATT_WAIT_BAR(4);
     for (int t = 1; t <= NT - 4; t += 4) {
-        STEP_D16(t, true, true, true, 1, 2, 0, 0, 3);     ATT_WAIT_BAR(4);
-        STEP_D16(t + 1, true, true, true, 2, 3, 1, 1, 0); ATT_WAIT_BAR(4);
-        STEP_D16(t + 2, true, true, true, 3, 0, 2, 2, 1); ATT_WAIT_BAR(4);
-        STEP_D16(t + 3, true, true, true, 0, 1, 3, 3, 2); ATT_WAIT_BAR(4);
+        STEP_D16(t, true, true, true, 1, 2, 0, 0, 3);     ATT_WAIT_BARV(4);
+        STEP_D16(t + 1, true, true, true, 2, 3, 1, 1, 0); ATT_WAIT_BARV(4);
+        STEP_D16(t + 2, true, true, true, 3, 0, 2, 2, 1); ATT_WAIT_BARV(4);
+        STEP_D16(t + 3, true, true, true, 0, 1, 3, 3, 2); ATT_WAIT_BARV(4);
     }
     STEP_D16(NT - 3, false, true, true, 1, 2, 0, 0, 3);   ATT_WAIT_BAR(2);
     STEP_D16(NT - 2, false, false, true, 2, 3, 1, 1, 0);  ATT_WAIT_BAR(0);
@@ -1184,33 +1192,29 @@
 __device__ __forceinline__ void peer_block(int tok0, float* X1, const unsigned short* X1B, const int* TKI, const float* TKS, __amdgpu_buffer_rsrc_t U8r, __amdgpu_buffer_rsrc_t V6, const float* USC, const float* VSC,
                                            const float* finw, pw_ptr L, int lane) {
     const int g = lane >> 3, m = lane & 7, g16 = 16 * g, lo16 = 16 * m, hi8 = NEXP * 128 + 8 * m;
-    {
-        int tia[PT], tib[PT]; v4u xba[PT], xbb[PT];
-#pragma unroll
-        for (int t = 0; t < PT; ++t) { const size_t tk = (size_t)(tok0 + t); tia[t] = TKI[tk * 128 + lane]; tib[t] = TKI[tk * 128 + 64 + lane];
-            const v4u* xb = (const v4u*)(X1B + tk * D + 16 * lane); xba[t] = xb[0]; xbb[t] = xb[1]; }
-#pragma unroll
-        for (int t = 0; t < PT; ++t) {
-            *(LAS int*)(L + PW_REC + t * 512 + lane * 4) = tia[t]; *(LAS int*)(L + PW_REC + t * 512 + 256 + lane * 4) = tib[t];
-            *(LAS int*)(L + PW_ACT + t * 512 + lane * 4) = 0; *(LAS int*)(L + PW_ACT + t * 512 + 256 + lane * 4) = 0;
-            float ss = 0.f, am = 0.f; float xv[16];
-            const v4u xb0 = xba[t], xb1 = xbb[t];
-#pragma unroll
-            for (int q = 0; q < 4; ++q) { const unsigned w0 = (q < 2) ? xb0[2 * (q & 1)] : xb1[2 * (q & 1)], w1 = (q < 2) ? xb0[2 * (q & 1) + 1] : xb1[2 * (q & 1) + 1];
-                const f32x4 a = {__uint_as_float(w0 << 16), __uint_as_float(w0 & 0xffff0000u), __uint_as_float(w1 << 16), __uint_as_float(w1 & 0xffff0000u)};
-                ss += a[0] * a[0] + a[1] * a[1] + a[2] * a[2] + a[3] * a[3];
-                am = fmaxf(am, fmaxf(fmaxf(fabsf(a[0]), fabsf(a[1])), fmaxf(fabsf(a[2]), fabsf(a[3])))); xv[4 * q] = a[0]; xv[4 * q + 1] = a[1]; xv[4 * q + 2] = a[2]; xv[4 * q + 3] = a[3]; }
-            am = row16_max(am); am = fmaxf(am, __shfl_xor(am, 16)); am = fmaxf(am, __shfl_xor(am, 32)); am = fmaxf(am, 1e-30f);
-            const float qs = 127.0f / am; v4u xq;
-#pragma unroll
-            for (int q = 0; q < 4; ++q) { unsigned w = 0u;
-#pragma unroll
-                for (int j = 0; j < 4; ++j) w |= ((unsigned)(int)rintf(xv[4 * q + j] * qs) & 0xffu) << (8 * j);
-                xq[q] = w; }
-            *(LAS v4u*)(L + PW_Y + t * 1024 + 16 * lane) = xq;
-            const float r = 1.0f / sqrtf(wave_sum(ss) * (1.0f / D) + EPS);
-            *(LAS float*)(L + PW_R + t * 8) = r; *(LAS float*)(L + PW_R + t * 8 + 4) = r * am * (1.0f / 127.0f);
-        }
+#pragma unroll
+    for (int t = 0; t < PT; ++t) {
+        const size_t tk = (size_t)(tok0 + t);
+        const size_t rk0 = ((size_t)(lane >> 4) * M + tk) * 16 + (lane & 15), rk1 = rk0 + (size_t)4 * M * 16;
+        *(LAS int*)(L + PW_REC + t * 512 + lane * 4) = TKI[rk0]; *(LAS int*)(L + PW_REC + t * 512 + 256 + lane * 4) = TKI[rk1];
+        *(LAS int*)(L + PW_ACT + t * 512 + lane * 4) = 0; *(LAS int*)(L + PW_ACT + t * 512 + 256 + lane * 4) = 0;
+        const v4u* xb = (const v4u*)(X1B + tk * D + 16 * lane); float ss = 0.f, am = 0.f; float xv[16];
+        const v4u xb0 = xb[0], xb1 = xb[1];
+#pragma unroll
+        for (int q = 0; q < 4; ++q) { const unsigned w0 = (q < 2) ? xb0[2 * (q & 1)] : xb1[2 * (q & 1)], w1 = (q < 2) ? xb0[2 * (q & 1) + 1] : xb1[2 * (q & 1) + 1];
+            const f32x4 a = {__uint_as_float(w0 << 16), __uint_as_float(w0 & 0xffff0000u), __uint_as_float(w1 << 16), __uint_as_float(w1 & 0xffff0000u)};
+            ss += a[0] * a[0] + a[1] * a[1] + a[2] * a[2] + a[3] * a[3];
+            am = fmaxf(am, fmaxf(fmaxf(fabsf(a[0]), fabsf(a[1])), fmaxf(fabsf(a[2]), fabsf(a[3])))); xv[4 * q] = a[0]; xv[4 * q + 1] = a[1]; xv[4 * q + 2] = a[2]; xv[4 * q + 3] = a[3]; }
+        am = row16_max(am); am = fmaxf(am, __shfl_xor(am, 16)); am = fmaxf(am, __shfl_xor(am, 32)); am = fmaxf(am, 1e-30f);
+        const float qs = 127.0f / am; v4u xq;
+#pragma unroll
+        for (int q = 0; q < 4; ++q) { unsigned w = 0u;
+#pragma unroll
+            for (int j = 0; j < 4; ++j) w |= ((unsigned)(int)rintf(xv[4 * q + j] * qs) & 0xffu) << (8 * j);
+            xq[q] = w; }
+        *(LAS v4u*)(L + PW_Y + t * 1024 + 16 * lane) = xq;
+        const float r = 1.0f / sqrtf(wave_sum(ss) * (1.0f / D) + EPS);
+        if (lane == 0) { *(LAS float*)(L + PW_R + t * 8) = r; *(LAS float*)(L + PW_R + t * 8 + 4) = r * am * (1.0f / 127.0f); }
     }
     Row6 bb[NB][NPB]; recv_t rv;
     {
@@ -1233,25 +1237,20 @@
             ap[0] += (m & 1) ? rq[2] : rq[0]; ap[4] += (m & 1) ? rq[3] : rq[1];
         }
     }
-    {
-        float sa[PT], sb[PT], ua[PT], ub[PT], va[PT], vb[PT]; int ia[PT], ib[PT];
-#pragma unroll
-        for (int t = 0; t < PT; ++t) { const size_t tk = (size_t)(tok0 + t);
-            ia[t] = *(const LAS int*)(L + PW_REC + t * 512 + lane * 4); ib[t] = *(const LAS int*)(L + PW_REC + t * 512 + 256 + lane * 4);
-            sa[t] = TKS[tk * 128 + lane]; sb[t] = TKS[tk * 128 + 64 + lane]; }
-#pragma unroll
-        for (int t = 0; t < PT; ++t) { ua[t] = USC[ia[t]]; ub[t] = USC[ib[t]]; va[t] = VSC[ia[t]]; vb[t] = VSC[ib[t]]; }
-#pragma unroll
-        for (int t = 0; t < PT; ++t) {
-            const float r = *(const LAS float*)(L + PW_R + t * 8), rx = *(const LAS float*)(L + PW_R + t * 8 + 4);
-            const float s0 = sa[t] * r, s1 = sb[t] * r;
-            const float e0 = __expf(s0 - row16_max(s0)), e1 = __expf(s1 - row16_max(s1));
-            const float g0 = e0 / row16_sum(e0), g1 = e1 / row16_sum(e1);
-            const float a0 = (float)*(const LAS int*)(L + PW_ACT + t * 512 + lane * 4) * rx * ua[t], a1 = (float)*(const LAS int*)(L + PW_ACT + t * 512 + 256 + lane * 4) * rx * ub[t];
-            const float w0 = g0 * 0.5f * a0 * (1.0f + erff(a0 * 0.70710678118654752f)) * va[t], w1 = g1 * 0.5f * a1 * (1.0f + erff(a1 * 0.70710678118654752f)) * vb[t];
-            { const h2g h0 = {(_Float16)w0, (_Float16)w0}, h1 = {(_Float16)w1, (_Float16)w1};
-              *(LAS unsigned*)(L + PW_ACT + t * 512 + lane * 4) = __builtin_bit_cast(unsigned, h0); *(LAS unsigned*)(L + PW_ACT + t * 512 + 256 + lane * 4) = __builtin_bit_cast(unsigned, h1); }
-        }
+#pragma unroll
+    for (int t = 0; t < PT; ++t) {
+        const size_t tk = (size_t)(tok0 + t);
+        const float r = *(const LAS float*)(L + PW_R + t * 8), rx = *(const LAS float*)(L + PW_R + t * 8 + 4);
+        const int i0 = *(const LAS int*)(L + PW_REC + t * 512 + lane * 4), i1 = *(const LAS int*)(L + PW_REC + t * 512 + 256 + lane * 4);
+        const size_t rk0 = ((size_t)(lane >> 4) * M + tk) * 16 + (lane & 15), rk1 = rk0 + (size_t)4 * M * 16;
+        const float s0 = TKS[rk0] * r, s1 = TKS[rk1] * r;
+        const float e0 = __expf(s0 - row16_max(s0)), e1 = __expf(s1 - row16_max(s1));
+        const float g0 = e0 / row16_sum(e0), g1 = e1 / row16_sum(e1);
+        const f32x2c sc0 = *(const f32x2c*)(USC + 2 * i0), sc1 = *(const f32x2c*)(USC + 2 * i1);
+        const float a0 = (float)*(const LAS int*)(L + PW_ACT + t * 512 + lane * 4) * rx * sc0.x, a1 = (float)*(const LAS int*)(L + PW_ACT + t * 512 + 256 + lane * 4) * rx * sc1.x;
+        const float w0 = g0 * 0.5f * a0 * (1.0f + erff(a0 * 0.70710678118654752f)) * sc0.y, w1 = g1 * 0.5f * a1 * (1.0f + erff(a1 * 0.70710678118654752f)) * sc1.y;
+        { const h2g h0 = {(_Float16)w0, (_Float16)w0}, h1 = {(_Float16)w1, (_Float16)w1};
+          *(LAS unsigned*)(L + PW_ACT + t * 512 + lane * 4) = __builtin_bit_cast(unsigned, h0); *(LAS unsigned*)(L + PW_ACT + t * 512 + 256 + lane * 4) = __builtin_bit_cast(unsigned, h1); }
     }
     {
 #pragma unroll
@@ -1279,27 +1278,19 @@
             *(LAS v2u*)(L + PW_Y + t * 2048 + (256 * c + 32 * m + 4 * g) * 2) = (v2u){__builtin_bit_cast(unsigned, o2[0]), __builtin_bit_cast(unsigned, o2[1])};
         }
     }
-    {
-        v4u xba[PT], xbb[PT]; f32x4 fw[4];
-#pragma unroll
-        for (int t = 0; t < PT; ++t) { const v4u* xb = (const v4u*)(X1B + (size_t)(tok0 + t) * D + 16 * lane); xba[t] = xb[0]; xbb[t] = xb[1]; }
-#pragma unroll
-        for (int q = 0; q < 4; ++q) fw[q] = *(const f32x4*)(finw + 16 * lane + 4 * q);
-#pragma unroll
-        for (int t = 0; t < PT; ++t) {
-            float* xr = X1 + (size_t)(tok0 + t) * D + 16 * lane;
-            const v4u xb0 = xba[t], xb1 = xbb[t];
-            float x2[16]; float s2 = 0.f;
-#pragma unroll
-            for (int q = 0; q < 4; ++q) { const unsigned w0 = (q < 2) ? xb0[2 * (q & 1)] : xb1[2 * (q & 1)], w1 = (q < 2) ? xb0[2 * (q & 1) + 1] : xb1[2 * (q & 1) + 1];
-                const f32x4 a = {__uint_as_float(w0 << 16), __uint_as_float(w0 & 0xffff0000u), __uint_as_float(w1 << 16), __uint_as_float(w1 & 0xffff0000u)}; const v2u yb = *(const LAS v2u*)(L + PW_Y + t * 2048 + (16 * lane + 4 * q) * 2);
-                const unsigned yu0 = yb[0], yu1 = yb[1]; const h2g y0 = __builtin_bit_cast(h2g, yu0), y1 = __builtin_bit_cast(h2g, yu1); const f32x4 y = {(float)y0.x, (float)y0.y, (float)y1.x, (float)y1.y};
-                x2[4 * q] = a[0] + y[0]; x2[4 * q + 1] = a[1] + y[1]; x2[4 * q + 2] = a[2] + y[2]; x2[4 * q + 3] = a[3] + y[3];
-                s2 += x2[4 * q] * x2[4 * q] + x2[4 * q + 1] * x2[4 * q + 1] + x2[4 * q + 2] * x2[4 * q + 2] + x2[4 * q + 3] * x2[4 * q + 3]; }
-            const float r2 = 1.0f / sqrtf(wave_sum(s2) * (1.0f / D) + EPS);
-#pragma unroll
-            for (int q = 0; q < 4; ++q) { const f32x4 a = fw[q]; f32x4 o; o[0] = x2[4 * q] * r2 * a[0]; o[1] = x2[4 * q + 1] * r2 * a[1]; o[2] = x2[4 * q + 2] * r2 * a[2]; o[3] = x2[4 * q + 3] * r2 * a[3]; *(f32x4*)(xr + 4 * q) = o; }
-        }
+#pragma unroll
+    for (int t = 0; t < PT; ++t) {
+        float* xr = X1 + (size_t)(tok0 + t) * D + 4 * lane; const unsigned short* xb = X1B + (size_t)(tok0 + t) * D + 4 * lane;
+        float x2[16]; float s2 = 0.f;
+#pragma unroll
+        for (int q = 0; q < 4; ++q) { const v2u xw = *(const v2u*)(xb + 256 * q); const unsigned w0 = xw[0], w1 = xw[1];
+            const f32x4 a = {__uint_as_float(w0 << 16), __uint_as_float(w0 & 0xffff0000u), __uint_as_float(w1 << 16), __uint_as_float(w1 & 0xffff0000u)}; const v2u yb = *(const LAS v2u*)(L + PW_Y + t * 2048 + (256 * q + 4 * lane) * 2);
+            const unsigned yu0 = yb[0], yu1 = yb[1]; const h2g y0 = __builtin_bit_cast(h2g, yu0), y1 = __builtin_bit_cast(h2g, yu1); const f32x4 y = {(float)y0.x, (float)y0.y, (float)y1.x, (float)y1.y};
+            x2[4 * q] = a[0] + y[0]; x2[4 * q + 1] = a[1] + y[1]; x2[4 * q + 2] = a[2] + y[2]; x2[4 * q + 3] = a[3] + y[3];
+            s2 += x2[4 * q] * x2[4 * q] + x2[4 * q + 1] * x2[4 * q + 1] + x2[4 * q + 2] * x2[4 * q + 2] + x2[4 * q + 3] * x2[4 * q + 3]; }
+        const float r2 = 1.0f / sqrtf(wave_sum(s2) * (1.0f / D) + EPS);
+#pragma unroll
+        for (int q = 0; q < 4; ++q) { const f32x4 a = *(const f32x4*)(finw + 256 * q + 4 * lane); f32x4 o; o[0] = x2[4 * q] * r2 * a[0]; o[1] = x2[4 * q + 1] * r2 * a[1]; o[2] = x2[4 * q + 2] * r2 * a[2]; o[3] = x2[4 * q + 3] * r2 * a[3]; *(f32x4*)(xr + 256 * q) = o; }
     }
 }
 __global__ void __launch_bounds__(NWAVES * 64, 2) mk_fwd(Params P) {
@@ -1338,10 +1329,13 @@
           } }
         for (int rw = gw; rw < 2 * NEXP; rw += NGW) {
             const bool isv = rw >= NEXP; const int row = isv ? rw - NEXP : rw;
-            const float* src = (isv ? P.pv : P.pu) + (size_t)row * D + 16 * lane;
+            const float* src = (isv ? P.pv : P.pu) + (size_t)row * D + 4 * lane;
+            LAS float* stg = (LAS float*)(lds + wave * 16384 + 12288);
+#pragma unroll
+            for (int q = 0; q < 4; ++q) *(LAS f32x4*)(stg + 256 * q + 4 * lane) = *(const f32x4*)(src + 256 * q);
             float v[16]; float am = 0.f;
 #pragma unroll
-            for (int q = 0; q < 4; ++q) { f32x4 t = *(const f32x4*)(src + 4 * q);
+            for (int q = 0; q < 4; ++q) { f32x4 t = *(const LAS f32x4*)(stg + 16 * lane + 4 * q);
                 if (!isv) t = t * *(const f32x4*)(P.ffn_norm + 16 * lane + 4 * q);
                 v[4 * q] = t[0]; v[4 * q + 1] = t[1]; v[4 * q + 2] = t[2]; v[4 * q + 3] = t[3];
                 am = fmaxf(am, fmaxf(fmaxf(fabsf(t[0]), fabsf(t[1])), fmaxf(fabsf(t[2]), fabsf(t[3])))); }
@@ -1356,7 +1350,7 @@
                     w4[q] = w; }
                 unsigned* dst = (unsigned*)(U8 + (size_t)(lane >> 3) * NEXP * 128 + (size_t)row * 128 + 16 * (lane & 7));
                 dst[0] = w4[0]; dst[1] = w4[1]; dst[2] = w4[2]; dst[3] = w4[3];
-                if (lane == 0) USC[row] = a1 * (1.0f / 127.0f);
+                if (lane == 0) USC[2 * row] = a1 * (1.0f / 127.0f);
                 continue;
             }
             const float sc = (am > 1e-30f) ? exp2f(floorf(log2f(7.5f / am))) : 1.0f;
@@ -1376,7 +1370,7 @@
             const int j8 = (lane >> 1) & 7;
             if ((lane & 1) == 0) { unsigned* dst = (unsigned*)(sa + 16 * j8); dst[0] = (unsigned)W0; dst[1] = (unsigned)(W0 >> 32); dst[2] = W1; }
             else { *(unsigned*)(sa + 16 * j8 + 12) = (unsigned)W0; unsigned* dst = (unsigned*)(sb + 8 * j8); dst[0] = (unsigned)(W0 >> 32); dst[1] = W1; }
-            if (lane == 0) VSC[row] = 1.0f / sc;
+            if (lane == 0) USC[2 * row + 1] = 1.0f / sc;
         }
         for (int i = gt; i < SEQ * 32 + 128 * 16 + 64 * 16; i += NGT) {
             if (i < SEQ * 32) { const int t = i >> 5, k = i & 31; const float inv = (float)pow(10000.0, -(double)(2 * k) / 64.0); ROPEA[i] = cs_of((float)t * inv); }
```

After: 3.113 ms. -3.3%, faster.
